# Kernel optimization log

Measured on AMD Instinct MI355X. Metric: run time of the kernel, lower is better.

The kernel has to match this reference:

```python
"""One inference step (DEPTH layers) of a hybrid streaming encoder trunk.

Layer (macaron, pre-RMSNorm, plain residuals):
  x = x + 1/2 * SwiGLU_1(RMSNorm(x))
  h = RMSNorm(x); one combined input projection h @ w_in, columns partitioned into
      GLA q|k|v|output-gate|low-rank forget-gate input, SWA q|k|v, merge gate GLA|SWA
  branch A: gated linear attention (GLA, per-token forward recurrence, evaluated in 64-frame blocks)
  branch B: chunk-causal sliding-window GQA (window 128 rounded to whole chunks) with per-head sinks, NoPE
  m = sigmoid(g_A) * (o_A @ w_branch_gla) + sigmoid(g_B) * (o_B @ w_branch_swa);  x = x + m @ w_out
  x = x + 1/2 * SwiGLU_2(RMSNorm(x))
Final RMSNorm.

Inputs:
  x_prompt (BATCH, SEQ, D_MODEL), x_sample (DEC_BATCH, DEC_SEQ, D_MODEL)
  state_gla   (DEPTH, DEC_BATCH, GLA_HEADS, GLA_DK, GLA_DV)  GLA recurrent matrix state
  cache_swa_k (DEPTH, DEC_BATCH, WINDOW, SWA_KV_HEADS, SWA_HD) newest WINDOW key rows
  cache_swa_v (DEPTH, DEC_BATCH, WINDOW, SWA_KV_HEADS, SWA_HD) newest WINDOW value rows
  followed by the layer weights (leading DEPTH axis) and the final norm gain.
Output tuple:
  (y_prompt (BATCH, SEQ, D_MODEL),
   y_sample (DEC_BATCH, DEC_SEQ, D_MODEL),
   state_gla_prompt   (DEPTH, BATCH, GLA_HEADS, GLA_DK, GLA_DV),
   cache_swa_k_prompt (DEPTH, BATCH, WINDOW, SWA_KV_HEADS, SWA_HD),
   cache_swa_v_prompt (DEPTH, BATCH, WINDOW, SWA_KV_HEADS, SWA_HD),
   state_gla_sample   (DEPTH, DEC_BATCH, GLA_HEADS, GLA_DK, GLA_DV),
   cache_swa_k_sample (DEPTH, DEC_BATCH, WINDOW, SWA_KV_HEADS, SWA_HD),
   cache_swa_v_sample (DEPTH, DEC_BATCH, WINDOW, SWA_KV_HEADS, SWA_HD))
"""
import jax, jax.numpy as jnp
from jax import lax

D_MODEL = 1024
BATCH = 8
SEQ = 4096
DEPTH = 1
DEC_BATCH = 8
DEC_SEQ = 32

CHUNK = 64
EPS = 1e-6
GLA_HEADS = 4
GLA_DK = 128
GLA_DV = 256
GLA_RANK = 16
GLA_TAU = 16.0
SWA_HEADS = 16
SWA_KV_HEADS = 2
SWA_HD = 64
SWA_GROUP = SWA_HEADS // SWA_KV_HEADS
WINDOW = 128
WIN_CHUNKS = WINDOW // CHUNK
D_FF = 2816

GLA_QK_W = GLA_HEADS * GLA_DK
GLA_V_W = GLA_HEADS * GLA_DV
SWA_Q_W = SWA_HEADS * SWA_HD
SWA_KV_W = SWA_KV_HEADS * SWA_HD
SPLITS = (GLA_QK_W, GLA_QK_W, GLA_V_W, GLA_V_W, GLA_RANK,
          SWA_Q_W, SWA_KV_W, SWA_KV_W, D_MODEL, D_MODEL)
IN_W = sum(SPLITS)


def rmsnorm(x, g):
    xf = x.astype(jnp.float32)
    y = xf * lax.rsqrt(jnp.mean(xf * xf, axis=-1, keepdims=True) + EPS)
    return (y * g.astype(jnp.float32)).astype(x.dtype)


def half_swiglu(x, norm_g, w_in, w_out):
    h = rmsnorm(x, norm_g)
    gate, up = jnp.split(h @ w_in, 2, axis=-1)
    return x + 0.5 * ((jax.nn.silu(gate) * up) @ w_out)


def in_projection(h, w_in):
    idx, off = [], 0
    for s in SPLITS[:-1]:
        off += s
        idx.append(off)
    return jnp.split(h @ w_in, idx, axis=-1)


def gla_features(q, k, v, glr, w_gate_up, b_gate):
    B, T, _ = q.shape
    def heads(a, d):
        return a.reshape(B, T, GLA_HEADS, d).transpose(0, 2, 1, 3)
    q = heads(q, GLA_DK) * (GLA_DK ** -0.5)
    k = heads(k, GLA_DK)
    v = heads(v, GLA_DV)
    logit = (glr @ w_gate_up + b_gate).astype(jnp.float32)
    log_alpha = heads(jax.nn.log_sigmoid(logit) / GLA_TAU, GLA_DK)
    return q, k, v, log_alpha


def gla_block(S, q, k, v, la):
    """Per-token GLA recurrence S_t = diag(alpha_t) S_{t-1} + k_t^T v_t, o_t = q_t S_t,
    evaluated exactly for one block of L frames. S (B,H,DK,DV); q,k,la (B,H,L,DK); v (B,H,L,DV)."""
    q, k, v = (a.astype(jnp.float32) for a in (q, k, v))
    L = q.shape[2]
    b = jnp.cumsum(la, axis=2)
    causal = jnp.arange(L)[:, None] >= jnp.arange(L)[None, :]
    diff = b[:, :, :, None, :] - b[:, :, None, :, :]
    decay = jnp.exp(jnp.where(causal[None, None, :, :, None], diff, -jnp.inf))
    A = jnp.einsum('bhtd,bhsd,bhtsd->bhts', q, k, decay)
    o = A @ v + jnp.einsum('bhtd,bhde->bhte', q * jnp.exp(b), S)
    bL = b[:, :, -1:, :]
    S_new = jnp.exp(bL[:, :, 0, :])[..., None] * S + \
        jnp.einsum('bhsd,bhse->bhde', k * jnp.exp(bL - b), v)
    return S_new, o


def gla_prompt(q, k, v, la):
    B, H, S, _ = q.shape
    nc = S // CHUNK
    def blocks(a):
        return a.reshape(B, H, nc, CHUNK, a.shape[-1]).transpose(2, 0, 1, 3, 4)
    S0 = jnp.zeros((B, H, GLA_DK, GLA_DV), jnp.float32)
    S_fin, o = lax.scan(lambda s, c: gla_block(s, *c), S0,
                        (blocks(q), blocks(k), blocks(v), blocks(la)))
    o = o.transpose(1, 2, 0, 3, 4).reshape(B, H, S, GLA_DV)
    return o, S_fin


def sink_softmax(s, sinks):
    """s (..., KVH, G, q, j) float32; sinks (SWA_HEADS,) learned per-head sink logits."""
    sk = sinks.astype(jnp.float32).reshape(SWA_KV_HEADS, SWA_GROUP)[:, :, None, None]
    m = jnp.maximum(jnp.max(s, axis=-1, keepdims=True), sk)
    p = jnp.exp(s - m)
    return p / (jnp.sum(p, axis=-1, keepdims=True) + jnp.exp(sk - m))


def swa_prompt(q, k, v, sinks):
    """Banded chunk-causal window: query chunk c reads key chunks c-WIN_CHUNKS..c."""
    B, S, _ = q.shape
    nc = S // CHUNK
    nk = (WIN_CHUNKS + 1) * CHUNK
    pad = WIN_CHUNKS * CHUNK
    q = q.reshape(B, nc, CHUNK, SWA_KV_HEADS, SWA_GROUP, SWA_HD)
    k = k.reshape(B, S, SWA_KV_HEADS, SWA_HD)
    v = v.reshape(B, S, SWA_KV_HEADS, SWA_HD)
    def band(a):
        ap = jnp.pad(a, ((0, 0), (pad, 0), (0, 0), (0, 0)))
        ap = ap.reshape(B, nc + WIN_CHUNKS, CHUNK, SWA_KV_HEADS, SWA_HD)
        return jnp.concatenate([ap[:, i:i + nc] for i in range(WIN_CHUNKS + 1)], axis=2)
    kb, vb = band(k), band(v)
    key_pos = (jnp.arange(nc) * CHUNK)[:, None] - pad + jnp.arange(nk)[None, :]
    valid = key_pos >= 0
    s = jnp.einsum('bcqkgd,bcjkd->bckgqj', q, kb).astype(jnp.float32) * (SWA_HD ** -0.5)
    s = jnp.where(valid[None, :, None, None, None, :], s, -jnp.inf)
    p = sink_softmax(s, sinks)
    o = jnp.einsum('bckgqj,bcjkd->bcqkgd', p.astype(vb.dtype), vb).reshape(B, S, SWA_Q_W)
    return o, k[:, -WINDOW:], v[:, -WINDOW:]


def swa_sample(q, k, v, sinks, cache_k, cache_v):
    """New frames open a new chunk: they read the cached WINDOW rows and each other."""
    B, T, _ = q.shape
    q = q.reshape(B, T, SWA_KV_HEADS, SWA_GROUP, SWA_HD)
    k_all = jnp.concatenate([cache_k.astype(k.dtype), k.reshape(B, T, SWA_KV_HEADS, SWA_HD)], axis=1)
    v_all = jnp.concatenate([cache_v.astype(v.dtype), v.reshape(B, T, SWA_KV_HEADS, SWA_HD)], axis=1)
    s = jnp.einsum('bqkgd,bjkd->bkgqj', q, k_all).astype(jnp.float32) * (SWA_HD ** -0.5)
    p = sink_softmax(s, sinks)
    o = jnp.einsum('bkgqj,bjkd->bqkgd', p.astype(v_all.dtype), v_all).reshape(B, T, SWA_Q_W)
    n = cache_k.shape[1]
    return o, k_all[:, -n:], v_all[:, -n:]


def token_mixing(x, norm_g, w_in, w_gate_up, b_gate, gla_norm_g, sinks,
                 w_br_gla, w_br_swa, w_out, state_gla=None, cache_k=None, cache_v=None):
    B, T, _ = x.shape
    h = rmsnorm(x, norm_g)
    gq, gk, gv, gr, glr, sq, sk, sv, gate_gla, gate_swa = in_projection(h, w_in)
    q, k, v, la = gla_features(gq, gk, gv, glr, w_gate_up, b_gate)
    if state_gla is None:
        o_gla, s_gla = gla_prompt(q, k, v, la)
    else:
        s_gla, o_gla = gla_block(state_gla.astype(jnp.float32), q, k, v, la)
    o_gla = rmsnorm(o_gla, gla_norm_g).astype(h.dtype)
    o_gla = o_gla.transpose(0, 2, 1, 3).reshape(B, T, GLA_V_W) * jax.nn.silu(gr)
    if cache_k is None:
        o_swa, k_keep, v_keep = swa_prompt(sq, sk, sv, sinks)
    else:
        o_swa, k_keep, v_keep = swa_sample(sq, sk, sv, sinks, cache_k, cache_v)
    merged = jax.nn.sigmoid(gate_gla) * (o_gla @ w_br_gla) + jax.nn.sigmoid(gate_swa) * (o_swa @ w_br_swa)
    return x + merged @ w_out, s_gla, k_keep, v_keep


def macaron_layer(x, ffn1, mix, ffn2, state_gla=None, cache_k=None, cache_v=None):
    x = half_swiglu(x, *ffn1)
    x, s_gla, k_keep, v_keep = token_mixing(x, *mix, state_gla=state_gla, cache_k=cache_k, cache_v=cache_v)
    x = half_swiglu(x, *ffn2)
    return x, s_gla, k_keep, v_keep


def setup_inputs(seed: int = 0) -> dict:
    key = jax.random.key(seed)
    ks = jax.random.split(key, 24)
    f32 = jnp.float32
    def nrm(k, shape, scale):
        return jax.random.normal(k, shape, f32) * scale
    L = DEPTH
    return {
        "x_prompt": nrm(ks[0], (BATCH, SEQ, D_MODEL), 1.0),
        "x_sample": nrm(ks[1], (DEC_BATCH, DEC_SEQ, D_MODEL), 1.0),
        "state_gla": nrm(ks[2], (L, DEC_BATCH, GLA_HEADS, GLA_DK, GLA_DV), 1.0),
        "cache_swa_k": nrm(ks[3], (L, DEC_BATCH, WINDOW, SWA_KV_HEADS, SWA_HD), 1.0),
        "cache_swa_v": nrm(ks[4], (L, DEC_BATCH, WINDOW, SWA_KV_HEADS, SWA_HD), 1.0),
        "norm_ffn1": 1.0 + nrm(ks[5], (L, D_MODEL), 0.02),
        "w_ffn1_in": nrm(ks[6], (L, D_MODEL, 2 * D_FF), D_MODEL ** -0.5),
        "w_ffn1_out": nrm(ks[7], (L, D_FF, D_MODEL), D_FF ** -0.5),
        "norm_mix": 1.0 + nrm(ks[8], (L, D_MODEL), 0.02),
        "w_in": nrm(ks[9], (L, D_MODEL, IN_W), D_MODEL ** -0.5),
        "w_gla_gate_up": nrm(ks[10], (L, GLA_RANK, GLA_QK_W), GLA_RANK ** -0.5),
        "b_gla_gate": nrm(ks[11], (L, GLA_QK_W), 0.1),
        "gla_norm": 1.0 + nrm(ks[12], (L, GLA_DV), 0.02),
        "swa_sinks": nrm(ks[13], (L, SWA_HEADS), 0.5),
        "w_branch_gla": nrm(ks[14], (L, GLA_V_W, D_MODEL), GLA_V_W ** -0.5),
        "w_branch_swa": nrm(ks[15], (L, SWA_Q_W, D_MODEL), SWA_Q_W ** -0.5),
        "w_out": nrm(ks[16], (L, D_MODEL, D_MODEL), D_MODEL ** -0.5),
        "norm_ffn2": 1.0 + nrm(ks[17], (L, D_MODEL), 0.02),
        "w_ffn2_in": nrm(ks[18], (L, D_MODEL, 2 * D_FF), D_MODEL ** -0.5),
        "w_ffn2_out": nrm(ks[19], (L, D_FF, D_MODEL), D_FF ** -0.5),
        "norm_final": 1.0 + nrm(ks[20], (D_MODEL,), 0.02),
    }


def reference(x_prompt, x_sample, state_gla, cache_swa_k, cache_swa_v,
              norm_ffn1, w_ffn1_in, w_ffn1_out, norm_mix, w_in, w_gla_gate_up, b_gla_gate,
              gla_norm, swa_sinks, w_branch_gla, w_branch_swa, w_out,
              norm_ffn2, w_ffn2_in, w_ffn2_out, norm_final):
    yp, ys = x_prompt, x_sample
    sg_p, sk_p, sv_p, sg_s, sk_s, sv_s = [], [], [], [], [], []
    for l in range(DEPTH):
        ffn1 = (norm_ffn1[l], w_ffn1_in[l], w_ffn1_out[l])
        mix = (norm_mix[l], w_in[l], w_gla_gate_up[l], b_gla_gate[l], gla_norm[l], swa_sinks[l],
               w_branch_gla[l], w_branch_swa[l], w_out[l])
        ffn2 = (norm_ffn2[l], w_ffn2_in[l], w_ffn2_out[l])
        yp, g_p, k_p, v_p = macaron_layer(yp, ffn1, mix, ffn2)
        ys, g_s, k_s, v_s = macaron_layer(ys, ffn1, mix, ffn2, state_gla[l], cache_swa_k[l], cache_swa_v[l])
        sg_p.append(g_p); sk_p.append(k_p); sv_p.append(v_p)
        sg_s.append(g_s); sk_s.append(k_s); sv_s.append(v_s)
    y_prompt = rmsnorm(yp, norm_final)
    y_sample = rmsnorm(ys, norm_final)
    return (y_prompt, y_sample,
            jnp.stack(sg_p), jnp.stack(sk_p), jnp.stack(sv_p),
            jnp.stack(sg_s), jnp.stack(sk_s), jnp.stack(sv_s))
```

## Files before the change

### kernel.hip

```cpp
#include <hip/hip_runtime.h>
#include <hip/hip_cooperative_groups.h>
#include <cstdio>
#include <cstdint>
namespace cg = cooperative_groups;


constexpr int D = 1024, NB = 8, SEQ = 4096, DEC_T = 32;
constexpr int MP = NB * SEQ, MS = NB * DEC_T, M = MP + MS;
constexpr int FF = 2816;
constexpr int GH = 4, GDK = 128, GDV = 256, GRANK = 16;
constexpr int SH = 16, SKV = 2, SHD = 64, WINDOW = 128;
constexpr float EPS = 1e-6f;
constexpr float LOG2E = 1.4426950408889634f;
constexpr int NA = 18 * 256;
constexpr int NBP = 8 * 256;
constexpr int S_GQ = 0, S_GK = 512, S_GV = 1024, S_GR = 2048, S_GLR = 3072, S_SQ = 3088, S_SK = 4112, S_SV = 4240, S_GG = 4368, S_GS = 5392, IN_W = 6416;

constexpr size_t O_Y = 0;
constexpr size_t O_SGP = (size_t)M * D;
constexpr size_t O_CKP = O_SGP + (size_t)NB * GH * GDK * GDV;
constexpr size_t O_CVP = O_CKP + (size_t)NB * WINDOW * SKV * SHD;
constexpr size_t O_SGS = O_CVP + (size_t)NB * WINDOW * SKV * SHD;
constexpr size_t O_CKS = O_SGS + (size_t)NB * GH * GDK * GDV;
constexpr size_t O_CVS = O_CKS + (size_t)NB * WINDOW * SKV * SHD;
constexpr size_t O_END = O_CVS + (size_t)NB * WINDOW * SKV * SHD;

constexpr size_t MiB = 1u << 20;
constexpr size_t R1 = (size_t)M * D * 2;
constexpr size_t WS_CTL = 0;
constexpr size_t WS_W1T = 1 * MiB;
constexpr size_t WS_W1OT = WS_W1T + (size_t)2 * FF * D * 2;
constexpr size_t WS_WAT = WS_W1OT + (size_t)D * FF * 2;
constexpr size_t WS_WBT = WS_WAT + (size_t)NA * D * 2;
constexpr size_t WS_WBRT = WS_WBT + (size_t)NBP * D * 2;
constexpr size_t WS_WOUTT = WS_WBRT + (size_t)D * 2 * D * 2;
constexpr size_t WS_W2T = WS_WOUTT + (size_t)D * D * 2;
constexpr size_t WS_W2OT = WS_W2T + (size_t)2 * FF * D * 2;
constexpr size_t WS_SSQ0 = WS_W2OT + (size_t)D * FF * 2;
constexpr size_t SSQ_BYTES = (size_t)M * 16 * 4;
constexpr size_t WS_SSQA = WS_SSQ0 + SSQ_BYTES;
constexpr size_t WS_SSQB = WS_SSQA + SSQ_BYTES;
constexpr int NUNIT_G = NB * 64 * GH + NB * GH;
constexpr size_t SSQS_BYTES = (size_t)MS * 64 * 4;
constexpr size_t WS_SSQ0S = WS_SSQB + SSQ_BYTES, WS_SSQAS = WS_SSQ0S + SSQS_BYTES, WS_SSQBS = WS_SSQAS + SSQS_BYTES;
constexpr size_t WS_GDEC = WS_SSQBS + SSQS_BYTES;
constexpr size_t WS_XB = (WS_GDEC + (size_t)NUNIT_G * 128 * 4 + 4095) & ~(size_t)4095;
constexpr size_t WS_T0 = WS_XB + R1;
constexpr size_t WS_T1 = WS_T0 + R1;
constexpr size_t WS_T2 = WS_T1 + R1;
constexpr size_t WS_T7 = WS_T2 + R1;
constexpr size_t WS_T8 = WS_T7 + R1;
constexpr size_t WS_SKV = WS_T8 + R1;
constexpr size_t WS_ABUF = WS_SKV + (size_t)M * 256 * 2;
constexpr size_t WS_GLR = WS_ABUF + (size_t)M * 256 * 2;
constexpr size_t WS_XSLOT = (WS_GLR + (size_t)M * 16 * 4 + 4095) & ~(size_t)4095;
constexpr size_t WS_END = WS_XSLOT + (size_t)(MP / 256) * 256 * 4 * 4;
constexpr int CW_PAN = 13312, CW_PAN_STRIDE = 16;
constexpr size_t WS_ACT = WS_T0;
static_assert((size_t)M * FF * 2 <= 5 * R1, "act overlay");
static_assert(WS_END <= 512 * MiB, "workspace map must fit 512 MiB");

constexpr int RING_BYTES = 131072;
constexpr int PHASE_LDS = 155648;
constexpr int MISC_OFF = PHASE_LDS + 320;
constexpr int LDS_BYTES = 159744;
constexpr int NWAVES = 8;

#define GAS __attribute__((address_space(1)))
#define LAS __attribute__((address_space(3)))
typedef unsigned short bf16;
typedef unsigned v4u __attribute__((ext_vector_type(4)));
typedef unsigned v2u __attribute__((ext_vector_type(2)));
typedef float f32x4 __attribute__((ext_vector_type(4)));
typedef float f32x16 __attribute__((ext_vector_type(16)));
typedef short bf16x8 __attribute__((ext_vector_type(8)));
typedef float f32x2_t __attribute__((ext_vector_type(2)));
typedef __bf16 bf16x2_t __attribute__((ext_vector_type(2)));
#define LDS_WAIT() asm volatile("s_waitcnt lgkmcnt(0)" ::: "memory")
#define VM_WAIT() asm volatile("s_waitcnt vmcnt(0)" ::: "memory")
#define LDS_BAR() do { asm volatile("s_waitcnt lgkmcnt(0)" ::: "memory"); __builtin_amdgcn_s_barrier(); asm volatile("" ::: "memory"); } while (0)
__device__ __forceinline__ unsigned pk2(float lo, float hi) { f32x2_t v = {lo, hi}; bf16x2_t b = __builtin_convertvector(v, bf16x2_t); return __builtin_bit_cast(unsigned, b); }
__device__ __forceinline__ unsigned short f2bf(float f) { return (unsigned short)(pk2(f, 0.f) & 0xffffu); }
__device__ __forceinline__ float bf2f(unsigned short b) { return __uint_as_float((unsigned)b << 16); }
__device__ __forceinline__ float bflo(unsigned w) { return __uint_as_float(w << 16); }
__device__ __forceinline__ float bfhi(unsigned w) { return __uint_as_float(w & 0xffff0000u); }
__device__ __forceinline__ float fast_exp2(float x) { return __builtin_amdgcn_exp2f(x); }
__device__ __forceinline__ float fast_exp(float x) { return __builtin_amdgcn_exp2f(x * LOG2E); }
__device__ __forceinline__ float fast_rcp(float x) { return __builtin_amdgcn_rcpf(x); }
__device__ __forceinline__ float sigmoidf_(float x) { return fast_rcp(1.0f + fast_exp(-x)); }
__device__ __forceinline__ float siluf_(float x) { return x * sigmoidf_(x); }
__device__ __forceinline__ float wave_sum(float v) {
#pragma unroll
    for (int o = 1; o < 64; o <<= 1) v += __shfl_xor(v, o);
    return v;
}
__device__ __forceinline__ void rows_rstd(float (&rs)[2][4], const float* ssqp, int row0, int fq) {
    f32x4 q[2][4];
#pragma unroll
    for (int ai = 0; ai < 2; ++ai)
#pragma unroll
        for (int m = 0; m < 4; ++m) q[ai][m] = *(const f32x4*)(ssqp + (size_t)(row0 + ai * 128 + m * 16) * 16 + fq * 4);
#pragma unroll
    for (int ai = 0; ai < 2; ++ai)
#pragma unroll
        for (int m = 0; m < 4; ++m) { float s = (q[ai][m].x + q[ai][m].y) + (q[ai][m].z + q[ai][m].w); s += __shfl_xor(s, 16); s += __shfl_xor(s, 32); rs[ai][m] = __builtin_amdgcn_rsqf(s * (1.0f / D) + EPS); }
}
__device__ __forceinline__ float row_rstd(const float* ssqp, int row) {
    const f32x4* p = (const f32x4*)(ssqp + (size_t)row * 16);
    const f32x4 a = p[0], b = p[1], c = p[2], d = p[3];
    const float s = ((a.x + a.y) + (a.z + a.w)) + ((b.x + b.y) + (b.z + b.w)) + ((c.x + c.y) + (c.z + c.w)) + ((d.x + d.y) + (d.z + d.w));
    return __builtin_amdgcn_rsqf(s * (1.0f / D) + EPS);
}

namespace pg8 {
#define PG8_LAS __attribute__((address_space(3)))
typedef unsigned short bf16_t;
typedef unsigned u32x4 __attribute__((ext_vector_type(4)));
constexpr int BM = 256, BK = 64, HALF = 128, HTB = HALF * BK * 2, STAGE_BYTES = 8 * HTB, NXCD = 8, WGM = 8;
__host__ __device__ __forceinline__ int lds_byte(int r, int c) { const int st = (r >> 4) * 2 + (c >> 5), rr = r & 15, cc = c & 31, ob = rr * 64 + cc * 2; return st * 1024 + (ob ^ (((ob >> 9) & 1) << 5)); }
__host__ __device__ __forceinline__ void stage_rc(int b, int& R, int& C) { const int st = b / 1024, sb = b % 1024, swz = sb ^ (((sb >> 9) & 1) << 5); R = (st >> 1) * 16 + swz / 64; C = (st & 1) * 32 + (swz % 64) / 2; }
__host__ __device__ __forceinline__ int perm32(int rho) { const int n = rho >> 4, i = rho & 15; return 8 * (i >> 2) + 4 * n + (i & 3); }

struct Unit { int pm, pn, sub; };
struct Gemm { const bf16_t* A0; const bf16_t* A1; const bf16_t* Bt; int lda, ldb, K, nsub; };

struct StaticOrder {
    int nM, nN, nwg, G, c, nsub;
    __device__ void init(int nM_, int nN_, int nsub_, int G_, int c_) { nM = nM_; nN = nN_; nwg = nM * nN; G = G_; c = c_; nsub = nsub_; }
    __device__ bool next(int i, Unit& u) const {
        const int ti = i / nsub; u.sub = i - ti * nsub;
        const long L = (long)ti * G + c; if (L >= nwg) return false;
        int wgid = (int)L; { const int q = nwg / NXCD, r = nwg % NXCD, xcd = wgid % NXCD, off = wgid / NXCD; wgid = (xcd < r ? xcd * (q + 1) : r * (q + 1) + (xcd - r) * q) + off; }
        const int nig = WGM * nN, gid = wgid / nig, fm = gid * WGM, gsz = (nM - fm) < WGM ? (nM - fm) : WGM;
        u.pm = fm + ((wgid % nig) % gsz); u.pn = (wgid % nig) / gsz; return true;
    }
};

typedef f32x4 Acc[2][2][4][2];

struct EpiSwiglu {
    static constexpr bool PERM = true, FUSED = false;
    bf16_t* O; const float* ssqp;
    __device__ __forceinline__ bool keep(const Unit&) const { return false; }
    __device__ __forceinline__ void operator()(Acc& acc, const Unit& u, int wr, int wc, int fr, int fq) const {
        const int row0 = u.pm * BM + wr * 64 + fr, col0 = u.pn * HALF + wc * 32 + 8 * fq;
        float rsa[2][4]; rows_rstd(rsa, ssqp, row0, fq);
#pragma unroll
        for (int ai = 0; ai < 2; ++ai)
#pragma unroll
            for (int m = 0; m < 4; ++m) {
                const int row = row0 + ai * HALF + m * 16; const float rs = rsa[ai][m];
                float o[8];
#pragma unroll
                for (int n = 0; n < 2; ++n)
#pragma unroll
                    for (int j = 0; j < 4; ++j) { const float g = acc[ai][0][m][n][j] * rs, up = acc[ai][1][m][n][j] * rs; o[n * 4 + j] = siluf_(g) * up; }
                u32x4 w; w.x = pk2(o[0], o[1]); w.y = pk2(o[2], o[3]); w.z = pk2(o[4], o[5]); w.w = pk2(o[6], o[7]);
                *(u32x4*)(O + (size_t)row * FF + col0) = w;
            }
    }
};
template <bool RES_BF16> struct EpiResid {
    static constexpr bool PERM = true, FUSED = false;
    const float* res_f32; bf16_t* XBo; float* ssqp; float alpha;
    __device__ __forceinline__ bool keep(const Unit&) const { return false; }
    __device__ __forceinline__ void operator()(Acc& acc, const Unit& u, int wr, int wc, int fr, int fq) const {
        const int col0 = u.pn * BM + wc * 32 + 8 * fq;
        const char* rbase = (const char*)XBo + (size_t)u.pm * BM * D * 2; const unsigned loff = (unsigned)((wr * 64 + fr) * D + col0) * 2u;
        u32x4 rb[2][4][2];
        if (RES_BF16) {
#pragma unroll
            for (int ai = 0; ai < 2; ++ai)
#pragma unroll
                for (int m = 0; m < 4; ++m)
#pragma unroll
                    for (int bj = 0; bj < 2; ++bj) rb[ai][m][bj] = *(const u32x4*)(rbase + (size_t)((ai * HALF + m * 16) * D + bj * HALF) * 2 + loff);
        }
#pragma unroll
        for (int ai = 0; ai < 2; ++ai)
#pragma unroll
            for (int m = 0; m < 4; ++m) {
                const int row = u.pm * BM + ai * HALF + wr * 64 + m * 16 + fr;
                float ss = 0.f;
#pragma unroll
                for (int bj = 0; bj < 2; ++bj) {
                    const size_t off = (size_t)row * D + col0 + bj * HALF;
                    f32x4 r0, r1;
                    if (RES_BF16) { const u32x4 q = rb[ai][m][bj]; r0 = (f32x4){bflo(q.x), bfhi(q.x), bflo(q.y), bfhi(q.y)}; r1 = (f32x4){bflo(q.z), bfhi(q.z), bflo(q.w), bfhi(q.w)}; }
                    else { r0 = *(const f32x4*)(res_f32 + off); r1 = *(const f32x4*)(res_f32 + off + 4); }
                    const f32x4 v0 = r0 + acc[ai][bj][m][0] * alpha, v1 = r1 + acc[ai][bj][m][1] * alpha;
                    u32x4 w; w.x = pk2(v0[0], v0[1]); w.y = pk2(v0[2], v0[3]); w.z = pk2(v1[0], v1[1]); w.w = pk2(v1[2], v1[3]);
                    *(u32x4*)((char*)rbase + (size_t)((ai * HALF + m * 16) * D + bj * HALF) * 2 + loff) = w;
                    ss += (v0[0] * v0[0] + v0[1] * v0[1]) + (v0[2] * v0[2] + v0[3] * v0[3]) + (v1[0] * v1[0] + v1[1] * v1[1]) + (v1[2] * v1[2] + v1[3] * v1[3]);
                }
                ss += __shfl_xor(ss, 16); ss += __shfl_xor(ss, 32);
                if (ssqp && fq == 0) ssqp[(size_t)row * 16 + u.pn * 4 + wc] = ss;
                if (!RES_BF16 && (m & 1)) asm volatile("" ::: "memory");
            }
    }
};
struct EpiProjA {
    static constexpr bool PERM = true, FUSED = false;
    bf16_t *QK, *V, *SQ, *GR, *SKVb; float* GLR; float* out; const float* ssqp;
    __device__ __forceinline__ bool keep(const Unit&) const { return false; }
    __device__ __forceinline__ void operator()(Acc& acc, const Unit& u, int wr, int wc, int fr, int fq) const {
        const int pn = u.pn;
        bf16_t* dst; int ld = D, cbase; float scale = 1.f; int mode = 0;
        if (pn < 4) { dst = QK; cbase = pn * BM; if (pn < 2) scale = 0.08838834764831845f; }
        else if (pn < 8) { dst = V; cbase = (pn - 4) * BM; }
        else if (pn < 12) { dst = SQ; cbase = (pn - 8) * BM; scale = 0.125f * LOG2E; }
        else if (pn < 16) { dst = GR; cbase = (pn - 12) * BM; mode = 1; }
        else if (pn == 16) { dst = SKVb; ld = 256; cbase = 0; mode = 2; }
        else { dst = SKVb; cbase = 0; mode = 3; }
        float rsa[2][4]; rows_rstd(rsa, ssqp, u.pm * BM + wr * 64 + fr, fq);
#pragma unroll
        for (int ai = 0; ai < 2; ++ai)
#pragma unroll
            for (int m = 0; m < 4; ++m) {
                const int row = u.pm * BM + ai * HALF + wr * 64 + m * 16 + fr; const float rs = rsa[ai][m] * scale;
#pragma unroll
                for (int bj = 0; bj < 2; ++bj) {
                    const int within = bj * HALF + wc * 32 + 8 * fq;
                    f32x4 v0 = acc[ai][bj][m][0] * rs, v1 = acc[ai][bj][m][1] * rs;
                    if (mode == 3) { if (within < GRANK) { *(f32x4*)(GLR + (size_t)row * 16 + within) = v0; *(f32x4*)(GLR + (size_t)row * 16 + within + 4) = v1; } continue; }
                    if (mode == 1) {
#pragma unroll
                        for (int j = 0; j < 4; ++j) { v0[j] = siluf_(v0[j]); v1[j] = siluf_(v1[j]); }
                    }
                    u32x4 w; w.x = pk2(v0[0], v0[1]); w.y = pk2(v0[2], v0[3]); w.z = pk2(v1[0], v1[1]); w.w = pk2(v1[2], v1[3]);
                    *(u32x4*)(dst + (size_t)row * ld + cbase + within) = w;
                    if (mode == 2) {
                        float* cp = nullptr;
                        if (u.pm >= MP / BM) { const int rs_ = row - MP, bs = rs_ >> 5, t = rs_ & 31; cp = out + (bj == 0 ? O_CKS : O_CVS) + ((size_t)(bs * WINDOW + 96 + t)) * 128 + (within & 127); }
                        else if ((u.pm & 15) == 15 && ai == 1) { const int b = row >> 12, t = row & 4095; cp = out + (bj == 0 ? O_CKP : O_CVP) + ((size_t)(b * WINDOW + (t - (SEQ - WINDOW)))) * 128 + (within & 127); }
                        if (cp) { *(f32x4*)cp = v0; *(f32x4*)(cp + 4) = v1; }
                    }
                }
            }
    }
};
struct EpiProjB {
    static constexpr bool PERM = true, FUSED = false;
    bf16_t *R, *SS; const float* ssqp;
    __device__ __forceinline__ bool keep(const Unit&) const { return false; }
    __device__ __forceinline__ void operator()(Acc& acc, const Unit& u, int wr, int wc, int fr, int fq) const {
        const int row0 = u.pm * BM + wr * 64 + fr, col0 = u.pn * HALF + wc * 32 + 8 * fq;
        float rsa[2][4]; rows_rstd(rsa, ssqp, row0, fq);
#pragma unroll
        for (int ai = 0; ai < 2; ++ai)
#pragma unroll
            for (int m = 0; m < 4; ++m) {
                const int row = row0 + ai * HALF + m * 16; const float rs = rsa[ai][m];
                float r[8], ss[8];
#pragma unroll
                for (int n = 0; n < 2; ++n)
#pragma unroll
                    for (int j = 0; j < 4; ++j) { const float eg = fast_exp(-acc[ai][0][m][n][j] * rs), es = fast_exp(-acc[ai][1][m][n][j] * rs);
                        ss[n * 4 + j] = fast_rcp(1.0f + es); r[n * 4 + j] = (1.0f + es) * fast_rcp(1.0f + eg); }
                u32x4 w; w.x = pk2(r[0], r[1]); w.y = pk2(r[2], r[3]); w.z = pk2(r[4], r[5]); w.w = pk2(r[6], r[7]);
                *(u32x4*)(R + (size_t)row * D + col0) = w;
                w.x = pk2(ss[0], ss[1]); w.y = pk2(ss[2], ss[3]); w.z = pk2(ss[4], ss[5]); w.w = pk2(ss[6], ss[7]);
                *(u32x4*)(SS + (size_t)row * D + col0) = w;
            }
    }
};
struct EpiBranch {
    static constexpr bool PERM = true, FUSED = false;
    const bf16_t *R, *SS; bf16_t* O;
    __device__ __forceinline__ bool keep(const Unit& u) const { return u.sub == 0; }
    __device__ __forceinline__ void operator()(Acc& acc, const Unit& u, int wr, int wc, int fr, int fq) const {
        const int col0 = u.pn * BM + wc * 32 + 8 * fq;
        const bf16_t* G = u.sub == 0 ? R : SS;
        const size_t tbase = (size_t)u.pm * BM * D * 2; const unsigned loff = (unsigned)((wr * 64 + fr) * D + col0) * 2u;
        const char* gbase = (const char*)G + tbase; char* obase = (char*)O + tbase;
        u32x4 gq[2][4][2];
#pragma unroll
        for (int ai = 0; ai < 2; ++ai)
#pragma unroll
            for (int m = 0; m < 4; ++m)
#pragma unroll
                for (int bj = 0; bj < 2; ++bj) gq[ai][m][bj] = *(const u32x4*)(gbase + (size_t)((ai * HALF + m * 16) * D + bj * HALF) * 2 + loff);
#pragma unroll
        for (int ai = 0; ai < 2; ++ai)
#pragma unroll
            for (int m = 0; m < 4; ++m) {
#pragma unroll
                for (int bj = 0; bj < 2; ++bj) {
                    const u32x4 s = gq[ai][m][bj];
                    const float gv[8] = {bflo(s.x), bfhi(s.x), bflo(s.y), bfhi(s.y), bflo(s.z), bfhi(s.z), bflo(s.w), bfhi(s.w)};
                    if (u.sub == 0) {
#pragma unroll
                        for (int j = 0; j < 4; ++j) { acc[ai][bj][m][0][j] *= gv[j]; acc[ai][bj][m][1][j] *= gv[4 + j]; }
                    } else {
                        float o[8];
#pragma unroll
                        for (int j = 0; j < 4; ++j) { o[j] = acc[ai][bj][m][0][j] * gv[j]; o[4 + j] = acc[ai][bj][m][1][j] * gv[4 + j]; }
                        u32x4 w; w.x = pk2(o[0], o[1]); w.y = pk2(o[2], o[3]); w.z = pk2(o[4], o[5]); w.w = pk2(o[6], o[7]);
                        *(u32x4*)(obase + (size_t)((ai * HALF + m * 16) * D + bj * HALF) * 2 + loff) = w;
                    }
                }
            }
    }
};
constexpr int EX_OFF = 131072;
struct EpiFinal {
    static constexpr bool PERM = true, FUSED = true;
    const bf16_t* XBr; float* Y; const float* gfin; unsigned* xslot; unsigned* cnt; float alpha;
    __device__ __forceinline__ bool keep(const Unit&) const { return false; }
    __device__ __forceinline__ void fused(Acc& acc, const Unit& u, int wr, int wc, int fr, int fq, PG8_LAS unsigned char* lds, int wid, int lane) const {
        PG8_LAS float* P = (PG8_LAS float*)(lds + EX_OFF); PG8_LAS float* Sx = (PG8_LAS float*)(lds + EX_OFF + 4096);
        const int col0 = u.pn * BM + wc * 32 + 8 * fq;
        const char* rbase = (const char*)XBr + (size_t)u.pm * BM * D * 2; const unsigned loff = (unsigned)((wr * 64 + fr) * D + col0) * 2u;
        u32x4 rq[2][4][2];
#pragma unroll
        for (int ai = 0; ai < 2; ++ai)
#pragma unroll
            for (int m = 0; m < 4; ++m)
#pragma unroll
                for (int bj = 0; bj < 2; ++bj) rq[ai][m][bj] = *(const u32x4*)(rbase + (size_t)((ai * HALF + m * 16) * D + bj * HALF) * 2 + loff);
#pragma unroll
        for (int ai = 0; ai < 2; ++ai)
#pragma unroll
            for (int m = 0; m < 4; ++m) {
                const int lr = ai * HALF + wr * 64 + m * 16 + fr;
                float ss = 0.f;
#pragma unroll
                for (int bj = 0; bj < 2; ++bj) {
                    const u32x4 rb = rq[ai][m][bj];
                    const f32x4 r0 = {bflo(rb.x), bfhi(rb.x), bflo(rb.y), bfhi(rb.y)}, r1 = {bflo(rb.z), bfhi(rb.z), bflo(rb.w), bfhi(rb.w)};
                    const f32x4 v0 = r0 + acc[ai][bj][m][0] * alpha, v1 = r1 + acc[ai][bj][m][1] * alpha;
                    acc[ai][bj][m][0] = v0; acc[ai][bj][m][1] = v1;
                    ss += (v0[0] * v0[0] + v0[1] * v0[1]) + (v0[2] * v0[2] + v0[3] * v0[3]) + (v1[0] * v1[0] + v1[1] * v1[1]) + (v1[2] * v1[2] + v1[3] * v1[3]);
                }
                ss += __shfl_xor(ss, 16); ss += __shfl_xor(ss, 32);
                if (fq == 0) P[lr * 4 + wc] = ss;
            }
        asm volatile("s_waitcnt lgkmcnt(0)" ::: "memory"); __builtin_amdgcn_s_barrier(); asm volatile("" ::: "memory");
        const int row = wid * 32 + (lane & 31);
        if (lane < 32) {
            const float s4 = (P[row * 4 + 0] + P[row * 4 + 1]) + (P[row * 4 + 2] + P[row * 4 + 3]);
            __hip_atomic_store(xslot + ((size_t)(u.pm * BM + row) * 4 + u.pn), __float_as_uint(s4), __ATOMIC_RELAXED, __HIP_MEMORY_SCOPE_AGENT);
        }
        asm volatile("s_waitcnt vmcnt(0)" ::: "memory");
        if (lane == 0) __hip_atomic_fetch_add(cnt + CW_PAN_STRIDE * u.pm, 1u, __ATOMIC_RELAXED, __HIP_MEMORY_SCOPE_AGENT);
        if (wid == 0) {
            unsigned spins = 0;
            while ((unsigned)__builtin_amdgcn_readfirstlane((int)__hip_atomic_load(cnt + CW_PAN_STRIDE * u.pm, __ATOMIC_RELAXED, __HIP_MEMORY_SCOPE_AGENT)) < 32u) { __builtin_amdgcn_s_sleep(2); if (++spins > (1u << 24)) break; }
            __builtin_amdgcn_fence(__ATOMIC_ACQUIRE, "agent");
        }
        asm volatile("s_waitcnt vmcnt(0) lgkmcnt(0)" ::: "memory"); __builtin_amdgcn_s_barrier(); asm volatile("" ::: "memory");
        if (lane < 32) {
            const unsigned* sl = xslot + (size_t)(u.pm * BM + row) * 4; float t = 0.f;
#pragma unroll
            for (int q = 0; q < 4; ++q) t += __uint_as_float(__hip_atomic_load(sl + q, __ATOMIC_RELAXED, __HIP_MEMORY_SCOPE_AGENT));
            Sx[row] = __builtin_amdgcn_rsqf(t * (1.0f / D) + EPS);
        }
        asm volatile("s_waitcnt lgkmcnt(0)" ::: "memory"); __builtin_amdgcn_s_barrier(); asm volatile("" ::: "memory");
        f32x4 gv[2][2];
#pragma unroll
        for (int bj = 0; bj < 2; ++bj) { gv[bj][0] = *(const f32x4*)(gfin + col0 + bj * HALF); gv[bj][1] = *(const f32x4*)(gfin + col0 + bj * HALF + 4); }
#pragma unroll
        for (int ai = 0; ai < 2; ++ai)
#pragma unroll
            for (int m = 0; m < 4; ++m) {
                const int lr = ai * HALF + wr * 64 + m * 16 + fr; const size_t grow = (size_t)(u.pm * BM + lr) * D; const float rs = Sx[lr];
#pragma unroll
                for (int bj = 0; bj < 2; ++bj) {
                    *(f32x4*)(Y + grow + col0 + bj * HALF) = acc[ai][bj][m][0] * rs * gv[bj][0];
                    *(f32x4*)(Y + grow + col0 + bj * HALF + 4) = acc[ai][bj][m][1] * rs * gv[bj][1];
                }
            }
    }
};

template <class Epi, bool ALIGN_EPI>
__device__ __forceinline__ void gemm_phase(PG8_LAS unsigned char* lds, const Gemm g, const StaticOrder& S, const Epi& E) {
    const int tid = threadIdx.x, wid = __builtin_amdgcn_readfirstlane(tid >> 6), lane = tid & 63, wr = wid >> 2, wc = wid & 3, fr = lane & 15, fq = lane >> 4;
    const int K = g.K, nt = K / BK;
    unsigned voffA[2], voffB[2];
#pragma unroll
    for (int i = 0; i < 2; ++i) { int R, C; stage_rc(tid * 16 + i * 8192, R, C); const int Rb = Epi::PERM ? ((R & ~31) + perm32(R & 31)) : R;
        voffA[i] = (unsigned)(R * g.lda + C) * 2u; voffB[i] = (unsigned)(Rb * g.ldb + C) * 2u; }
    const size_t kstep = (size_t)(BK * 2);
    const size_t hstepA = (size_t)HALF * g.lda * 2, hstepB = (size_t)HALF * g.ldb * 2;
    const size_t tstepA = 2 * hstepA, tstepB = 2 * hstepB;
    const unsigned ldsw = (unsigned)wid * 1024u;
    const int aoff = lds_byte(wr * 64 + fr, fq * 8), boff = lds_byte(wc * 32 + fr, fq * 8);
#define PG8_SA(b, h) (((b) * 2 + (h)) * HTB)
#define PG8_SB(b, h) ((4 + (b) * 2 + (h)) * HTB)
#define PG8_STAGE(bufoff, gbase, voff) do { _Pragma("unroll") for (int _i = 0; _i < 2; ++_i) \
        __builtin_amdgcn_global_load_lds((const unsigned*)((const char*)(gbase) + (voff)[_i]), (PG8_LAS unsigned*)(lds + (bufoff) + ldsw + _i * 8192), 16, 0, 0); } while (0)
#define PG8_LDA(dst, b, h) do { _Pragma("unroll") for (int m = 0; m < 4; ++m) _Pragma("unroll") for (int k = 0; k < 2; ++k) dst[m][k] = *(const PG8_LAS bf16x8*)(lds + PG8_SA(b, h) + aoff + m * 2048 + k * 1024); } while (0)
#define PG8_LDB(dst, b, h) do { _Pragma("unroll") for (int n = 0; n < 2; ++n) _Pragma("unroll") for (int k = 0; k < 2; ++k) dst[n][k] = *(const PG8_LAS bf16x8*)(lds + PG8_SB(b, h) + boff + n * 2048 + k * 1024); } while (0)
#define PG8_MMA(ai, bj, At, Bt) do { __builtin_amdgcn_s_setprio(1); _Pragma("unroll") for (int m = 0; m < 4; ++m) _Pragma("unroll") for (int n = 0; n < 2; ++n) _Pragma("unroll") for (int k = 0; k < 2; ++k) \
        acc[ai][bj][m][n] = __builtin_amdgcn_mfma_f32_16x16x32_bf16(Bt[n][k], At[m][k], acc[ai][bj][m][n], 0, 0, 0); __builtin_amdgcn_s_setprio(0); } while (0)
#define PG8_WAIT_V(n) asm volatile("s_waitcnt vmcnt(" #n ")" ::: "memory")
#define PG8_WAIT_L(n) asm volatile("s_waitcnt lgkmcnt(" #n ")" ::: "memory")
#define PG8_BAR __builtin_amdgcn_s_barrier()
#define PG8_SCHED __builtin_amdgcn_sched_barrier(0)
#define PG8_ABASE(u) ((const char*)((u).sub ? g.A1 : g.A0) + (size_t)(u).pm * tstepA)
#define PG8_BBASE(u) ((const char*)g.Bt + (size_t)(u).pn * tstepB + (size_t)(u).sub * K * 2)
    Unit cur, nxt; int ui = 0;
    if (!S.next(0, cur)) return;
    Acc acc;
#pragma unroll
    for (int a = 0; a < 2; ++a)
#pragma unroll
        for (int b = 0; b < 2; ++b)
#pragma unroll
            for (int m = 0; m < 4; ++m)
#pragma unroll
                for (int n = 0; n < 2; ++n) acc[a][b][m][n] = (f32x4){0.f, 0.f, 0.f, 0.f};
    bf16x8 At[4][2], B0[2][2], B1[2][2];
    const char* cA = PG8_ABASE(cur); const char* cB = PG8_BBASE(cur);
    PG8_STAGE(PG8_SB(0, 0), cB, voffB); PG8_STAGE(PG8_SB(0, 1), cB + hstepB, voffB); PG8_STAGE(PG8_SA(0, 0), cA, voffA); PG8_STAGE(PG8_SA(0, 1), cA + hstepA, voffA);
    if (wr == 1) PG8_BAR;
    PG8_WAIT_V(2); PG8_BAR;
    PG8_STAGE(PG8_SB(1, 0), cB + kstep, voffB); PG8_STAGE(PG8_SA(1, 0), cA + kstep, voffA); PG8_STAGE(PG8_SB(1, 1), cB + hstepB + kstep, voffB);
    PG8_WAIT_V(6); PG8_BAR;
    for (;;) {
        const bool has_next = S.next(ui + 1, nxt);
        const char* nA = has_next ? PG8_ABASE(nxt) : cA; const char* nB = has_next ? PG8_BBASE(nxt) : cB;
        for (int t = 0; t < nt; t += 2) {
            const bool last = (t == nt - 2);
            const char* a1 = cA + (size_t)(t + 1) * kstep;
            const char* a2 = last ? nA : cA + (size_t)(t + 2) * kstep; const char* b2 = last ? nB : cB + (size_t)(t + 2) * kstep;
            const char* a3 = a2 + kstep; const char* b3 = b2 + kstep;
            PG8_LDB(B0, 0, 0); PG8_LDB(B1, 0, 1); PG8_SCHED; PG8_LDA(At, 0, 0); PG8_STAGE(PG8_SA(1, 1), a1 + hstepA, voffA);
            PG8_WAIT_V(8); PG8_WAIT_L(0); PG8_BAR; PG8_MMA(0, 0, At, B0); PG8_MMA(0, 1, At, B1); PG8_BAR; PG8_SCHED;
            PG8_LDA(At, 0, 1); PG8_STAGE(PG8_SB(0, 0), b2, voffB); PG8_STAGE(PG8_SB(0, 1), b2 + hstepB, voffB); PG8_STAGE(PG8_SA(0, 0), a2, voffA);
            PG8_WAIT_V(8); PG8_WAIT_L(0); PG8_BAR; PG8_MMA(1, 0, At, B0); PG8_MMA(1, 1, At, B1); PG8_BAR; PG8_SCHED;
            PG8_LDB(B0, 1, 0); PG8_LDB(B1, 1, 1); PG8_SCHED; PG8_LDA(At, 1, 0); PG8_STAGE(PG8_SA(0, 1), a2 + hstepA, voffA);
            PG8_WAIT_V(8); PG8_WAIT_L(0); PG8_BAR; PG8_MMA(0, 0, At, B0); PG8_MMA(0, 1, At, B1); PG8_BAR; PG8_SCHED;
            PG8_LDA(At, 1, 1); PG8_STAGE(PG8_SB(1, 0), b3, voffB); PG8_STAGE(PG8_SB(1, 1), b3 + hstepB, voffB); PG8_STAGE(PG8_SA(1, 0), a3, voffA);
            PG8_WAIT_V(8); PG8_WAIT_L(0); PG8_BAR; PG8_MMA(1, 0, At, B0); PG8_MMA(1, 1, At, B1); PG8_BAR; PG8_SCHED;
        }
        if constexpr (ALIGN_EPI) { if (wr == 0) PG8_BAR; }
        if constexpr (Epi::FUSED) E.fused(acc, cur, wr, wc, fr, fq, lds, wid, lane); else E(acc, cur, wr, wc, fr, fq);
        if (!has_next) break;
        if (!E.keep(cur)) {
#pragma unroll
            for (int a = 0; a < 2; ++a)
#pragma unroll
                for (int b = 0; b < 2; ++b)
#pragma unroll
                    for (int m = 0; m < 4; ++m)
#pragma unroll
                        for (int n = 0; n < 2; ++n) acc[a][b][m][n] = (f32x4){0.f, 0.f, 0.f, 0.f};
        }
        cur = nxt; cA = nA; cB = nB; ++ui;
        if constexpr (ALIGN_EPI) { if (wr == 1) PG8_BAR; }
    }
    PG8_WAIT_V(0);
    if constexpr (!ALIGN_EPI) { if (wr == 0) PG8_BAR; }
    PG8_BAR;
#undef PG8_SA
#undef PG8_SB
#undef PG8_STAGE
#undef PG8_LDA
#undef PG8_LDB
#undef PG8_MMA
#undef PG8_WAIT_V
#undef PG8_WAIT_L
#undef PG8_BAR
#undef PG8_SCHED
#undef PG8_ABASE
#undef PG8_BBASE
}
}


#define XB_TMO      128
#define XB_XCNT(j)  (256  + 64 * (j))
#define XB_XSUB(j)  (1280 + 64 * (j))
#define XB_XGEN(j)  (2304 + 64 * (j))
#define XB_TOP      3328
#define XB_TOPGEN   3392
#define XCD_BAR_WORDS 3456
#define XB_SPIN_CAP (1u << 22)
__device__ __forceinline__ unsigned xb_ld(unsigned* p)              { return __hip_atomic_load(p, __ATOMIC_RELAXED, __HIP_MEMORY_SCOPE_AGENT); }
__device__ __forceinline__ unsigned xb_add(unsigned* p, unsigned v) { return __hip_atomic_fetch_add(p, v, __ATOMIC_RELAXED, __HIP_MEMORY_SCOPE_AGENT); }
__device__ __forceinline__ unsigned xb_xcc_id() { return (unsigned)__builtin_amdgcn_s_getreg((3 << 11) | 20) & 0xFu; }
#define XB_SPIN(cond, bar) do { unsigned _sp = 0; while (cond) { __builtin_amdgcn_s_sleep(1); \
    if ((++_sp & 255u) == 0u) { if (xb_ld(&(bar)[XB_TMO])) break; if (_sp > XB_SPIN_CAP) { atomicAdd(&(bar)[XB_TMO], 1u); break; } } } } while (0)
struct XcdBarrier { unsigned* bar; unsigned x; volatile LAS unsigned* st; };
__device__ __forceinline__ XcdBarrier xcd_barrier_post(unsigned* bar, volatile LAS unsigned* st) {
    XcdBarrier b; b.bar = bar; b.x = xb_xcc_id(); b.st = st;
    if (threadIdx.x == 0) (void)xb_add(&bar[XB_XCNT(b.x)], 1u);
    return b;
}
__device__ __forceinline__ void xcd_barrier_complete(unsigned* bar, unsigned x, unsigned& nloc, unsigned& nx) {
    const unsigned G = gridDim.x * gridDim.y * gridDim.z;
    unsigned sum, cnt, mine, sp = 0u;
    for (;;) {
        sum = 0u; cnt = 0u; mine = 0u;
#pragma unroll
        for (unsigned j = 0; j < 16; ++j) { const unsigned c = xb_ld(&bar[XB_XCNT(j)]); sum += c; cnt += (c > 0u) ? 1u : 0u; mine = (j == x) ? c : mine; }
        if (sum == G) break;
        __builtin_amdgcn_s_sleep(1);
        if ((++sp & 255u) == 0u) { if (xb_ld(&bar[XB_TMO])) break; if (sp > XB_SPIN_CAP) { atomicAdd(&bar[XB_TMO], 1u); break; } }
    }
    nloc = mine > 0u ? mine : 1u; nx = cnt > 0u ? cnt : 1u;
}
__device__ __forceinline__ void xcd_barrier(const XcdBarrier& b) {
    asm volatile("s_waitcnt vmcnt(0)" ::: "memory");
    __syncthreads();
    if (threadIdx.x == 0) {
        unsigned* bar = b.bar;
        __builtin_amdgcn_s_waitcnt(0);
        unsigned nloc = b.st[0], nx = b.st[1];
        if (nloc == 0u) { xcd_barrier_complete(bar, b.x, nloc, nx); b.st[0] = nloc; b.st[1] = nx; }
        const unsigned old = xb_add(&bar[XB_XSUB(b.x)], 1u);
        const unsigned gen = old / nloc;
        if (old + 1u == (gen + 1u) * nloc) {
            __builtin_amdgcn_fence(__ATOMIC_RELEASE, "agent");
            asm volatile("s_waitcnt vmcnt(0)" ::: "memory");
            const unsigned og = xb_add(&bar[XB_TOP], 1u);
            const unsigned target = (og / nx + 1u) * nx;
            if (og + 1u != target) XB_SPIN(xb_ld(&bar[XB_TOP]) < target, bar);
            xb_add(&bar[XB_XGEN(b.x)], 1u);
            __builtin_amdgcn_fence(__ATOMIC_ACQUIRE, "agent");
            asm volatile("s_waitcnt vmcnt(0)" ::: "memory");
        } else {
            XB_SPIN(xb_ld(&bar[XB_XGEN(b.x)]) == gen, bar);
            __builtin_amdgcn_fence(__ATOMIC_ACQUIRE, "agent");
            asm volatile("s_waitcnt vmcnt(0)" ::: "memory");
        }
    }
    __syncthreads();
}

struct Args { const float* in[21]; float* out; unsigned char* ws; int ph_lo, ph_hi; };
struct Frame {
    LAS unsigned char* lds;
    int tid, lane, wave, vcu, G;
    const float* const* in_unused;
    float* out; unsigned char* ws;
};

__device__ __forceinline__ void p0_item(const float* W, int N, int scol0, int nvalid, const float* gain, int gmask, bf16* WT, int ldk, int koff, int drow0, int k0, LAS float* scr, int lane) {
    const bool al16 = ((scol0 & 3) == 0) && ((N & 3) == 0) && nvalid == 32;
    if (al16) {
        f32x4 v[8];
#pragma unroll
        for (int i = 0; i < 8; ++i) { const int p_ = lane + 64 * i; v[i] = *(const f32x4*)(W + (size_t)(k0 + (p_ >> 3)) * N + scol0 + (p_ & 7) * 4); }
#pragma unroll
        for (int i = 0; i < 8; ++i) { const int p_ = lane + 64 * i, kk = p_ >> 3, c = (p_ & 7) * 4; const float g = gain ? gain[(k0 + kk) & gmask] : 1.0f;
            scr[kk * 33 + c] = v[i][0] * g; scr[kk * 33 + c + 1] = v[i][1] * g; scr[kk * 33 + c + 2] = v[i][2] * g; scr[kk * 33 + c + 3] = v[i][3] * g; }
    } else {
        float v[32];
#pragma unroll
        for (int i = 0; i < 32; ++i) { const int kk = 2 * i + (lane >> 5), c = lane & 31; v[i] = 0.f; if (c < nvalid) v[i] = W[(size_t)(k0 + kk) * N + scol0 + c]; }
#pragma unroll
        for (int i = 0; i < 32; ++i) { const int kk = 2 * i + (lane >> 5), c = lane & 31; scr[kk * 33 + c] = (gain && c < nvalid) ? v[i] * gain[(k0 + kk) & gmask] : v[i]; }
    }
    LDS_WAIT(); asm volatile("" ::: "memory");
    const int c8 = lane & 7;
#pragma unroll
    for (int j = 0; j < 4; ++j) { const int n = (lane >> 3) + 8 * j; const LAS float* s = scr + (8 * c8) * 33 + n;
        v4u o; o.x = pk2(s[0 * 33], s[1 * 33]); o.y = pk2(s[2 * 33], s[3 * 33]); o.z = pk2(s[4 * 33], s[5 * 33]); o.w = pk2(s[6 * 33], s[7 * 33]);
        *(v4u*)(WT + (size_t)(drow0 + n) * ldk + koff + k0 + 8 * c8) = o; }
    LDS_WAIT(); asm volatile("" ::: "memory");
}
__device__ __forceinline__ int map_ffn_in(int blk) { const int tile = blk >> 3, w = blk & 7; return w < 4 ? tile * 128 + w * 32 : FF + tile * 128 + (w - 4) * 32; }
__device__ __forceinline__ int map_proj_a(int blk, int& nvalid) {
    nvalid = 32;
    if (blk < 16) return S_GQ + 32 * blk;
    if (blk < 32) return S_GK + 32 * (blk - 16);
    if (blk < 64) return S_GV + 32 * (blk - 32);
    if (blk < 96) return S_SQ + 32 * (blk - 64);
    if (blk < 128) return S_GR + 32 * (blk - 96);
    if (blk < 132) return S_SK + 32 * (blk - 128);
    if (blk < 136) return S_SV + 32 * (blk - 132);
    if (blk == 136) { nvalid = GRANK; return S_GLR; }
    nvalid = 0; return 0;
}
__device__ __forceinline__ int map_proj_b(int blk) { const int tile = blk >> 3, w = blk & 7; return w < 4 ? S_GG + tile * 128 + w * 32 : S_GS + tile * 128 + (w - 4) * 32; }


constexpr int P0_I1 = (D / 64) * 176, P0_I1O = (FF / 64) * 32, P0_IA = (D / 64) * 144, P0_IB = (D / 64) * 64, P0_IBR = (D / 64) * 32, P0_IO = (D / 64) * 32;
constexpr int P0_NEARLY = P0_I1 + P0_I1O + P0_IA, P0_NLATE = P0_I1 + P0_I1O + P0_IB + 2 * P0_IBR + P0_IO;
__device__ __forceinline__ void p0_weight_item(const Args& a, int idx, LAS float* scr, int lane) {
    unsigned char* ws = a.ws;
    int r;
    if (idx < P0_NEARLY) {
        r = idx;
        if (r < P0_I1) { const int kb = r / 176, blk = r % 176; p0_item(a.in[6], 2 * FF, map_ffn_in(blk), 32, a.in[5], 1023, (bf16*)(ws + WS_W1T), D, 0, blk * 32, kb * 64, scr, lane); return; }
        r -= P0_I1;
        if (r < P0_I1O) { const int kb = r / 32, blk = r % 32; p0_item(a.in[7], D, blk * 32, 32, nullptr, 0, (bf16*)(ws + WS_W1OT), FF, 0, blk * 32, kb * 64, scr, lane); return; }
        r -= P0_I1O;
        { const int kb = r / 144, blk = r % 144; int nv; const int sc = map_proj_a(blk, nv); p0_item(a.in[9], IN_W, sc, nv, a.in[8], 1023, (bf16*)(ws + WS_WAT), D, 0, blk * 32, kb * 64, scr, lane); return; }
    }
    r = idx - P0_NEARLY;
    if (r < P0_I1) { const int kb = r / 176, blk = r % 176; p0_item(a.in[18], 2 * FF, map_ffn_in(blk), 32, a.in[17], 1023, (bf16*)(ws + WS_W2T), D, 0, blk * 32, kb * 64, scr, lane); return; }
    r -= P0_I1;
    if (r < P0_I1O) { const int kb = r / 32, blk = r % 32; p0_item(a.in[19], D, blk * 32, 32, nullptr, 0, (bf16*)(ws + WS_W2OT), FF, 0, blk * 32, kb * 64, scr, lane); return; }
    r -= P0_I1O;
    if (r < P0_IB) { const int kb = r / 64, blk = r % 64; p0_item(a.in[9], IN_W, map_proj_b(blk), 32, a.in[8], 1023, (bf16*)(ws + WS_WBT), D, 0, blk * 32, kb * 64, scr, lane); return; }
    r -= P0_IB;
    if (r < 2 * P0_IBR) { const int which = r / P0_IBR; r -= which * P0_IBR; const int kb = r / 32, blk = r % 32;
        p0_item(a.in[which ? 15 : 14], D, blk * 32, 32, which ? nullptr : a.in[12], 255, (bf16*)(ws + WS_WBRT), 2 * D, which * D, blk * 32, kb * 64, scr, lane); return; }
    r -= 2 * P0_IBR;
    { const int kb = r / 32, blk = r % 32; p0_item(a.in[16], D, blk * 32, 32, nullptr, 0, (bf16*)(ws + WS_WOUTT), D, 0, blk * 32, kb * 64, scr, lane); }
}
__device__ __forceinline__ void p0_prologue(const Args& a, Frame& F) {
    LAS float* scr = (LAS float*)(F.lds + F.wave * 16384);
    const int gw = F.vcu * NWAVES + F.wave, NGW = F.G * NWAVES;
    unsigned char* ws = a.ws;
    for (int it = gw; it < P0_NEARLY; it += NGW) p0_weight_item(a, it, scr, F.lane);
    bf16* XB = (bf16*)(ws + WS_XB); float* ssq0 = (float*)(ws + WS_SSQ0);
    for (int m0 = gw; m0 < M; m0 += 4 * NGW) {
        f32x4 v[4][4];
#pragma unroll
        for (int r = 0; r < 4; ++r) { const int m = m0 + r * NGW;
            if (m < M) { const f32x4* xr = (const f32x4*)(m < MP ? a.in[0] + (size_t)m * D : a.in[1] + (size_t)(m - MP) * D) + F.lane;
#pragma unroll
                for (int j = 0; j < 4; ++j) v[r][j] = xr[64 * j]; } }
#pragma unroll
        for (int r = 0; r < 4; ++r) { const int m = m0 + r * NGW;
            if (m < M) {
                float s = 0.f;
#pragma unroll
                for (int j = 0; j < 4; ++j) s += (v[r][j].x * v[r][j].x + v[r][j].y * v[r][j].y) + (v[r][j].z * v[r][j].z + v[r][j].w * v[r][j].w);
                s = wave_sum(s);
                unsigned long long* o8 = (unsigned long long*)(XB + (size_t)m * D) + F.lane;
#pragma unroll
                for (int j = 0; j < 4; ++j) o8[64 * j] = (unsigned long long)pk2(v[r][j].x, v[r][j].y) | ((unsigned long long)pk2(v[r][j].z, v[r][j].w) << 32);
                if (m < MP) { if (F.lane < 16) ssq0[(size_t)m * 16 + F.lane] = F.lane == 0 ? s : 0.f; }
                else ((float*)(ws + WS_SSQ0S))[(size_t)(m - MP) * 64 + F.lane] = F.lane == 0 ? s : 0.f;
            } }
    }
    const int gt = gw * 64 + F.lane, NGT = NGW * 64;
    for (int i = gt; i < 2 * NB * 96 * 32; i += NGT) {
        const int which = i / (NB * 96 * 32), r = i % (NB * 96 * 32), b = r / (96 * 32), rr = r % (96 * 32);
        const f32x4 v = *((const f32x4*)(a.in[which ? 4 : 3] + ((size_t)b * WINDOW + 32) * 128) + rr);
        *((f32x4*)(a.out + (which ? O_CVS : O_CKS) + (size_t)b * WINDOW * 128) + rr) = v;
    }
}

constexpr int SWA_KLD_B = 144;
constexpr int SWA_VLD_B = 392;
constexpr int SWA_K_OFF = 0, SWA_V_OFF = 192 * SWA_KLD_B;
__device__ __forceinline__ void swa_unit(const Args& a, Frame& F, int seq, int chunk, int kvh) {
    const int tid = F.tid, lane = F.lane, wave = F.wave, r32 = lane & 31, hi = lane >> 5;
    const bool samp = seq >= NB; const int b = samp ? seq - NB : seq;
    bf16* SQ = (bf16*)(a.ws + WS_T2); const bf16* SKVb = (const bf16*)(a.ws + WS_SKV);
    const int rowq0 = samp ? MP + b * DEC_T : b * SEQ + chunk * 64;
    const int ntb = samp ? 1 : 2, nkb = samp ? 5 : 6, kb0 = samp ? 0 : (chunk >= 2 ? 0 : (2 - chunk) * 2);
    const int nkeys = nkb * 32;
    LAS unsigned char* Kl = F.lds + SWA_K_OFF; LAS unsigned char* Vl = F.lds + SWA_V_OFF;
    __syncthreads();
    for (int it = tid; it < nkeys * 8; it += NWAVES * 64) {
        const int key = it >> 3, c8 = it & 7;
        if (key < kb0 * 32) continue;
        v4u kk, vv;
        if (samp && key < WINDOW) {
            const float* ck = a.in[3] + ((size_t)(b * WINDOW + key) * SKV + kvh) * SHD + c8 * 8; const float* cv = a.in[4] + ((size_t)(b * WINDOW + key) * SKV + kvh) * SHD + c8 * 8;
            const f32x4 k0 = *(const f32x4*)ck, k1 = *(const f32x4*)(ck + 4), v0 = *(const f32x4*)cv, v1 = *(const f32x4*)(cv + 4);
            kk.x = pk2(k0[0], k0[1]); kk.y = pk2(k0[2], k0[3]); kk.z = pk2(k1[0], k1[1]); kk.w = pk2(k1[2], k1[3]);
            vv.x = pk2(v0[0], v0[1]); vv.y = pk2(v0[2], v0[3]); vv.z = pk2(v1[0], v1[1]); vv.w = pk2(v1[2], v1[3]);
        } else {
            const int mrow = samp ? MP + b * DEC_T + (key - WINDOW) : b * SEQ + (chunk - 2) * 64 + key;
            kk = *(const v4u*)(SKVb + (size_t)mrow * 256 + kvh * 64 + c8 * 8); vv = *(const v4u*)(SKVb + (size_t)mrow * 256 + 128 + kvh * 64 + c8 * 8);
        }
        *(LAS v4u*)(Kl + key * SWA_KLD_B + c8 * 16) = kk;
        LAS unsigned short* vt = (LAS unsigned short*)(Vl + (c8 * 8) * SWA_VLD_B + key * 2);
        vt[0 * (SWA_VLD_B / 2)] = (unsigned short)(vv.x & 0xffff); vt[1 * (SWA_VLD_B / 2)] = (unsigned short)(vv.x >> 16);
        vt[2 * (SWA_VLD_B / 2)] = (unsigned short)(vv.y & 0xffff); vt[3 * (SWA_VLD_B / 2)] = (unsigned short)(vv.y >> 16);
        vt[4 * (SWA_VLD_B / 2)] = (unsigned short)(vv.z & 0xffff); vt[5 * (SWA_VLD_B / 2)] = (unsigned short)(vv.z >> 16);
        vt[6 * (SWA_VLD_B / 2)] = (unsigned short)(vv.w & 0xffff); vt[7 * (SWA_VLD_B / 2)] = (unsigned short)(vv.w >> 16);
    }
    __syncthreads();
    const int head = kvh * 8 + wave;
    const float sink2 = a.in[13][head] * LOG2E;
    for (int tb = 0; tb < ntb; ++tb) {
        bf16* qrow = SQ + (size_t)(rowq0 + tb * 32 + r32) * D + head * SHD;
        bf16x8 qf[4];
#pragma unroll
        for (int s = 0; s < 4; ++s) qf[s] = *(const bf16x8*)(qrow + s * 16 + hi * 8);
        f32x16 sacc[6];
#pragma unroll
        for (int kb = 0; kb < 6; ++kb) {
            if (kb >= kb0 && kb < nkb) {
                f32x16 c = {0.f, 0.f, 0.f, 0.f, 0.f, 0.f, 0.f, 0.f, 0.f, 0.f, 0.f, 0.f, 0.f, 0.f, 0.f, 0.f};
#pragma unroll
                for (int s = 0; s < 4; ++s) { const bf16x8 kf = *(const LAS bf16x8*)(Kl + (kb * 32 + r32) * SWA_KLD_B + s * 32 + hi * 16); c = __builtin_amdgcn_mfma_f32_32x32x16_bf16(kf, qf[s], c, 0, 0, 0); }
                sacc[kb] = c;
            }
        }
        float mx = sink2;
#pragma unroll
        for (int kb = 0; kb < 6; ++kb) if (kb >= kb0 && kb < nkb) {
#pragma unroll
            for (int r = 0; r < 16; ++r) mx = fmaxf(mx, sacc[kb][r]); }
        mx = fmaxf(mx, __shfl_xor(mx, 32));
        float l = 0.f;
#pragma unroll
        for (int kb = 0; kb < 6; ++kb) if (kb >= kb0 && kb < nkb) {
#pragma unroll
            for (int r = 0; r < 16; ++r) { const float p = fast_exp2(sacc[kb][r] - mx); sacc[kb][r] = p; l += p; } }
        l += __shfl_xor(l, 32); l += fast_exp2(sink2 - mx);
        f32x16 o[2];
#pragma unroll
        for (int db = 0; db < 2; ++db) o[db] = (f32x16){0.f, 0.f, 0.f, 0.f, 0.f, 0.f, 0.f, 0.f, 0.f, 0.f, 0.f, 0.f, 0.f, 0.f, 0.f, 0.f};
#pragma unroll
        for (int kb = 0; kb < 6; ++kb) if (kb >= kb0 && kb < nkb) {
#pragma unroll
            for (int s2 = 0; s2 < 2; ++s2) {
                v4u pw; pw.x = pk2(sacc[kb][8 * s2 + 0], sacc[kb][8 * s2 + 1]); pw.y = pk2(sacc[kb][8 * s2 + 2], sacc[kb][8 * s2 + 3]);
                pw.z = pk2(sacc[kb][8 * s2 + 4], sacc[kb][8 * s2 + 5]); pw.w = pk2(sacc[kb][8 * s2 + 6], sacc[kb][8 * s2 + 7]);
                const bf16x8 pb = __builtin_bit_cast(bf16x8, pw);
#pragma unroll
                for (int db = 0; db < 2; ++db) {
                    const LAS unsigned char* vp = Vl + (db * 32 + r32) * SWA_VLD_B + (kb * 32 + s2 * 16 + 4 * hi) * 2;
                    const v2u lo = *(const LAS v2u*)vp, hi8 = *(const LAS v2u*)(vp + 16);
                    v4u av; av.x = lo.x; av.y = lo.y; av.z = hi8.x; av.w = hi8.y;
                    o[db] = __builtin_amdgcn_mfma_f32_32x32x16_bf16(__builtin_bit_cast(bf16x8, av), pb, o[db], 0, 0, 0);
                }
            }
        }
        const float inv = fast_rcp(l);
#pragma unroll
        for (int db = 0; db < 2; ++db)
#pragma unroll
            for (int g4 = 0; g4 < 4; ++g4) {
                v2u w; w.x = pk2(o[db][4 * g4 + 0] * inv, o[db][4 * g4 + 1] * inv); w.y = pk2(o[db][4 * g4 + 2] * inv, o[db][4 * g4 + 3] * inv);
                *(v2u*)(qrow + db * 32 + 8 * g4 + 4 * hi) = w;
            }
    }
}

struct SwaRegs { v4u kk[3], vv[3]; };
__device__ __forceinline__ void swa_p_load(SwaRegs& R, const Args& a, int u, int tid) {
    const int b = u >> 7, chunk = (u >> 1) & 63, kvh = u & 1;
    const bf16* SKVb = (const bf16*)(a.ws + WS_SKV);
    const char* base = (const char*)(SKVb + ((size_t)b * SEQ + (size_t)(chunk - 2) * 64) * 256 + kvh * 64);
#pragma unroll
    for (int i = 0; i < 3; ++i) {
        const int it = tid + 512 * i, key = it >> 3, c8 = it & 7;
        R.kk[i] = (v4u){0u, 0u, 0u, 0u}; R.vv[i] = (v4u){0u, 0u, 0u, 0u};
        if (key + (chunk - 2) * 64 >= 0) { R.kk[i] = *(const v4u*)(base + (size_t)key * 512 + c8 * 16); R.vv[i] = *(const v4u*)(base + (size_t)key * 512 + 256 + c8 * 16); }
    }
}
__device__ __forceinline__ void swa_p_compute(SwaRegs& R, const Args& a, Frame& F, int u) {
    const int tid = F.tid, lane = F.lane, wave = F.wave, r32 = lane & 31, hi = lane >> 5;
    const int b = u >> 7, chunk = (u >> 1) & 63, kvh = u & 1;
    bf16* SQ = (bf16*)(a.ws + WS_T2);
    const int rowq0 = b * SEQ + chunk * 64, kb0 = chunk >= 2 ? 0 : (2 - chunk) * 2;
    LAS unsigned char* Kl = F.lds + SWA_K_OFF; LAS unsigned char* Vl = F.lds + SWA_V_OFF;
    const int head = kvh * 8 + wave;
    bf16* qrow0 = SQ + (size_t)(rowq0 + r32) * D + head * SHD;
    bf16x8 qf[2][4];
#pragma unroll
    for (int s = 0; s < 4; ++s) qf[0][s] = *(const bf16x8*)(qrow0 + s * 16 + hi * 8);
    const float sink2 = a.in[13][head] * LOG2E;
    LDS_BAR();
#pragma unroll
    for (int i = 0; i < 3; ++i) {
        const int it = tid + 512 * i, key = it >> 3, c8 = it & 7;
        *(LAS v4u*)(Kl + key * SWA_KLD_B + c8 * 16) = R.kk[i];
        LAS unsigned short* vt = (LAS unsigned short*)(Vl + (c8 * 8) * SWA_VLD_B + key * 2);
        const unsigned w_[4] = {R.vv[i].x, R.vv[i].y, R.vv[i].z, R.vv[i].w};
#pragma unroll
        for (int q = 0; q < 4; ++q) { vt[(2 * q) * (SWA_VLD_B / 2)] = (unsigned short)(w_[q] & 0xffffu); vt[(2 * q + 1) * (SWA_VLD_B / 2)] = (unsigned short)(w_[q] >> 16); }
    }
    LDS_BAR();
#pragma unroll
    for (int tb = 0; tb < 2; ++tb) {
        bf16* qrow = qrow0 + (size_t)tb * 32 * D;
        f32x16 sacc[6];
#pragma unroll
        for (int kb = 0; kb < 6; ++kb) {
            if (kb >= kb0) {
                f32x16 c = {0.f, 0.f, 0.f, 0.f, 0.f, 0.f, 0.f, 0.f, 0.f, 0.f, 0.f, 0.f, 0.f, 0.f, 0.f, 0.f};
                bf16x8 kf[4];
#pragma unroll
                for (int s = 0; s < 4; ++s) kf[s] = *(const LAS bf16x8*)(Kl + (kb * 32 + r32) * SWA_KLD_B + s * 32 + hi * 16);
#pragma unroll
                for (int s = 0; s < 4; ++s) c = __builtin_amdgcn_mfma_f32_32x32x16_bf16(kf[s], qf[tb][s], c, 0, 0, 0);
                sacc[kb] = c;
            }
        }
        if (tb == 0) {
#pragma unroll
            for (int s = 0; s < 4; ++s) qf[1][s] = *(const bf16x8*)(qrow0 + (size_t)32 * D + s * 16 + hi * 8);
        }
        float mx = sink2;
#pragma unroll
        for (int kb = 0; kb < 6; ++kb) if (kb >= kb0) {
#pragma unroll
            for (int r = 0; r < 16; ++r) mx = fmaxf(mx, sacc[kb][r]); }
        mx = fmaxf(mx, __shfl_xor(mx, 32));
        float l = 0.f;
#pragma unroll
        for (int kb = 0; kb < 6; ++kb) if (kb >= kb0) {
#pragma unroll
            for (int r = 0; r < 16; ++r) { const float p = fast_exp2(sacc[kb][r] - mx); sacc[kb][r] = p; l += p; } }
        l += __shfl_xor(l, 32); l += fast_exp2(sink2 - mx);
        f32x16 o[2];
#pragma unroll
        for (int db = 0; db < 2; ++db) o[db] = (f32x16){0.f, 0.f, 0.f, 0.f, 0.f, 0.f, 0.f, 0.f, 0.f, 0.f, 0.f, 0.f, 0.f, 0.f, 0.f, 0.f};
#pragma unroll
        for (int kb = 0; kb < 6; ++kb) if (kb >= kb0) {
            v2u vlo[2][2], vhi[2][2];
#pragma unroll
            for (int s2 = 0; s2 < 2; ++s2)
#pragma unroll
                for (int db = 0; db < 2; ++db) {
                    const LAS unsigned char* vp = Vl + (db * 32 + r32) * SWA_VLD_B + (kb * 32 + s2 * 16 + 4 * hi) * 2;
                    vlo[s2][db] = *(const LAS v2u*)vp; vhi[s2][db] = *(const LAS v2u*)(vp + 16);
                }
            bf16x8 pb[2];
#pragma unroll
            for (int s2 = 0; s2 < 2; ++s2) {
                v4u pw; pw.x = pk2(sacc[kb][8 * s2 + 0], sacc[kb][8 * s2 + 1]); pw.y = pk2(sacc[kb][8 * s2 + 2], sacc[kb][8 * s2 + 3]);
                pw.z = pk2(sacc[kb][8 * s2 + 4], sacc[kb][8 * s2 + 5]); pw.w = pk2(sacc[kb][8 * s2 + 6], sacc[kb][8 * s2 + 7]);
                pb[s2] = __builtin_bit_cast(bf16x8, pw);
            }
            asm volatile("s_waitcnt lgkmcnt(0)" ::: "memory"); __builtin_amdgcn_sched_barrier(0);
#pragma unroll
            for (int s2 = 0; s2 < 2; ++s2)
#pragma unroll
                for (int db = 0; db < 2; ++db) {
                    v4u av; av.x = vlo[s2][db].x; av.y = vlo[s2][db].y; av.z = vhi[s2][db].x; av.w = vhi[s2][db].y;
                    o[db] = __builtin_amdgcn_mfma_f32_32x32x16_bf16(__builtin_bit_cast(bf16x8, av), pb[s2], o[db], 0, 0, 0);
                }
            __builtin_amdgcn_sched_barrier(0);
        }
        const float inv = fast_rcp(l);
#pragma unroll
        for (int db = 0; db < 2; ++db)
#pragma unroll
            for (int g4 = 0; g4 < 4; ++g4) {
                v2u w; w.x = pk2(o[db][4 * g4 + 0] * inv, o[db][4 * g4 + 1] * inv); w.y = pk2(o[db][4 * g4 + 2] * inv, o[db][4 * g4 + 3] * inv);
                *(v2u*)(qrow + db * 32 + 8 * g4 + 4 * hi) = w;
            }
    }
}

constexpr int G1_GLR_OFF = 0, G1_TOT_OFF = 4096, G1_Q_OFF = 6144, G1_LD_B = 272, G1_K_OFF = G1_Q_OFF + 64 * G1_LD_B;
struct G1Regs { v4u qraw[2], kraw[2]; f32x4 gl; };
__device__ __forceinline__ void g1_load(G1Regs& R, const Args& a, int seq, int chunk, int h, int tid) {
    const bool samp = seq >= NB; const int b = samp ? seq - NB : seq;
    const int row0 = samp ? MP + b * DEC_T : b * SEQ + chunk * 64, L = samp ? DEC_T : 64;
    const bf16* QK = (const bf16*)(a.ws + WS_T0); const float* GLR = (const float*)(a.ws + WS_GLR);
#pragma unroll
    for (int j = 0; j < 2; ++j) { const int idx = tid + 512 * j, t = idx >> 4, c16 = idx & 15;
        R.qraw[j] = (v4u){0u, 0u, 0u, 0u}; R.kraw[j] = (v4u){0u, 0u, 0u, 0u};
        if (t < L) { const bf16* src = QK + (size_t)(row0 + t) * D + h * 128 + c16 * 8; R.qraw[j] = *(const v4u*)src; R.kraw[j] = *(const v4u*)(src + 512); } }
    R.gl = (f32x4){0.f, 0.f, 0.f, 0.f};
    if (tid < 256) { const int t = tid >> 2, c4 = tid & 3; if (t < L) R.gl = *(const f32x4*)(GLR + (size_t)(row0 + t) * 16 + c4 * 4); }
}
__device__ __forceinline__ void g1_compute(G1Regs& R, const float (&w)[16], float bias, const Args& a, Frame& F, int seq, int chunk, int h) {
    const int tid = F.tid, lane = F.lane, wave = F.wave, fr = lane & 15, fq = lane >> 4;
    const bool samp = seq >= NB; const int b = samp ? seq - NB : seq;
    const int row0 = samp ? MP + b * DEC_T : b * SEQ + chunk * 64, L = samp ? DEC_T : 64;
    const int uid = samp ? NB * 64 * GH + b * GH + h : (b * 64 + chunk) * GH + h;
    bf16* QK = (bf16*)(a.ws + WS_T0); bf16* KT = (bf16*)(a.ws + WS_T7); bf16* ABUF = (bf16*)(a.ws + WS_ABUF);
    float* gdec = (float*)(a.ws + WS_GDEC);
    LAS float* glr_l = (LAS float*)(F.lds + G1_GLR_OFF); LAS float* tot = (LAS float*)(F.lds + G1_TOT_OFF);
    LAS unsigned char* ql = F.lds + G1_Q_OFF; LAS unsigned char* kl = F.lds + G1_K_OFF;
    const int d = tid & 127, strip = tid >> 7, t0 = strip * 16;
    LDS_BAR();
#pragma unroll
    for (int j = 0; j < 2; ++j) { const int idx = tid + 512 * j, t = idx >> 4, c16 = idx & 15; *(LAS v4u*)(ql + t * G1_LD_B + c16 * 16) = R.qraw[j]; *(LAS v4u*)(kl + t * G1_LD_B + c16 * 16) = R.kraw[j]; }
    if (tid < 256) *(LAS f32x4*)(glr_l + (tid >> 2) * 16 + (tid & 3) * 4) = R.gl;
    LDS_BAR();
    float bc[16]; float run = 0.f;
#pragma unroll
    for (int i = 0; i < 16; ++i) {
        const int t = t0 + i; float lg = bias;
#pragma unroll
        for (int r4 = 0; r4 < 4; ++r4) { const f32x4 gv = *(const LAS f32x4*)(glr_l + t * 16 + r4 * 4); lg += gv[0] * w[r4 * 4] + gv[1] * w[r4 * 4 + 1] + gv[2] * w[r4 * 4 + 2] + gv[3] * w[r4 * 4 + 3]; }
        const float ls = fminf(lg, 0.f) - __logf(1.0f + __expf(-fabsf(lg)));
        run += (t < L) ? ls * (1.0f / 16.0f) : 0.f; bc[i] = run;
    }
    tot[strip * 128 + d] = run;
    LDS_BAR();
    float off = 0.f, bL = 0.f;
#pragma unroll
    for (int s = 0; s < 4; ++s) { const float tv = tot[s * 128 + d]; bL += tv; if (s < strip) off += tv; }
    unsigned short kp[16];
    const float ebL = __expf(bL);
#pragma unroll
    for (int i = 0; i < 16; ++i) {
        const int t = t0 + i; const float bt = bc[i] + off;
        LAS unsigned short* qe = (LAS unsigned short*)(ql + t * G1_LD_B + d * 2); LAS unsigned short* ke = (LAS unsigned short*)(kl + t * G1_LD_B + d * 2);
        const float q = bf2f(*qe), k = bf2f(*ke);
        const float eb = __expf(bt), ebi = fast_rcp(eb);
        kp[i] = f2bf(k * (ebL * ebi));
        *qe = f2bf(q * eb); *ke = f2bf(k * ebi);
    }
    { v4u o0, o1; o0.x = kp[0] | ((unsigned)kp[1] << 16); o0.y = kp[2] | ((unsigned)kp[3] << 16); o0.z = kp[4] | ((unsigned)kp[5] << 16); o0.w = kp[6] | ((unsigned)kp[7] << 16);
      o1.x = kp[8] | ((unsigned)kp[9] << 16); o1.y = kp[10] | ((unsigned)kp[11] << 16); o1.z = kp[12] | ((unsigned)kp[13] << 16); o1.w = kp[14] | ((unsigned)kp[15] << 16);
      v4u* kd = (v4u*)(KT + ((size_t)uid * 128 + d) * 64 + t0); kd[0] = o0; kd[1] = o1; }
    if (strip == 0) gdec[(size_t)uid * 128 + d] = ebL;
    LDS_BAR();
#pragma unroll
    for (int j = 0; j < 2; ++j) { const int idx = tid + 512 * j, t = idx >> 4, c16 = idx & 15;
        if (t < L) *(v4u*)(QK + (size_t)(row0 + t) * D + h * 128 + c16 * 8) = *(const LAS v4u*)(ql + t * G1_LD_B + c16 * 16); }
    const int sb = wave >> 1;
    bf16x8 kf[4];
#pragma unroll
    for (int kd = 0; kd < 4; ++kd) kf[kd] = *(const LAS bf16x8*)(kl + (sb * 16 + fr) * G1_LD_B + (kd * 32 + 8 * fq) * 2);
#pragma unroll
    for (int x = 0; x < 2; ++x) {
        const int tb = 2 * (wave & 1) + x;
        f32x4 c = {0.f, 0.f, 0.f, 0.f};
#pragma unroll
        for (int kd = 0; kd < 4; ++kd) { const bf16x8 qf = *(const LAS bf16x8*)(ql + (tb * 16 + fr) * G1_LD_B + (kd * 32 + 8 * fq) * 2); c = __builtin_amdgcn_mfma_f32_16x16x32_bf16(kf[kd], qf, c, 0, 0, 0); }
        const int t = tb * 16 + fr, s0 = sb * 16 + 4 * fq;
        float v[4];
#pragma unroll
        for (int j = 0; j < 4; ++j) v[j] = (t >= s0 + j) ? c[j] : 0.f;
        if (t < L) { v2u o; o.x = pk2(v[0], v[1]); o.y = pk2(v[2], v[3]); *(v2u*)(ABUF + (size_t)(row0 + t) * 256 + h * 64 + s0) = o; }
    }
}

constexpr int H2_A_OFF = 0, H2_A_LD = 160, H2_Q_OFF = 64 * H2_A_LD, H2_Q_LD = 288, H2_KT_OFF = H2_Q_OFF + 64 * H2_Q_LD, H2_KT_LD = 160, H2_VT_OFF = H2_KT_OFF + 128 * H2_KT_LD, H2_VT_LD = 160,
              H2_ST_OFF = H2_VT_OFF + 64 * H2_VT_LD, H2_ST_LD = 288, H2_END = H2_ST_OFF + 64 * H2_ST_LD;
constexpr int H2_BUF = 77824;
static_assert(H2_END <= H2_BUF && 2 * H2_BUF <= PHASE_LDS, "G2 LDS map");
struct H2Regs { v4u a; v4u q[2]; v4u kt[2]; v4u v; f32x4 g4; };
struct H2Off { unsigned a, q, k, v, g, o; };
template <bool SAMP> __device__ __forceinline__ void h2_load(H2Regs& R, const Args& a, const H2Off& O, int row0, int uid, int h, int es, int tid, int lane) {
    const char* bA = (const char*)(a.ws + WS_ABUF) + ((size_t)row0 * 256 + h * 64) * 2;
    const char* bQ = (const char*)(a.ws + WS_T0) + ((size_t)row0 * D + h * 128) * 2;
    const char* bK = (const char*)(a.ws + WS_T7) + (size_t)uid * 16384;
    const char* bV = (const char*)(a.ws + WS_T1) + ((size_t)row0 * D + h * 256 + es * 64) * 2;
    const char* bG = (const char*)(a.ws + WS_GDEC) + (size_t)uid * 512;
    const v4u z = {0u, 0u, 0u, 0u};
    R.a = z; if (!SAMP || (tid >> 3) < DEC_T) R.a = *(const v4u*)(bA + O.a);
#pragma unroll
    for (int j = 0; j < 2; ++j) { R.q[j] = z; if (!SAMP || j == 0) R.q[j] = *(const v4u*)(bQ + O.q + j * 65536); }
#pragma unroll
    for (int j = 0; j < 2; ++j) R.kt[j] = *(const v4u*)(bK + O.k + j * 8192);
    R.v = z; if (!SAMP || lane < DEC_T) R.v = *(const v4u*)(bV + O.v);
    R.g4 = *(const f32x4*)(bG + O.g);
}
__device__ __forceinline__ void h2_stage(const H2Regs& R, LAS unsigned char* lds, int tid, int lane, int wave) {
    { const int t = tid >> 3, ch = tid & 7; *(LAS v4u*)(lds + H2_A_OFF + t * H2_A_LD + ch * 16) = R.a; }
#pragma unroll
    for (int j = 0; j < 2; ++j) { const int p = tid + 512 * j; *(LAS v4u*)(lds + H2_Q_OFF + (p >> 4) * H2_Q_LD + (p & 15) * 16) = R.q[j]; *(LAS v4u*)(lds + H2_KT_OFF + (p >> 3) * H2_KT_LD + (p & 7) * 16) = R.kt[j]; }
    { LAS unsigned short* vt = (LAS unsigned short*)(lds + H2_VT_OFF + (wave * 8) * H2_VT_LD + lane * 2); const unsigned w_[4] = {R.v.x, R.v.y, R.v.z, R.v.w};
#pragma unroll
      for (int i = 0; i < 4; ++i) { vt[(2 * i) * (H2_VT_LD / 2)] = (unsigned short)(w_[i] & 0xffffu); vt[(2 * i + 1) * (H2_VT_LD / 2)] = (unsigned short)(w_[i] >> 16); } }
}
template <bool SAMP> __device__ __forceinline__ void g2_item(const Args& a, Frame& F, int bh, int es) {
    const int tid = F.tid, lane = F.lane, wave = F.wave, fr = lane & 15, fq = lane >> 4;
    constexpr int nch = SAMP ? 1 : 64; const int b = bh >> 2, h = bh & 3;
    const int tb = wave >> 1, eb0 = (wave & 1) * 2;
    bf16* OG = (bf16*)(a.ws + WS_T1);
    LAS unsigned char* lds0 = F.lds;
    H2Off OF; OF.a = (unsigned)((tid >> 3) * 512 + (tid & 7) * 16); OF.q = (unsigned)((tid >> 4) * 2048 + (tid & 15) * 16); OF.k = (unsigned)(tid * 16);
    OF.v = (unsigned)(lane * 2048 + wave * 16); OF.g = (unsigned)((16 * wave + 4 * fq) * 4); OF.o = (unsigned)(((tb * 16 + fr) * D + eb0 * 16 + 4 * fq) * 2);
    f32x4 S[4];
#pragma unroll
    for (int eb = 0; eb < 4; ++eb)
#pragma unroll
        for (int r = 0; r < 4; ++r) S[eb][r] = SAMP ? a.in[2][((size_t)bh * 128 + 16 * wave + 4 * fq + r) * 256 + es * 64 + eb * 16 + fr] : 0.f;
    H2Regs R0, R1, R2;
#define H2_LOADC(R, cc) do { const int c_ = (cc) < nch ? (cc) : nch - 1; \
        h2_load<SAMP>(R, a, OF, SAMP ? MP + b * DEC_T : b * SEQ + c_ * 64, SAMP ? NB * 64 * GH + bh : (b * 64 + c_) * GH + h, h, es, tid, lane); } while (0)
#define H2_STEP(R, NXT, cc, PAR) do { \
        const int row0 = SAMP ? MP + b * DEC_T : b * SEQ + (cc) * 64; \
        LAS unsigned char* lds = lds0 + (PAR) * H2_BUF; \
        asm volatile("" : "+v"(R.a), "+v"(R.q[0]), "+v"(R.q[1]), "+v"(R.kt[0]), "+v"(R.kt[1]), "+v"(R.v), "+v"(R.g4)); \
        h2_stage(R, lds, tid, lane, wave); \
        const f32x4 g4 = R.g4; \
        _Pragma("unroll") for (int eb = 0; eb < 4; ++eb) { v2u o; o.x = pk2(S[eb][0], S[eb][1]); o.y = pk2(S[eb][2], S[eb][3]); *(LAS v2u*)(lds + H2_ST_OFF + (eb * 16 + fr) * H2_ST_LD + (16 * wave + 4 * fq) * 2) = o; } \
        LDS_BAR(); \
        if (!SAMP) H2_LOADC(NXT, (cc) + 2); \
        { bf16x8 afr[2], qfr[4], vo[2][2], sf[2][4]; \
          _Pragma("unroll") for (int ks = 0; ks < 2; ++ks) afr[ks] = *(const LAS bf16x8*)(lds + H2_A_OFF + (tb * 16 + fr) * H2_A_LD + ks * 64 + fq * 16); \
          _Pragma("unroll") for (int kd = 0; kd < 4; ++kd) qfr[kd] = *(const LAS bf16x8*)(lds + H2_Q_OFF + (tb * 16 + fr) * H2_Q_LD + kd * 64 + fq * 16); \
          _Pragma("unroll") for (int j = 0; j < 2; ++j) { \
              _Pragma("unroll") for (int ks = 0; ks < 2; ++ks) vo[j][ks] = *(const LAS bf16x8*)(lds + H2_VT_OFF + ((eb0 + j) * 16 + fr) * H2_VT_LD + ks * 64 + fq * 16); \
              _Pragma("unroll") for (int kd = 0; kd < 4; ++kd) sf[j][kd] = *(const LAS bf16x8*)(lds + H2_ST_OFF + ((eb0 + j) * 16 + fr) * H2_ST_LD + kd * 64 + fq * 16); } \
          asm volatile("s_waitcnt lgkmcnt(0)" ::: "memory"); __builtin_amdgcn_sched_barrier(0); \
          f32x4 acc0 = {0.f, 0.f, 0.f, 0.f}, acc1 = {0.f, 0.f, 0.f, 0.f}; \
          _Pragma("unroll") for (int ks = 0; ks < 2; ++ks) { acc0 = __builtin_amdgcn_mfma_f32_16x16x32_bf16(vo[0][ks], afr[ks], acc0, 0, 0, 0); acc1 = __builtin_amdgcn_mfma_f32_16x16x32_bf16(vo[1][ks], afr[ks], acc1, 0, 0, 0); } \
          _Pragma("unroll") for (int kd = 0; kd < 4; ++kd) { acc0 = __builtin_amdgcn_mfma_f32_16x16x32_bf16(sf[0][kd], qfr[kd], acc0, 0, 0, 0); acc1 = __builtin_amdgcn_mfma_f32_16x16x32_bf16(sf[1][kd], qfr[kd], acc1, 0, 0, 0); } \
          __builtin_amdgcn_sched_barrier(0); \
          bf16x8 kfr[2], vb[4][2]; \
          _Pragma("unroll") for (int ks = 0; ks < 2; ++ks) kfr[ks] = *(const LAS bf16x8*)(lds + H2_KT_OFF + (16 * wave + fr) * H2_KT_LD + ks * 64 + fq * 16); \
          _Pragma("unroll") for (int eb = 0; eb < 4; ++eb) _Pragma("unroll") for (int ks = 0; ks < 2; ++ks) vb[eb][ks] = *(const LAS bf16x8*)(lds + H2_VT_OFF + (eb * 16 + fr) * H2_VT_LD + ks * 64 + fq * 16); \
          _Pragma("unroll") for (int eb = 0; eb < 4; ++eb) S[eb] = S[eb] * g4; \
          asm volatile("s_waitcnt lgkmcnt(0)" ::: "memory"); __builtin_amdgcn_sched_barrier(0); \
          _Pragma("unroll") for (int ks = 0; ks < 2; ++ks) _Pragma("unroll") for (int eb = 0; eb < 4; ++eb) S[eb] = __builtin_amdgcn_mfma_f32_16x16x32_bf16(kfr[ks], vb[eb][ks], S[eb], 0, 0, 0); \
          if (!SAMP || tb < 2) { v2u o; o.x = pk2(acc0[0], acc0[1]); o.y = pk2(acc0[2], acc0[3]); *(v2u*)((char*)OG + ((size_t)row0 * D + h * 256 + es * 64) * 2 + OF.o) = o; \
                                 o.x = pk2(acc1[0], acc1[1]); o.y = pk2(acc1[2], acc1[3]); *(v2u*)((char*)OG + ((size_t)row0 * D + h * 256 + es * 64) * 2 + OF.o + 32) = o; } } \
    } while (0)
    H2_LOADC(R0, 0); if (!SAMP) H2_LOADC(R1, 1);
    LDS_BAR();
    if (SAMP) { H2_STEP(R0, R2, 0, 0); }
    else {
        H2_STEP(R0, R2, 0, 0); H2_STEP(R1, R0, 1, 1);
        for (int c = 2; c < 62; c += 6) { H2_STEP(R2, R1, c, 0); H2_STEP(R0, R2, c + 1, 1); H2_STEP(R1, R0, c + 2, 0); H2_STEP(R2, R1, c + 3, 1); H2_STEP(R0, R2, c + 4, 0); H2_STEP(R1, R0, c + 5, 1); }
        H2_STEP(R2, R1, 62, 0); H2_STEP(R0, R2, 63, 1);
    }
#undef H2_STEP
#undef H2_LOADC
    float* so = a.out + (SAMP ? O_SGS : O_SGP);
#pragma unroll
    for (int eb = 0; eb < 4; ++eb)
#pragma unroll
        for (int r = 0; r < 4; ++r) so[((size_t)bh * 128 + 16 * wave + 4 * fq + r) * 256 + es * 64 + eb * 16 + fr] = S[eb][r];
}

template <int RM, int RN> __device__ __forceinline__ void sg_kloop2(f32x4 (&c)[RM][RN], const bf16* ap, int arow16, const bf16* (&bp)[RN], int K) {
#pragma unroll 4
    for (int k0 = 0; k0 < K; k0 += 32) {
        bf16x8 av[RM], bv[RN];
#pragma unroll
        for (int r = 0; r < RM; ++r) av[r] = *(const bf16x8*)(ap + (size_t)r * arow16 + k0);
#pragma unroll
        for (int n = 0; n < RN; ++n) bv[n] = *(const bf16x8*)(bp[n] + k0);
#pragma unroll
        for (int r = 0; r < RM; ++r)
#pragma unroll
            for (int n = 0; n < RN; ++n) c[r][n] = __builtin_amdgcn_mfma_f32_16x16x32_bf16(bv[n], av[r], c[r][n], 0, 0, 0);
    }
}
__device__ __forceinline__ float sg_rstd(const float* ssqs, int lr, int fq) {
    const f32x4* p = (const f32x4*)(ssqs + (size_t)lr * 64 + fq * 16);
    const f32x4 a = p[0], b = p[1], c = p[2], d = p[3];
    float s = ((a.x + a.y) + (a.z + a.w)) + ((b.x + b.y) + (b.z + b.w)) + ((c.x + c.y) + (c.z + c.w)) + ((d.x + d.y) + (d.z + d.w));
    s += __shfl_xor(s, 16); s += __shfl_xor(s, 32);
    return __builtin_amdgcn_rsqf(s * (1.0f / D) + EPS);
}
__device__ __forceinline__ void sg_swiglu(const Args& a, Frame& F, const bf16* Wt, const float* ssqs) {
    const int gw = F.vcu * NWAVES + F.wave, NGW = F.G * NWAVES, fr = F.lane & 15, fq = F.lane >> 4;
    const bf16* XB = (const bf16*)(a.ws + WS_XB); bf16* ACT = (bf16*)(a.ws + WS_ACT);
    LAS f32x4* xch = (LAS f32x4*)F.lds;
    for (int it = gw; it < 2 * 4 * (FF / 16); it += NGW) {
        const int id = it >> 1, kh = it & 1, mq = id & 3, jb = id >> 2, g0 = 16 * jb;
        const int grow = 256 * (g0 >> 7) + (g0 & 127);
        const bf16* bp[2] = {Wt + (size_t)(grow + fr) * D + kh * (D / 2) + 8 * fq, Wt + (size_t)(grow + 128 + fr) * D + kh * (D / 2) + 8 * fq};
        f32x4 c[4][2];
#pragma unroll
        for (int r = 0; r < 4; ++r) { c[r][0] = (f32x4){0.f, 0.f, 0.f, 0.f}; c[r][1] = (f32x4){0.f, 0.f, 0.f, 0.f}; }
        sg_kloop2<4, 2>(c, XB + (size_t)(MP + mq * 64 + fr) * D + kh * (D / 2) + 8 * fq, 16 * D, bp, D / 2);
        __syncthreads();
        if (kh) {
#pragma unroll
            for (int r = 0; r < 4; ++r) { xch[((F.wave >> 1) * 8 + 2 * r) * 64 + F.lane] = c[r][0]; xch[((F.wave >> 1) * 8 + 2 * r + 1) * 64 + F.lane] = c[r][1]; }
        }
        __syncthreads();
        if (!kh) {
#pragma unroll
            for (int r = 0; r < 4; ++r) {
                const int lr = mq * 64 + r * 16 + fr, m = MP + lr;
                const f32x4 g = c[r][0] + xch[((F.wave >> 1) * 8 + 2 * r) * 64 + F.lane], up = c[r][1] + xch[((F.wave >> 1) * 8 + 2 * r + 1) * 64 + F.lane];
                const float rs = sg_rstd(ssqs, lr, fq);
                float o[4];
#pragma unroll
                for (int j = 0; j < 4; ++j) o[j] = siluf_(g[j] * rs) * (up[j] * rs);
                v2u w; w.x = pk2(o[0], o[1]); w.y = pk2(o[2], o[3]);
                *(v2u*)(ACT + (size_t)m * FF + g0 + 4 * fq) = w;
            }
        }
    }
}
__device__ __forceinline__ void sg_resid(const Args& a, Frame& F, const bf16* A, int lda, const bf16* Wt, int K, const float* res_f32, float alpha, float* ssqs_out) {
    const int fr = F.lane & 15, fq = F.lane >> 4;
    bf16* XB = (bf16*)(a.ws + WS_XB);
    LAS f32x4* xch = (LAS f32x4*)F.lds;
    const int Ks = K >> 3, ks = F.wave * Ks;
    for (int u = F.vcu; u < 8 * (D / 32); u += F.G) {
        const int mp = u & 7, np = u >> 3;
        const bf16* bp[2] = {Wt + (size_t)(32 * np + fr) * K + ks + 8 * fq, Wt + (size_t)(32 * np + 16 + fr) * K + ks + 8 * fq};
        f32x4 c[2][2] = {{{0.f, 0.f, 0.f, 0.f}, {0.f, 0.f, 0.f, 0.f}}, {{0.f, 0.f, 0.f, 0.f}, {0.f, 0.f, 0.f, 0.f}}};
        sg_kloop2<2, 2>(c, A + (size_t)(MP + mp * 32 + fr) * lda + ks + 8 * fq, 16 * lda, bp, Ks);
        __syncthreads();
#pragma unroll
        for (int r = 0; r < 2; ++r) { xch[(F.wave * 4 + 2 * r) * 64 + F.lane] = c[r][0]; xch[(F.wave * 4 + 2 * r + 1) * 64 + F.lane] = c[r][1]; }
        __syncthreads();
        if (F.wave < 4) {
            f32x4 s = xch[F.wave * 64 + F.lane];
#pragma unroll
            for (int q = 1; q < 8; ++q) s += xch[(q * 4 + F.wave) * 64 + F.lane];
            const int r = F.wave >> 1, nb = 2 * np + (F.wave & 1), lr = mp * 32 + r * 16 + fr, m = MP + lr, n0 = 16 * nb + 4 * fq;
            f32x4 rr;
            if (res_f32) rr = *(const f32x4*)(res_f32 + (size_t)lr * D + n0);
            else { const v2u rb = *(const v2u*)(XB + (size_t)m * D + n0); rr = (f32x4){bflo(rb.x), bfhi(rb.x), bflo(rb.y), bfhi(rb.y)}; }
            const f32x4 v = rr + s * alpha;
            { v2u w; w.x = pk2(v[0], v[1]); w.y = pk2(v[2], v[3]); *(v2u*)(XB + (size_t)m * D + n0) = w; }
            if (ssqs_out) { float ss = (v[0] * v[0] + v[1] * v[1]) + (v[2] * v[2] + v[3] * v[3]); ss += __shfl_xor(ss, 16); ss += __shfl_xor(ss, 32); if (fq == 0) ssqs_out[(size_t)lr * 64 + nb] = ss; }
        }
    }
}
__device__ __forceinline__ void sg_proj(const Args& a, Frame& F) {
    const int gw = F.vcu * NWAVES + F.wave, NGW = F.G * NWAVES, fr = F.lane & 15, fq = F.lane >> 4;
    unsigned char* ws = a.ws;
    const bf16* XB = (const bf16*)(ws + WS_XB); const bf16* Wt = (const bf16*)(ws + WS_WAT); const float* ssqs = (const float*)(ws + WS_SSQAS);
    constexpr int NBLK = (NA - 240) / 16, NPAIR = (NBLK + 1) / 2;
    LAS f32x4* xch = (LAS f32x4*)F.lds;
    for (int it = gw; it < 2 * 4 * NPAIR; it += NGW) {
        const int id = it >> 1, kh = it & 1, mq = id & 3, jp = id >> 2;
        const bf16* bp[2] = {Wt + (size_t)(32 * jp + fr) * D + kh * (D / 2) + 8 * fq, Wt + (size_t)(32 * jp + 16 + fr) * D + kh * (D / 2) + 8 * fq};
        f32x4 c[4][2];
#pragma unroll
        for (int r = 0; r < 4; ++r) { c[r][0] = (f32x4){0.f, 0.f, 0.f, 0.f}; c[r][1] = (f32x4){0.f, 0.f, 0.f, 0.f}; }
        sg_kloop2<4, 2>(c, XB + (size_t)(MP + mq * 64 + fr) * D + kh * (D / 2) + 8 * fq, 16 * D, bp, D / 2);
        __syncthreads();
        if (kh) {
#pragma unroll
            for (int r = 0; r < 4; ++r) { xch[((F.wave >> 1) * 8 + 2 * r) * 64 + F.lane] = c[r][0]; xch[((F.wave >> 1) * 8 + 2 * r + 1) * 64 + F.lane] = c[r][1]; }
        }
        __syncthreads();
        if (kh) continue;
#pragma unroll
        for (int r = 0; r < 4; ++r) {
            const int lr = mq * 64 + r * 16 + fr, m = MP + lr;
            const float rs = sg_rstd(ssqs, lr, fq);
#pragma unroll
            for (int n = 0; n < 2; ++n) {
                const int n0 = 32 * jp + 16 * n, nq = n0 + 4 * fq;
                if (n0 >= 16 * NBLK) continue;
                f32x4 v = (c[r][n] + xch[((F.wave >> 1) * 8 + 2 * r + n) * 64 + F.lane]) * rs;
                if (n0 >= 4352) {
                    *(f32x4*)((float*)(ws + WS_GLR) + (size_t)m * 16 + 4 * fq) = v;
                } else if (n0 >= 4096) {
                    v2u w; w.x = pk2(v[0], v[1]); w.y = pk2(v[2], v[3]);
                    *(v2u*)((bf16*)(ws + WS_SKV) + (size_t)m * 256 + (nq - 4096)) = w;
                    const int bs = lr >> 5, t = lr & 31;
                    *(f32x4*)(a.out + (nq < 4224 ? O_CKS : O_CVS) + ((size_t)(bs * WINDOW + 96 + t)) * 128 + ((nq - 4096) & 127)) = v;
                } else {
                    bf16* dst; int col;
                    if (n0 < 1024) { dst = (bf16*)(ws + WS_T0); col = nq; if (n0 < 512) v = v * 0.08838834764831845f; }
                    else if (n0 < 2048) { dst = (bf16*)(ws + WS_T1); col = nq - 1024; }
                    else if (n0 < 3072) { dst = (bf16*)(ws + WS_T2); col = nq - 2048; v = v * (0.125f * LOG2E); }
                    else { dst = (bf16*)(ws + WS_T8); col = nq - 3072;
#pragma unroll
                        for (int j = 0; j < 4; ++j) v[j] = siluf_(v[j]); }
                    v2u w; w.x = pk2(v[0], v[1]); w.y = pk2(v[2], v[3]);
                    *(v2u*)(dst + (size_t)m * D + col) = w;
                }
            }
        }
    }
}
__device__ __forceinline__ void sg_gates(const Args& a, Frame& F) {
    const int fr = F.lane & 15, fq = F.lane >> 4;
    unsigned char* ws = a.ws;
    const bf16* XB = (const bf16*)(ws + WS_XB); const bf16* Wt = (const bf16*)(ws + WS_WBT); const float* ssqs = (const float*)(ws + WS_SSQAS);
    bf16* R = (bf16*)(ws + WS_T0); bf16* SS = (bf16*)(ws + WS_T7);
    LAS f32x4* xch = (LAS f32x4*)F.lds;
    const int ks = F.wave * (D / 8);
    for (int u = F.vcu; u < 4 * (D / 16); u += F.G) {
        const int mq = u & 3, nb = u >> 2, n0 = 16 * nb;
        const int grow = 256 * (n0 >> 7) + (n0 & 127);
        const bf16* bp[2] = {Wt + (size_t)(grow + fr) * D + ks + 8 * fq, Wt + (size_t)(grow + 128 + fr) * D + ks + 8 * fq};
        f32x4 c[4][2];
#pragma unroll
        for (int r = 0; r < 4; ++r) { c[r][0] = (f32x4){0.f, 0.f, 0.f, 0.f}; c[r][1] = (f32x4){0.f, 0.f, 0.f, 0.f}; }
        sg_kloop2<4, 2>(c, XB + (size_t)(MP + mq * 64 + fr) * D + ks + 8 * fq, 16 * D, bp, D / 8);
        __syncthreads();
#pragma unroll
        for (int r = 0; r < 4; ++r) { xch[(F.wave * 8 + 2 * r) * 64 + F.lane] = c[r][0]; xch[(F.wave * 8 + 2 * r + 1) * 64 + F.lane] = c[r][1]; }
        __syncthreads();
        if (F.wave < 4) {
            f32x4 cg = xch[(2 * F.wave) * 64 + F.lane], cs = xch[(2 * F.wave + 1) * 64 + F.lane];
#pragma unroll
            for (int q = 1; q < 8; ++q) { cg += xch[(q * 8 + 2 * F.wave) * 64 + F.lane]; cs += xch[(q * 8 + 2 * F.wave + 1) * 64 + F.lane]; }
            const int lr = mq * 64 + F.wave * 16 + fr, m = MP + lr;
            const float rs = sg_rstd(ssqs, lr, fq);
            float r[4], ss[4];
#pragma unroll
            for (int j = 0; j < 4; ++j) { const float eg = fast_exp(-cg[j] * rs), es = fast_exp(-cs[j] * rs); ss[j] = fast_rcp(1.0f + es); r[j] = (1.0f + es) * fast_rcp(1.0f + eg); }
            v2u w; w.x = pk2(r[0], r[1]); w.y = pk2(r[2], r[3]); *(v2u*)(R + (size_t)m * D + n0 + 4 * fq) = w;
            w.x = pk2(ss[0], ss[1]); w.y = pk2(ss[2], ss[3]); *(v2u*)(SS + (size_t)m * D + n0 + 4 * fq) = w;
        }
    }
}
__device__ __forceinline__ void sg_branch(const Args& a, Frame& F) {
    const int fr = F.lane & 15, fq = F.lane >> 4;
    unsigned char* ws = a.ws;
    const bf16* Wt = (const bf16*)(ws + WS_WBRT);
    const bf16* GG = (const bf16*)(ws + WS_T0); const bf16* GS = (const bf16*)(ws + WS_T7); bf16* O = (bf16*)(ws + WS_T8);
    LAS f32x4* xch = (LAS f32x4*)F.lds;
    const int half = F.wave >> 2, kq = (F.wave & 3) * (D / 4);
    const bf16* Asrc = (const bf16*)(ws + (half ? WS_T2 : WS_T1));
    for (int u = F.vcu; u < 8 * (D / 32); u += F.G) {
        const int mp = u & 7, np = u >> 3;
        const bf16* bp[2] = {Wt + (size_t)(32 * np + fr) * (2 * D) + half * D + kq + 8 * fq, Wt + (size_t)(32 * np + 16 + fr) * (2 * D) + half * D + kq + 8 * fq};
        f32x4 c[2][2] = {{{0.f, 0.f, 0.f, 0.f}, {0.f, 0.f, 0.f, 0.f}}, {{0.f, 0.f, 0.f, 0.f}, {0.f, 0.f, 0.f, 0.f}}};
        sg_kloop2<2, 2>(c, Asrc + (size_t)(MP + mp * 32 + fr) * D + kq + 8 * fq, 16 * D, bp, D / 4);
        __syncthreads();
#pragma unroll
        for (int r = 0; r < 2; ++r) { xch[(F.wave * 4 + 2 * r) * 64 + F.lane] = c[r][0]; xch[(F.wave * 4 + 2 * r + 1) * 64 + F.lane] = c[r][1]; }
        __syncthreads();
        if (F.wave < 4) {
            f32x4 ca = xch[F.wave * 64 + F.lane], cb = xch[(16 + F.wave) * 64 + F.lane];
#pragma unroll
            for (int q = 1; q < 4; ++q) { ca += xch[(q * 4 + F.wave) * 64 + F.lane]; cb += xch[((4 + q) * 4 + F.wave) * 64 + F.lane]; }
            const int r = F.wave >> 1, m = MP + mp * 32 + r * 16 + fr, n0 = 16 * (2 * np + (F.wave & 1)) + 4 * fq;
            const v2u g = *(const v2u*)(GG + (size_t)m * D + n0), sv = *(const v2u*)(GS + (size_t)m * D + n0);
            const float rr[4] = {bflo(g.x), bfhi(g.x), bflo(g.y), bfhi(g.y)}, ss[4] = {bflo(sv.x), bfhi(sv.x), bflo(sv.y), bfhi(sv.y)};
            v2u w; w.x = pk2((ca[0] * rr[0] + cb[0]) * ss[0], (ca[1] * rr[1] + cb[1]) * ss[1]); w.y = pk2((ca[2] * rr[2] + cb[2]) * ss[2], (ca[3] * rr[3] + cb[3]) * ss[3]);
            *(v2u*)(O + (size_t)m * D + n0) = w;
        }
    }
}

template <int K> __device__ __forceinline__ void run_phase(const Args& args, LAS unsigned char* ldsp) {
    Frame F;
    { int t = threadIdx.x; asm volatile("" : "+v"(t)); F.tid = t; }
    F.lds = ldsp; F.lane = F.tid & 63; F.wave = __builtin_amdgcn_readfirstlane(F.tid >> 6);
    F.G = gridDim.x; { const int bx = blockIdx.x; F.vcu = (F.G % 8 == 0) ? (bx % 8) * (F.G / 8) + bx / 8 : bx; }
    F.out = args.out; F.ws = args.ws;
    unsigned char* ws = args.ws;
    const int gw = F.vcu * NWAVES + F.wave, NGW = F.G * NWAVES;
    bf16* XB = (bf16*)(ws + WS_XB); bf16* ACT = (bf16*)(ws + WS_ACT);
    float* X = args.out + O_Y;
    (void)gw; (void)NGW; (void)XB; (void)ACT; (void)X;
    if constexpr (K == 0) { p0_prologue(args, F); }
    if constexpr (K == 1) {
        pg8::Gemm g{XB, XB, (const bf16*)(ws + WS_W1T), D, D, D, 1}; pg8::StaticOrder S; S.init(MP / 256, 2 * FF / 256, 1, F.G, (int)blockIdx.x);
        pg8::EpiSwiglu E{ACT, (const float*)(ws + WS_SSQ0)};
        pg8::gemm_phase<pg8::EpiSwiglu, true>(F.lds, g, S, E);
        sg_swiglu(args, F, (const bf16*)(ws + WS_W1T), (const float*)(ws + WS_SSQ0S));
    }
    if constexpr (K == 2) {
        pg8::Gemm g{ACT, ACT, (const bf16*)(ws + WS_W1OT), FF, FF, FF, 1}; pg8::StaticOrder S; S.init(MP / 256, D / 256, 1, F.G, (int)blockIdx.x);
        pg8::EpiResid<true> E{nullptr, XB, (float*)(ws + WS_SSQA), 0.5f};
        pg8::gemm_phase<pg8::EpiResid<true>, true>(F.lds, g, S, E);
        sg_resid(args, F, ACT, FF, (const bf16*)(ws + WS_W1OT), FF, nullptr, 0.5f, (float*)(ws + WS_SSQAS));
    }
    if constexpr (K == 3) {
        pg8::Gemm g{XB, XB, (const bf16*)(ws + WS_WAT), D, D, D, 1}; pg8::StaticOrder S; S.init(MP / 256, NA / 256, 1, F.G, (int)blockIdx.x);
        pg8::EpiProjA E{(bf16*)(ws + WS_T0), (bf16*)(ws + WS_T1), (bf16*)(ws + WS_T2), (bf16*)(ws + WS_T8), (bf16*)(ws + WS_SKV), (float*)(ws + WS_GLR), args.out, (const float*)(ws + WS_SSQA)};
        pg8::gemm_phase<pg8::EpiProjA, true>(F.lds, g, S, E);
        sg_proj(args, F);
    }
    if constexpr (K == 4) {
#define G1_SEQ(u) ((u) < NB * 64 * GH ? (u) >> 8 : NB + (((u) - NB * 64 * GH) >> 2))
#define G1_CHK(u) ((u) < NB * 64 * GH ? ((u) >> 2) & 63 : 0)
        const int hh = F.vcu & 3, dcol = F.tid & 127;
        float w[16];
#pragma unroll
        for (int r = 0; r < 16; ++r) w[r] = args.in[10][r * 512 + hh * 128 + dcol];
        const float bias = args.in[11][hh * 128 + dcol];
        G1Regs RA, RB;
        int u = F.vcu;
        if (u < NUNIT_G) g1_load(RA, args, G1_SEQ(u), G1_CHK(u), hh, F.tid);
        while (u < NUNIT_G) {
            const int u1 = u + F.G; if (u1 < NUNIT_G) g1_load(RB, args, G1_SEQ(u1), G1_CHK(u1), hh, F.tid);
            g1_compute(RA, w, bias, args, F, G1_SEQ(u), G1_CHK(u), hh);
            if (u1 >= NUNIT_G) break;
            const int u2 = u1 + F.G; if (u2 < NUNIT_G) g1_load(RA, args, G1_SEQ(u2), G1_CHK(u2), hh, F.tid);
            g1_compute(RB, w, bias, args, F, G1_SEQ(u1), G1_CHK(u1), hh);
            u = u2;
        }
#undef G1_SEQ
#undef G1_CHK
    }
    if constexpr (K == 5) {
        const int nh = F.G >> 1;
        constexpr int NSWA_P = NB * 64 * SKV, NSWA_S = NB * SKV;
        if ((F.vcu & 1) == 0) {
            for (int it = F.vcu >> 1; it < NB * GH * 4; it += nh) { g2_item<false>(args, F, it >> 2, it & 3); g2_item<true>(args, F, it >> 2, it & 3); }
        } else {
            for (int us = F.vcu >> 1; us < NSWA_S; us += nh) swa_unit(args, F, NB + (us >> 1), 0, us & 1);
        }
    }
    if constexpr (K == 12) {
        constexpr int NSWA_P = NB * 64 * SKV;
        unsigned* qhead = (unsigned*)(ws + WS_CTL) + 12288;
        volatile LAS unsigned* qslot = (volatile LAS unsigned*)(F.lds + MISC_OFF) + 16;
        unsigned t0 = 0, t1 = 0;
        if (F.tid == 0) { t0 = __hip_atomic_fetch_add(qhead, 1u, __ATOMIC_RELAXED, __HIP_MEMORY_SCOPE_AGENT); t1 = __hip_atomic_fetch_add(qhead, 1u, __ATOMIC_RELAXED, __HIP_MEMORY_SCOPE_AGENT); qslot[0] = t0; qslot[1] = t1; }
        __syncthreads();
        int u = (int)qslot[0], u1 = (int)qslot[1];
        SwaRegs RA, RB;
        if (u < NSWA_P) swa_p_load(RA, args, u, F.tid);
        while (u < NSWA_P) {
            unsigned tn = 0;
            if (F.tid == 0) tn = __hip_atomic_fetch_add(qhead, 1u, __ATOMIC_RELAXED, __HIP_MEMORY_SCOPE_AGENT);
            if (u1 < NSWA_P) swa_p_load(RB, args, u1, F.tid);
            swa_p_compute(RA, args, F, u);
            if (F.tid == 0) qslot[2] = tn;
            LDS_BAR();
            const int u2 = (int)qslot[2];
            if (u1 >= NSWA_P) break;
            if (F.tid == 0) tn = __hip_atomic_fetch_add(qhead, 1u, __ATOMIC_RELAXED, __HIP_MEMORY_SCOPE_AGENT);
            if (u2 < NSWA_P) swa_p_load(RA, args, u2, F.tid);
            swa_p_compute(RB, args, F, u1);
            if (F.tid == 0) qslot[3] = tn;
            LDS_BAR();
            u = u2; u1 = (int)qslot[3];
        }
        if (F.vcu & 1) {
            LDS_BAR();
            LAS float* scr = (LAS float*)(F.lds + F.wave * 16384);
            for (int l = (F.vcu >> 1) * NWAVES + F.wave; l < P0_NLATE; l += (F.G >> 1) * NWAVES) p0_weight_item(args, P0_NEARLY + l, scr, F.lane);
        }
    }
    if constexpr (K == 6) {
        bf16* OG = (bf16*)(ws + WS_T1); const bf16* GR = (const bf16*)(ws + WS_T8);
        for (int m0 = gw; m0 < M; m0 += 4 * NGW) {
            v4u ov[4][2], gv4[4][2];
#pragma unroll
            for (int r = 0; r < 4; ++r) { const int m = m0 + r * NGW; if (m < M) {
                ov[r][0] = *(const v4u*)(OG + (size_t)m * D + 16 * F.lane); ov[r][1] = *(const v4u*)(OG + (size_t)m * D + 16 * F.lane + 8);
                gv4[r][0] = *(const v4u*)(GR + (size_t)m * D + 16 * F.lane); gv4[r][1] = *(const v4u*)(GR + (size_t)m * D + 16 * F.lane + 8); } }
#pragma unroll
            for (int r = 0; r < 4; ++r) { const int m = m0 + r * NGW; if (m < M) {
                const v4u o0 = ov[r][0], o1 = ov[r][1], g0 = gv4[r][0], g1 = gv4[r][1];
                float ovf[16] = {bflo(o0.x), bfhi(o0.x), bflo(o0.y), bfhi(o0.y), bflo(o0.z), bfhi(o0.z), bflo(o0.w), bfhi(o0.w), bflo(o1.x), bfhi(o1.x), bflo(o1.y), bfhi(o1.y), bflo(o1.z), bfhi(o1.z), bflo(o1.w), bfhi(o1.w)};
                const float gvf[16] = {bflo(g0.x), bfhi(g0.x), bflo(g0.y), bfhi(g0.y), bflo(g0.z), bfhi(g0.z), bflo(g0.w), bfhi(g0.w), bflo(g1.x), bfhi(g1.x), bflo(g1.y), bfhi(g1.y), bflo(g1.z), bfhi(g1.z), bflo(g1.w), bfhi(g1.w)};
                float ss = 0.f;
#pragma unroll
                for (int j = 0; j < 16; ++j) ss += ovf[j] * ovf[j];
                ss += __shfl_xor(ss, 1); ss += __shfl_xor(ss, 2); ss += __shfl_xor(ss, 4); ss += __shfl_xor(ss, 8);
                const float rs = __builtin_amdgcn_rsqf(ss * (1.0f / GDV) + EPS);
#pragma unroll
                for (int j = 0; j < 16; ++j) ovf[j] = ovf[j] * rs * gvf[j];
                v4u w0, w1;
                w0.x = pk2(ovf[0], ovf[1]); w0.y = pk2(ovf[2], ovf[3]); w0.z = pk2(ovf[4], ovf[5]); w0.w = pk2(ovf[6], ovf[7]);
                w1.x = pk2(ovf[8], ovf[9]); w1.y = pk2(ovf[10], ovf[11]); w1.z = pk2(ovf[12], ovf[13]); w1.w = pk2(ovf[14], ovf[15]);
                *(v4u*)(OG + (size_t)m * D + 16 * F.lane) = w0; *(v4u*)(OG + (size_t)m * D + 16 * F.lane + 8) = w1; } }
        }
        __syncthreads();
        pg8::Gemm g{XB, XB, (const bf16*)(ws + WS_WBT), D, D, D, 1}; pg8::StaticOrder S; S.init(MP / 256, NBP / 256, 1, F.G, (int)blockIdx.x);
        pg8::EpiProjB E{(bf16*)(ws + WS_T0), (bf16*)(ws + WS_T7), (const float*)(ws + WS_SSQA)};
        pg8::gemm_phase<pg8::EpiProjB, true>(F.lds, g, S, E);
        sg_gates(args, F);
    }
    if constexpr (K == 7) {
        pg8::Gemm g{(const bf16*)(ws + WS_T1), (const bf16*)(ws + WS_T2), (const bf16*)(ws + WS_WBRT), D, 2 * D, D, 2}; pg8::StaticOrder S; S.init(MP / 256, D / 256, 2, F.G, (int)blockIdx.x);
        pg8::EpiBranch E{(const bf16*)(ws + WS_T0), (const bf16*)(ws + WS_T7), (bf16*)(ws + WS_T8)};
        pg8::gemm_phase<pg8::EpiBranch, true>(F.lds, g, S, E);
        sg_branch(args, F);
    }
    if constexpr (K == 8) {
        pg8::Gemm g{(const bf16*)(ws + WS_T8), (const bf16*)(ws + WS_T8), (const bf16*)(ws + WS_WOUTT), D, D, D, 1}; pg8::StaticOrder S; S.init(MP / 256, D / 256, 1, F.G, (int)blockIdx.x);
        pg8::EpiResid<true> E{nullptr, XB, (float*)(ws + WS_SSQB), 1.0f};
        pg8::gemm_phase<pg8::EpiResid<true>, true>(F.lds, g, S, E);
        sg_resid(args, F, (const bf16*)(ws + WS_T8), D, (const bf16*)(ws + WS_WOUTT), D, nullptr, 1.0f, (float*)(ws + WS_SSQBS));
    }
    if constexpr (K == 9) {
        pg8::Gemm g{XB, XB, (const bf16*)(ws + WS_W2T), D, D, D, 1}; pg8::StaticOrder S; S.init(MP / 256, 2 * FF / 256, 1, F.G, (int)blockIdx.x);
        pg8::EpiSwiglu E{ACT, (const float*)(ws + WS_SSQB)};
        pg8::gemm_phase<pg8::EpiSwiglu, true>(F.lds, g, S, E);
        sg_swiglu(args, F, (const bf16*)(ws + WS_W2T), (const float*)(ws + WS_SSQBS));
    }
    if constexpr (K == 10) {
        pg8::Gemm g{ACT, ACT, (const bf16*)(ws + WS_W2OT), FF, FF, FF, 1}; pg8::StaticOrder S; S.init(MP / 256, D / 256, 1, F.G, (int)blockIdx.x);
        pg8::EpiFinal E{XB, X, args.in[20], (unsigned*)(ws + WS_XSLOT), (unsigned*)(ws + WS_CTL) + CW_PAN, 0.5f};
        pg8::gemm_phase<pg8::EpiFinal, true>(F.lds, g, S, E);
        sg_resid(args, F, ACT, FF, (const bf16*)(ws + WS_W2OT), FF, nullptr, 0.5f, nullptr);
    }
    if constexpr (K == 11) {
        const f32x4* gf = (const f32x4*)args.in[20];
        f32x4 g4[4];
#pragma unroll
        for (int q = 0; q < 4; ++q) g4[q] = gf[4 * F.lane + q];
        for (int m0 = MP + gw; m0 < M; m0 += 4 * NGW) {
            v4u xv[4][2];
#pragma unroll
            for (int r = 0; r < 4; ++r) { const int m = m0 + r * NGW; if (m < M) { xv[r][0] = *(const v4u*)(XB + (size_t)m * D + 16 * F.lane); xv[r][1] = *(const v4u*)(XB + (size_t)m * D + 16 * F.lane + 8); } }
#pragma unroll
            for (int r = 0; r < 4; ++r) { const int m = m0 + r * NGW; if (m < M) {
                const v4u x0 = xv[r][0], x1 = xv[r][1];
                float v[16] = {bflo(x0.x), bfhi(x0.x), bflo(x0.y), bfhi(x0.y), bflo(x0.z), bfhi(x0.z), bflo(x0.w), bfhi(x0.w), bflo(x1.x), bfhi(x1.x), bflo(x1.y), bfhi(x1.y), bflo(x1.z), bfhi(x1.z), bflo(x1.w), bfhi(x1.w)};
                float s2 = 0.f;
#pragma unroll
                for (int j = 0; j < 16; ++j) s2 += v[j] * v[j];
                const float rs = __builtin_amdgcn_rsqf(wave_sum(s2) * (1.0f / D) + EPS);
                f32x4* yr = (f32x4*)(X + (size_t)m * D + 16 * F.lane);
#pragma unroll
                for (int q = 0; q < 4; ++q) yr[q] = (f32x4){v[4 * q] * rs * g4[q][0], v[4 * q + 1] * rs * g4[q][1], v[4 * q + 2] * rs * g4[q][2], v[4 * q + 3] * rs * g4[q][3]}; } }
        }
    }
}

#ifndef MK_SEQ
#define MK_SEQ P(0) S P(1) S P(2) S P(3) S P(4) S P(5) P(12) S P(6) S P(7) S P(8) S P(9) S P(10) S P(11)
#endif
__global__ void __launch_bounds__(NWAVES * 64, 2) mk_fwd(Args args) {
    extern __shared__ __attribute__((aligned(16))) unsigned char lds[];
    LAS unsigned char* ldsp = (LAS unsigned char*)lds;
    volatile LAS unsigned* MISC = (volatile LAS unsigned*)(ldsp + MISC_OFF);
    if (threadIdx.x < 32) MISC[threadIdx.x] = 0u;
    __syncthreads();
    XcdBarrier bar = xcd_barrier_post((unsigned*)(args.ws + WS_CTL) + 4096, MISC + 8);
#define P(k) if (args.ph_hi > (k)) run_phase<k>(args, ldsp);
#define S xcd_barrier(bar);
    MK_SEQ
#undef P
#undef S
}

extern "C" void kernel_launch(void* const* d_in, const int* in_sizes, int n_in, void* d_out, int out_size, void* d_ws, size_t ws_size, hipStream_t stream) {
    static int grid = 0;
    if (grid == 0) {
        if (n_in != 21 || in_sizes[0] != MP * D || (size_t)out_size != O_END || ws_size < WS_END) { fprintf(stderr, "kernel_launch: unexpected shapes (n_in %d in0 %d out %d ws %zu need %zu)\n", n_in, n_in > 0 ? in_sizes[0] : -1, out_size, ws_size, (size_t)WS_END); grid = -1; return; }
        int dev = 0, cus = 0, per_cu = 0;
        if (hipGetDevice(&dev) != hipSuccess || hipDeviceGetAttribute(&cus, hipDeviceAttributeMultiprocessorCount, dev) != hipSuccess) { grid = -1; return; }
        if (hipFuncSetAttribute((const void*)mk_fwd, hipFuncAttributeMaxDynamicSharedMemorySize, LDS_BYTES) != hipSuccess) { fprintf(stderr, "kernel_launch: hipFuncSetAttribute failed\n"); grid = -1; return; }
        if (hipOccupancyMaxActiveBlocksPerMultiprocessor(&per_cu, (const void*)mk_fwd, NWAVES * 64, LDS_BYTES) != hipSuccess || per_cu < 1) { fprintf(stderr, "kernel_launch: occupancy query says %d\n", per_cu); per_cu = 1; }
        (void)hipGetLastError();
        grid = cus;
    }
    if (grid < 0) return;
    Args a{};
    for (int i = 0; i < 21; ++i) a.in[i] = (const float*)d_in[i];
    a.out = (float*)d_out; a.ws = (unsigned char*)d_ws;
    if (hipMemsetAsync((char*)d_ws + WS_CTL, 0, 65536, stream) != hipSuccess) { fprintf(stderr, "kernel_launch: memset failed\n"); return; }
    a.ph_lo = 0; a.ph_hi = 13;
    void* kargs[] = {&a};
    hipError_t e = hipLaunchCooperativeKernel((const void*)mk_fwd, dim3(grid), dim3(NWAVES * 64), kargs, LDS_BYTES, stream);
    if (e != hipSuccess) fprintf(stderr, "kernel_launch: cooperative launch failed: %s\n", hipGetErrorString(e));
}
```

Baseline: 1.950 ms.

## Store GEMM activations in tile-blocked layout, precompute row rstd in LDS, reorder sample work

Intermediate activations (XB, SwiGLU output, branch outputs, gate tensors) are now written and read in a pre-swizzled 256x64 tile-blocked layout. This lets the GEMM A-operand staging use contiguous tile offsets instead of strided row addressing. Per-row RMSNorm reciprocal scales are prefetched and reduced into LDS before the main loop rather than recomputed in every epilogue. Small-batch sample work is split into pre- and post-GEMM halves, the GLA gate step gains a counter-based handoff, weight loads become nontemporal, and the gate-norm loop is reorganized. The changes cover many kernels, and the layout change makes every producer and consumer depend on the new addressing being consistent.

```diff
diff --git a/kernel.hip b/kernel.hip
--- a/kernel.hip
+++ b/kernel.hip
@@ -55,7 +55,7 @@
 constexpr size_t WS_GLR = WS_ABUF + (size_t)M * 256 * 2;
 constexpr size_t WS_XSLOT = (WS_GLR + (size_t)M * 16 * 4 + 4095) & ~(size_t)4095;
 constexpr size_t WS_END = WS_XSLOT + (size_t)(MP / 256) * 256 * 4 * 4;
-constexpr int CW_PAN = 13312, CW_PAN_STRIDE = 16;
+constexpr int CW_PAN = 13312, CW_PAN_STRIDE = 16, CW_G1S = 12352;
 constexpr size_t WS_ACT = WS_T0;
 static_assert((size_t)M * FF * 2 <= 5 * R1, "act overlay");
 static_assert(WS_END <= 512 * MiB, "workspace map must fit 512 MiB");
@@ -121,6 +121,10 @@
 __host__ __device__ __forceinline__ void stage_rc(int b, int& R, int& C) { const int st = b / 1024, sb = b % 1024, swz = sb ^ (((sb >> 9) & 1) << 5); R = (st >> 1) * 16 + swz / 64; C = (st & 1) * 32 + (swz % 64) / 2; }
 __host__ __device__ __forceinline__ int perm32(int rho) { const int n = rho >> 4, i = rho & 15; return 8 * (i >> 2) + 4 * n + (i & 3); }
 
+__device__ __forceinline__ size_t xb_off(int pm, int rr, int cc) { return ((size_t)(pm * (1024 / BK) + (cc >> 6))) * (2 * HTB) + (size_t)((rr >> 7) * HTB + lds_byte(rr & 127, cc & 63)); }
+__device__ __forceinline__ size_t xb_piece(int pm, int pn, int wr, int wc, int ai, int m, int bj) {
+    return ((size_t)(pm * (1024 / BK) + pn * 4 + bj * 2 + (wc >> 1))) * (2 * HTB) + (size_t)(ai * HTB + (((wr * 4 + m) * 2 + (wc & 1)) << 10));
+}
 struct Unit { int pm, pn, sub; };
 struct Gemm { const bf16_t* A0; const bf16_t* A1; const bf16_t* Bt; int lda, ldb, K, nsub; };
 
@@ -139,12 +143,11 @@
 typedef f32x4 Acc[2][2][4][2];
 
 struct EpiSwiglu {
-    static constexpr bool PERM = true, FUSED = false;
+    static constexpr bool PERM = true, FUSED = false, RSTD_LDS = true;
     bf16_t* O; const float* ssqp;
     __device__ __forceinline__ bool keep(const Unit&) const { return false; }
-    __device__ __forceinline__ void operator()(Acc& acc, const Unit& u, int wr, int wc, int fr, int fq) const {
+    __device__ __forceinline__ void operator()(Acc& acc, const Unit& u, int wr, int wc, int fr, int fq, const float (&rsa)[2][4]) const {
         const int row0 = u.pm * BM + wr * 64 + fr, col0 = u.pn * HALF + wc * 32 + 8 * fq;
-        float rsa[2][4]; rows_rstd(rsa, ssqp, row0, fq);
 #pragma unroll
         for (int ai = 0; ai < 2; ++ai)
 #pragma unroll
@@ -156,17 +159,18 @@
 #pragma unroll
                     for (int j = 0; j < 4; ++j) { const float g = acc[ai][0][m][n][j] * rs, up = acc[ai][1][m][n][j] * rs; o[n * 4 + j] = siluf_(g) * up; }
                 u32x4 w; w.x = pk2(o[0], o[1]); w.y = pk2(o[2], o[3]); w.z = pk2(o[4], o[5]); w.w = pk2(o[6], o[7]);
-                *(u32x4*)(O + (size_t)row * FF + col0) = w;
+                const int rr = row & (BM - 1);
+                *(u32x4*)((char*)O + ((size_t)(u.pm * (FF / BK) + (col0 >> 6))) * (2 * HTB) + (rr >> 7) * HTB + lds_byte(rr & 127, col0 & 63)) = w;
             }
     }
 };
 template <bool RES_BF16> struct EpiResid {
-    static constexpr bool PERM = true, FUSED = false;
+    static constexpr bool PERM = true, FUSED = false, RSTD_LDS = false;
     const float* res_f32; bf16_t* XBo; float* ssqp; float alpha;
     __device__ __forceinline__ bool keep(const Unit&) const { return false; }
     __device__ __forceinline__ void operator()(Acc& acc, const Unit& u, int wr, int wc, int fr, int fq) const {
         const int col0 = u.pn * BM + wc * 32 + 8 * fq;
-        const char* rbase = (const char*)XBo + (size_t)u.pm * BM * D * 2; const unsigned loff = (unsigned)((wr * 64 + fr) * D + col0) * 2u;
+        const unsigned xlo = (unsigned)lds_byte(fr, 8 * fq);
         u32x4 rb[2][4][2];
         if (RES_BF16) {
 #pragma unroll
@@ -174,7 +178,7 @@
 #pragma unroll
                 for (int m = 0; m < 4; ++m)
 #pragma unroll
-                    for (int bj = 0; bj < 2; ++bj) rb[ai][m][bj] = *(const u32x4*)(rbase + (size_t)((ai * HALF + m * 16) * D + bj * HALF) * 2 + loff);
+                    for (int bj = 0; bj < 2; ++bj) rb[ai][m][bj] = *(const u32x4*)((const char*)XBo + xb_piece(u.pm, u.pn, wr, wc, ai, m, bj) + xlo);
         }
 #pragma unroll
         for (int ai = 0; ai < 2; ++ai)
@@ -190,7 +194,7 @@
                     else { r0 = *(const f32x4*)(res_f32 + off); r1 = *(const f32x4*)(res_f32 + off + 4); }
                     const f32x4 v0 = r0 + acc[ai][bj][m][0] * alpha, v1 = r1 + acc[ai][bj][m][1] * alpha;
                     u32x4 w; w.x = pk2(v0[0], v0[1]); w.y = pk2(v0[2], v0[3]); w.z = pk2(v1[0], v1[1]); w.w = pk2(v1[2], v1[3]);
-                    *(u32x4*)((char*)rbase + (size_t)((ai * HALF + m * 16) * D + bj * HALF) * 2 + loff) = w;
+                    *(u32x4*)((char*)XBo + xb_piece(u.pm, u.pn, wr, wc, ai, m, bj) + xlo) = w;
                     ss += (v0[0] * v0[0] + v0[1] * v0[1]) + (v0[2] * v0[2] + v0[3] * v0[3]) + (v1[0] * v1[0] + v1[1] * v1[1]) + (v1[2] * v1[2] + v1[3] * v1[3]);
                 }
                 ss += __shfl_xor(ss, 16); ss += __shfl_xor(ss, 32);
@@ -200,10 +204,10 @@
     }
 };
 struct EpiProjA {
-    static constexpr bool PERM = true, FUSED = false;
+    static constexpr bool PERM = true, FUSED = false, RSTD_LDS = true;
     bf16_t *QK, *V, *SQ, *GR, *SKVb; float* GLR; float* out; const float* ssqp;
     __device__ __forceinline__ bool keep(const Unit&) const { return false; }
-    __device__ __forceinline__ void operator()(Acc& acc, const Unit& u, int wr, int wc, int fr, int fq) const {
+    __device__ __forceinline__ void operator()(Acc& acc, const Unit& u, int wr, int wc, int fr, int fq, const float (&rsa)[2][4]) const {
         const int pn = u.pn;
         bf16_t* dst; int ld = D, cbase; float scale = 1.f; int mode = 0;
         if (pn < 4) { dst = QK; cbase = pn * BM; if (pn < 2) scale = 0.08838834764831845f; }
@@ -212,7 +216,6 @@
         else if (pn < 16) { dst = GR; cbase = (pn - 12) * BM; mode = 1; }
         else if (pn == 16) { dst = SKVb; ld = 256; cbase = 0; mode = 2; }
         else { dst = SKVb; cbase = 0; mode = 3; }
-        float rsa[2][4]; rows_rstd(rsa, ssqp, u.pm * BM + wr * 64 + fr, fq);
 #pragma unroll
         for (int ai = 0; ai < 2; ++ai)
 #pragma unroll
@@ -240,12 +243,11 @@
     }
 };
 struct EpiProjB {
-    static constexpr bool PERM = true, FUSED = false;
+    static constexpr bool PERM = true, FUSED = false, RSTD_LDS = true;
     bf16_t *R, *SS; const float* ssqp;
     __device__ __forceinline__ bool keep(const Unit&) const { return false; }
-    __device__ __forceinline__ void operator()(Acc& acc, const Unit& u, int wr, int wc, int fr, int fq) const {
+    __device__ __forceinline__ void operator()(Acc& acc, const Unit& u, int wr, int wc, int fr, int fq, const float (&rsa)[2][4]) const {
         const int row0 = u.pm * BM + wr * 64 + fr, col0 = u.pn * HALF + wc * 32 + 8 * fq;
-        float rsa[2][4]; rows_rstd(rsa, ssqp, row0, fq);
 #pragma unroll
         for (int ai = 0; ai < 2; ++ai)
 #pragma unroll
@@ -257,20 +259,22 @@
 #pragma unroll
                     for (int j = 0; j < 4; ++j) { const float eg = fast_exp(-acc[ai][0][m][n][j] * rs), es = fast_exp(-acc[ai][1][m][n][j] * rs);
                         ss[n * 4 + j] = fast_rcp(1.0f + es); r[n * 4 + j] = (1.0f + es) * fast_rcp(1.0f + eg); }
+                const size_t po = ((size_t)(u.pm * 8 + u.pn) << 16) + (size_t)((((wr * 4 + wc) * 8 + ai * 4 + m) << 10) + (fq * 16 + fr) * 16);
                 u32x4 w; w.x = pk2(r[0], r[1]); w.y = pk2(r[2], r[3]); w.z = pk2(r[4], r[5]); w.w = pk2(r[6], r[7]);
-                *(u32x4*)(R + (size_t)row * D + col0) = w;
+                *(u32x4*)((char*)R + po) = w;
                 w.x = pk2(ss[0], ss[1]); w.y = pk2(ss[2], ss[3]); w.z = pk2(ss[4], ss[5]); w.w = pk2(ss[6], ss[7]);
-                *(u32x4*)(SS + (size_t)row * D + col0) = w;
+                *(u32x4*)((char*)SS + po) = w;
             }
     }
 };
 struct EpiBranch {
-    static constexpr bool PERM = true, FUSED = false;
+    static constexpr bool PERM = true, FUSED = false, RSTD_LDS = false;
     const bf16_t *R, *SS; bf16_t* O;
     __device__ __forceinline__ bool keep(const Unit& u) const { return u.sub == 0; }
     __device__ __forceinline__ void operator()(Acc& acc, const Unit& u, int wr, int wc, int fr, int fq) const {
         const int col0 = u.pn * BM + wc * 32 + 8 * fq;
         const bf16_t* G = u.sub == 0 ? R : SS;
+        const unsigned xlo = (unsigned)lds_byte(fr, 8 * fq);
         const size_t tbase = (size_t)u.pm * BM * D * 2; const unsigned loff = (unsigned)((wr * 64 + fr) * D + col0) * 2u;
         const char* gbase = (const char*)G + tbase; char* obase = (char*)O + tbase;
         u32x4 gq[2][4][2];
@@ -279,7 +283,7 @@
 #pragma unroll
             for (int m = 0; m < 4; ++m)
 #pragma unroll
-                for (int bj = 0; bj < 2; ++bj) gq[ai][m][bj] = *(const u32x4*)(gbase + (size_t)((ai * HALF + m * 16) * D + bj * HALF) * 2 + loff);
+                for (int bj = 0; bj < 2; ++bj) gq[ai][m][bj] = *(const u32x4*)((const char*)G + ((size_t)(u.pm * 8 + 2 * u.pn + bj) << 16) + (size_t)((((wr * 4 + wc) * 8 + ai * 4 + m) << 10) + (fq * 16 + fr) * 16));
 #pragma unroll
         for (int ai = 0; ai < 2; ++ai)
 #pragma unroll
@@ -296,7 +300,7 @@
 #pragma unroll
                         for (int j = 0; j < 4; ++j) { o[j] = acc[ai][bj][m][0][j] * gv[j]; o[4 + j] = acc[ai][bj][m][1][j] * gv[4 + j]; }
                         u32x4 w; w.x = pk2(o[0], o[1]); w.y = pk2(o[2], o[3]); w.z = pk2(o[4], o[5]); w.w = pk2(o[6], o[7]);
-                        *(u32x4*)(obase + (size_t)((ai * HALF + m * 16) * D + bj * HALF) * 2 + loff) = w;
+                        *(u32x4*)((char*)O + xb_piece(u.pm, u.pn, wr, wc, ai, m, bj) + xlo) = w;
                     }
                 }
             }
@@ -304,20 +308,20 @@
 };
 constexpr int EX_OFF = 131072;
 struct EpiFinal {
-    static constexpr bool PERM = true, FUSED = true;
+    static constexpr bool PERM = true, FUSED = true, RSTD_LDS = false;
     const bf16_t* XBr; float* Y; const float* gfin; unsigned* xslot; unsigned* cnt; float alpha;
     __device__ __forceinline__ bool keep(const Unit&) const { return false; }
     __device__ __forceinline__ void fused(Acc& acc, const Unit& u, int wr, int wc, int fr, int fq, PG8_LAS unsigned char* lds, int wid, int lane) const {
         PG8_LAS float* P = (PG8_LAS float*)(lds + EX_OFF); PG8_LAS float* Sx = (PG8_LAS float*)(lds + EX_OFF + 4096);
         const int col0 = u.pn * BM + wc * 32 + 8 * fq;
-        const char* rbase = (const char*)XBr + (size_t)u.pm * BM * D * 2; const unsigned loff = (unsigned)((wr * 64 + fr) * D + col0) * 2u;
+        const unsigned xlo = (unsigned)lds_byte(fr, 8 * fq);
         u32x4 rq[2][4][2];
 #pragma unroll
         for (int ai = 0; ai < 2; ++ai)
 #pragma unroll
             for (int m = 0; m < 4; ++m)
 #pragma unroll
-                for (int bj = 0; bj < 2; ++bj) rq[ai][m][bj] = *(const u32x4*)(rbase + (size_t)((ai * HALF + m * 16) * D + bj * HALF) * 2 + loff);
+                for (int bj = 0; bj < 2; ++bj) rq[ai][m][bj] = *(const u32x4*)((const char*)XBr + xb_piece(u.pm, u.pn, wr, wc, ai, m, bj) + xlo);
 #pragma unroll
         for (int ai = 0; ai < 2; ++ai)
 #pragma unroll
@@ -373,17 +377,17 @@
     }
 };
 
-template <class Epi, bool ALIGN_EPI>
+template <class Epi, bool ALIGN_EPI, bool ABLK = false>
 __device__ __forceinline__ void gemm_phase(PG8_LAS unsigned char* lds, const Gemm g, const StaticOrder& S, const Epi& E) {
     const int tid = threadIdx.x, wid = __builtin_amdgcn_readfirstlane(tid >> 6), lane = tid & 63, wr = wid >> 2, wc = wid & 3, fr = lane & 15, fq = lane >> 4;
     const int K = g.K, nt = K / BK;
     unsigned voffA[2], voffB[2];
 #pragma unroll
     for (int i = 0; i < 2; ++i) { int R, C; stage_rc(tid * 16 + i * 8192, R, C); const int Rb = Epi::PERM ? ((R & ~31) + perm32(R & 31)) : R;
-        voffA[i] = (unsigned)(R * g.lda + C) * 2u; voffB[i] = (unsigned)(Rb * g.ldb + C) * 2u; }
-    const size_t kstep = (size_t)(BK * 2);
-    const size_t hstepA = (size_t)HALF * g.lda * 2, hstepB = (size_t)HALF * g.ldb * 2;
-    const size_t tstepA = 2 * hstepA, tstepB = 2 * hstepB;
+        voffA[i] = ABLK ? (unsigned)(tid * 16 + i * 8192) : (unsigned)(R * g.lda + C) * 2u; voffB[i] = (unsigned)(Rb * g.ldb + C) * 2u; }
+    const size_t kstepB = (size_t)(BK * 2), kstepA = ABLK ? (size_t)(2 * HTB) : (size_t)(BK * 2);
+    const size_t hstepA = ABLK ? (size_t)HTB : (size_t)HALF * g.lda * 2, hstepB = (size_t)HALF * g.ldb * 2;
+    const size_t tstepA = ABLK ? (size_t)(g.K / BK) * (2 * HTB) : 2 * hstepA, tstepB = 2 * hstepB;
     const unsigned ldsw = (unsigned)wid * 1024u;
     const int aoff = lds_byte(wr * 64 + fr, fq * 8), boff = lds_byte(wc * 32 + fr, fq * 8);
 #define PG8_SA(b, h) (((b) * 2 + (h)) * HTB)
@@ -413,19 +417,34 @@
                 for (int n = 0; n < 2; ++n) acc[a][b][m][n] = (f32x4){0.f, 0.f, 0.f, 0.f};
     bf16x8 At[4][2], B0[2][2], B1[2][2];
     const char* cA = PG8_ABASE(cur); const char* cB = PG8_BBASE(cur);
+    constexpr int RS_MAXT = 12;
+    PG8_LAS float* RS = (PG8_LAS float*)(lds + EX_OFF);
+    f32x4 rq[RS_MAXT][2];
+    if constexpr (Epi::RSTD_LDS) {
+#pragma unroll
+        for (int i = 0; i < RS_MAXT; ++i) { Unit t; if (S.next(i, t)) { const float* p = E.ssqp + (size_t)(t.pm * BM + wid * 32 + (lane & 31)) * 16 + (lane >> 5) * 8; rq[i][0] = *(const f32x4*)p; rq[i][1] = *(const f32x4*)(p + 4); } }
+    }
     PG8_STAGE(PG8_SB(0, 0), cB, voffB); PG8_STAGE(PG8_SB(0, 1), cB + hstepB, voffB); PG8_STAGE(PG8_SA(0, 0), cA, voffA); PG8_STAGE(PG8_SA(0, 1), cA + hstepA, voffA);
+    if constexpr (Epi::RSTD_LDS) {
+        const int prow = wid * 32 + (lane & 31), slot = (((prow >> 6) & 1) * 16 + (prow & 15)) * 8 + (prow >> 7) * 4 + ((prow >> 4) & 3);
+#pragma unroll
+        for (int i = 0; i < RS_MAXT; ++i) { Unit t; if (S.next(i, t)) {
+            float sm = ((rq[i][0].x + rq[i][0].y) + (rq[i][0].z + rq[i][0].w)) + ((rq[i][1].x + rq[i][1].y) + (rq[i][1].z + rq[i][1].w));
+            sm += __shfl_xor(sm, 32);
+            if (lane < 32) RS[i * 256 + slot] = __builtin_amdgcn_rsqf(sm * (1.0f / D) + EPS); } }
+    }
     if (wr == 1) PG8_BAR;
     PG8_WAIT_V(2); PG8_BAR;
-    PG8_STAGE(PG8_SB(1, 0), cB + kstep, voffB); PG8_STAGE(PG8_SA(1, 0), cA + kstep, voffA); PG8_STAGE(PG8_SB(1, 1), cB + hstepB + kstep, voffB);
+    PG8_STAGE(PG8_SB(1, 0), cB + kstepB, voffB); PG8_STAGE(PG8_SA(1, 0), cA + kstepA, voffA); PG8_STAGE(PG8_SB(1, 1), cB + hstepB + kstepB, voffB);
     PG8_WAIT_V(6); PG8_BAR;
     for (;;) {
         const bool has_next = S.next(ui + 1, nxt);
         const char* nA = has_next ? PG8_ABASE(nxt) : cA; const char* nB = has_next ? PG8_BBASE(nxt) : cB;
         for (int t = 0; t < nt; t += 2) {
             const bool last = (t == nt - 2);
-            const char* a1 = cA + (size_t)(t + 1) * kstep;
-            const char* a2 = last ? nA : cA + (size_t)(t + 2) * kstep; const char* b2 = last ? nB : cB + (size_t)(t + 2) * kstep;
-            const char* a3 = a2 + kstep; const char* b3 = b2 + kstep;
+            const char* a1 = cA + (size_t)(t + 1) * kstepA;
+            const char* a2 = last ? nA : cA + (size_t)(t + 2) * kstepA; const char* b2 = last ? nB : cB + (size_t)(t + 2) * kstepB;
+            const char* a3 = a2 + kstepA; const char* b3 = b2 + kstepB;
             PG8_LDB(B0, 0, 0); PG8_LDB(B1, 0, 1); PG8_SCHED; PG8_LDA(At, 0, 0); PG8_STAGE(PG8_SA(1, 1), a1 + hstepA, voffA);
             PG8_WAIT_V(8); PG8_WAIT_L(0); PG8_BAR; PG8_MMA(0, 0, At, B0); PG8_MMA(0, 1, At, B1); PG8_BAR; PG8_SCHED;
             PG8_LDA(At, 0, 1); PG8_STAGE(PG8_SB(0, 0), b2, voffB); PG8_STAGE(PG8_SB(0, 1), b2 + hstepB, voffB); PG8_STAGE(PG8_SA(0, 0), a2, voffA);
@@ -436,7 +455,15 @@
             PG8_WAIT_V(8); PG8_WAIT_L(0); PG8_BAR; PG8_MMA(1, 0, At, B0); PG8_MMA(1, 1, At, B1); PG8_BAR; PG8_SCHED;
         }
         if constexpr (ALIGN_EPI) { if (wr == 0) PG8_BAR; }
-        if constexpr (Epi::FUSED) E.fused(acc, cur, wr, wc, fr, fq, lds, wid, lane); else E(acc, cur, wr, wc, fr, fq);
+        if constexpr (Epi::FUSED) E.fused(acc, cur, wr, wc, fr, fq, lds, wid, lane);
+        else if constexpr (Epi::RSTD_LDS) {
+            float rsa[2][4];
+            if (ui < RS_MAXT) { const f32x4 r0 = *(const PG8_LAS f32x4*)(RS + ui * 256 + (wr * 16 + fr) * 8), r1 = *(const PG8_LAS f32x4*)(RS + ui * 256 + (wr * 16 + fr) * 8 + 4);
+#pragma unroll
+                for (int m = 0; m < 4; ++m) { rsa[0][m] = r0[m]; rsa[1][m] = r1[m]; } }
+            else rows_rstd(rsa, E.ssqp, cur.pm * BM + wr * 64 + fr, fq);
+            E(acc, cur, wr, wc, fr, fq, rsa);
+        } else E(acc, cur, wr, wc, fr, fq);
         if (!has_next) break;
         if (!E.keep(cur)) {
 #pragma unroll
@@ -543,7 +570,7 @@
     if (al16) {
         f32x4 v[8];
 #pragma unroll
-        for (int i = 0; i < 8; ++i) { const int p_ = lane + 64 * i; v[i] = *(const f32x4*)(W + (size_t)(k0 + (p_ >> 3)) * N + scol0 + (p_ & 7) * 4); }
+        for (int i = 0; i < 8; ++i) { const int p_ = lane + 64 * i; v[i] = __builtin_nontemporal_load((const f32x4*)(W + (size_t)(k0 + (p_ >> 3)) * N + scol0 + (p_ & 7) * 4)); }
 #pragma unroll
         for (int i = 0; i < 8; ++i) { const int p_ = lane + 64 * i, kk = p_ >> 3, c = (p_ & 7) * 4; const float g = gain ? gain[(k0 + kk) & gmask] : 1.0f;
             scr[kk * 33 + c] = v[i][0] * g; scr[kk * 33 + c + 1] = v[i][1] * g; scr[kk * 33 + c + 2] = v[i][2] * g; scr[kk * 33 + c + 3] = v[i][3] * g; }
@@ -609,27 +636,41 @@
     unsigned char* ws = a.ws;
     for (int it = gw; it < P0_NEARLY; it += NGW) p0_weight_item(a, it, scr, F.lane);
     bf16* XB = (bf16*)(ws + WS_XB); float* ssq0 = (float*)(ws + WS_SSQ0);
-    for (int m0 = gw; m0 < M; m0 += 4 * NGW) {
+#define P0_XDONE(V, m) do { \
+        float s_ = 0.f; \
+        _Pragma("unroll") for (int j = 0; j < 4; ++j) s_ += (V[j].x * V[j].x + V[j].y * V[j].y) + (V[j].z * V[j].z + V[j].w * V[j].w); \
+        s_ = wave_sum(s_); \
+        _Pragma("unroll") for (int j = 0; j < 4; ++j) { const int k_ = 4 * (F.lane + 64 * j); \
+            unsigned long long* o8 = (m) < MP ? (unsigned long long*)((char*)XB + ((size_t)(((m) >> 8) * (D / 64) + (k_ >> 6))) * 32768 + ((((m) & 255) >> 7) * 16384) + pg8::lds_byte((m) & 127, k_ & 63)) \
+                                              : (unsigned long long*)(XB + (size_t)(m) * D + k_); \
+            *o8 = (unsigned long long)pk2(V[j].x, V[j].y) | ((unsigned long long)pk2(V[j].z, V[j].w) << 32); } \
+        if ((m) < MP) { if (F.lane < 16) ssq0[(size_t)(m) * 16 + F.lane] = F.lane == 0 ? s_ : 0.f; } \
+        else ((float*)(ws + WS_SSQ0S))[(size_t)((m) - MP) * 64 + F.lane] = F.lane == 0 ? s_ : 0.f; } while (0)
+    const int nfull = P0_NEARLY % NGW; int sidx = gw - nfull; if (sidx < 0) sidx += NGW;
+    const int ms = MP + sidx; const bool hasS = ms < M;
+    f32x4 vs[4];
+    if (hasS) { const f32x4* xr = (const f32x4*)(a.in[1] + (size_t)sidx * D) + F.lane;
+#pragma unroll
+        for (int j = 0; j < 4; ++j) vs[j] = __builtin_nontemporal_load(xr + 64 * j); }
+    for (int m0 = 4 * gw; m0 < MP; m0 += 4 * NGW) {
         f32x4 v[4][4];
 #pragma unroll
-        for (int r = 0; r < 4; ++r) { const int m = m0 + r * NGW;
-            if (m < M) { const f32x4* xr = (const f32x4*)(m < MP ? a.in[0] + (size_t)m * D : a.in[1] + (size_t)(m - MP) * D) + F.lane;
-#pragma unroll
-                for (int j = 0; j < 4; ++j) v[r][j] = xr[64 * j]; } }
-#pragma unroll
-        for (int r = 0; r < 4; ++r) { const int m = m0 + r * NGW;
-            if (m < M) {
-                float s = 0.f;
-#pragma unroll
-                for (int j = 0; j < 4; ++j) s += (v[r][j].x * v[r][j].x + v[r][j].y * v[r][j].y) + (v[r][j].z * v[r][j].z + v[r][j].w * v[r][j].w);
-                s = wave_sum(s);
-                unsigned long long* o8 = (unsigned long long*)(XB + (size_t)m * D) + F.lane;
-#pragma unroll
-                for (int j = 0; j < 4; ++j) o8[64 * j] = (unsigned long long)pk2(v[r][j].x, v[r][j].y) | ((unsigned long long)pk2(v[r][j].z, v[r][j].w) << 32);
-                if (m < MP) { if (F.lane < 16) ssq0[(size_t)m * 16 + F.lane] = F.lane == 0 ? s : 0.f; }
-                else ((float*)(ws + WS_SSQ0S))[(size_t)(m - MP) * 64 + F.lane] = F.lane == 0 ? s : 0.f;
-            } }
-    }
+        for (int r = 0; r < 4; ++r) { const int m = m0 + r;
+            if (m < MP) { const f32x4* xr = (const f32x4*)(a.in[0] + (size_t)m * D) + F.lane;
+#pragma unroll
+                for (int j = 0; j < 4; ++j) v[r][j] = __builtin_nontemporal_load(xr + 64 * j); } }
+#pragma unroll
+        for (int r = 0; r < 4; ++r) { const int m = m0 + r; if (m < MP) P0_XDONE(v[r], m); }
+    }
+    if (hasS) P0_XDONE(vs, ms);
+    for (int m = ms + NGW; m < M; m += NGW) {
+        const f32x4* xr = (const f32x4*)(a.in[1] + (size_t)(m - MP) * D) + F.lane;
+        f32x4 v1[4];
+#pragma unroll
+        for (int j = 0; j < 4; ++j) v1[j] = xr[64 * j];
+        P0_XDONE(v1, m);
+    }
+#undef P0_XDONE
     const int gt = gw * 64 + F.lane, NGT = NGW * 64;
     for (int i = gt; i < 2 * NB * 96 * 32; i += NGT) {
         const int which = i / (NB * 96 * 32), r = i % (NB * 96 * 32), b = r / (96 * 32), rr = r % (96 * 32);
@@ -1008,117 +1049,159 @@
         for (int r = 0; r < 4; ++r) so[((size_t)bh * 128 + 16 * wave + 4 * fq + r) * 256 + es * 64 + eb * 16 + fr] = S[eb][r];
 }
 
-template <int RM, int RN> __device__ __forceinline__ void sg_kloop2(f32x4 (&c)[RM][RN], const bf16* ap, int arow16, const bf16* (&bp)[RN], int K) {
-#pragma unroll 4
-    for (int k0 = 0; k0 < K; k0 += 32) {
-        bf16x8 av[RM], bv[RN];
-#pragma unroll
-        for (int r = 0; r < RM; ++r) av[r] = *(const bf16x8*)(ap + (size_t)r * arow16 + k0);
-#pragma unroll
-        for (int n = 0; n < RN; ++n) bv[n] = *(const bf16x8*)(bp[n] + k0);
-#pragma unroll
-        for (int r = 0; r < RM; ++r)
-#pragma unroll
-            for (int n = 0; n < RN; ++n) c[r][n] = __builtin_amdgcn_mfma_f32_16x16x32_bf16(bv[n], av[r], c[r][n], 0, 0, 0);
-    }
-}
-__device__ __forceinline__ float sg_rstd(const float* ssqs, int lr, int fq) {
-    const f32x4* p = (const f32x4*)(ssqs + (size_t)lr * 64 + fq * 16);
-    const f32x4 a = p[0], b = p[1], c = p[2], d = p[3];
-    float s = ((a.x + a.y) + (a.z + a.w)) + ((b.x + b.y) + (b.z + b.w)) + ((c.x + c.y) + (c.z + c.w)) + ((d.x + d.y) + (d.z + d.w));
+template <int RM, int RN> struct SgT {
+    static constexpr int TM = 64 * RM, TN = 32 * RN, NLD = (TM + TN) / 8, LPW = (NLD + 7) / 8, STAGE = (TM + TN) * 128, NST = (RM == 2 ? 6 : 12);
+};
+#define SG_ROW(i)   (8 * (F.wave + 8 * (i)) + (F.lane >> 3))
+#define SG_KOFF(R)  (((F.lane & 7) ^ (((R) >> 1) & 7)) * 8)
+template <int RM, int RN, class Hook>
+__device__ __forceinline__ void sgemm(f32x4 (&c)[RM][RN], f32x4 (&cs)[RM][RN], LAS unsigned char* lds, int wave, int lane,
+                                      const bf16* (&p0)[SgT<RM, RN>::LPW], const bf16* (&p1)[SgT<RM, RN>::LPW], int NC, int ks, Hook&& hook) {
+    typedef SgT<RM, RN> T;
+    constexpr int LPW = T::LPW, NST = T::NST, STAGE = T::STAGE, TM = T::TM;
+    const int fr = lane & 15, fq = lane >> 4, wr4 = wave >> 1, wc2 = wave & 1;
+    const bool full = (wave + 8 * (LPW - 1)) < T::NLD;
+    unsigned aoff[RM][2], boff[RN][2];
+#pragma unroll
+    for (int r = 0; r < RM; ++r) { const int R = wr4 * 16 * RM + r * 16 + fr, g = (R >> 1) & 7;
+#pragma unroll
+        for (int j = 0; j < 2; ++j) aoff[r][j] = (unsigned)(R * 128 + (((4 * j + fq) ^ g) * 16)); }
+#pragma unroll
+    for (int n = 0; n < RN; ++n) { const int R = TM + wc2 * 16 * RN + n * 16 + fr, g = (R >> 1) & 7;
+#pragma unroll
+        for (int j = 0; j < 2; ++j) boff[n][j] = (unsigned)(R * 128 + (((4 * j + fq) ^ g) * 16)); }
+    int kci = 0, si = 0, sr = 0;
+#define SG_ISSUE() do { const int kk = kci < NC ? kci : NC - 1; LAS unsigned char* st = lds + si * STAGE; \
+        _Pragma("unroll") for (int i = 0; i < LPW; ++i) if (i < LPW - 1 || full) { const bf16* src = kk < ks ? p0[i] + kk * 64 : p1[i] + (kk - ks) * 64; \
+            __builtin_amdgcn_global_load_lds((const unsigned*)src, (LAS unsigned*)(st + (wave + 8 * i) * 1024), 16, 0, 0); } \
+        ++kci; si = (si + 1 == NST) ? 0 : si + 1; } while (0)
+#pragma unroll 1
+    for (int i = 0; i < NST - 1; ++i) SG_ISSUE();
+    hook();
+#pragma unroll 1
+    for (int kc = 0; kc < NC; ++kc) {
+        if (full) asm volatile("s_waitcnt vmcnt(%0)" :: "n"((NST - 2) * LPW) : "memory"); else asm volatile("s_waitcnt vmcnt(%0)" :: "n"((NST - 2) * (LPW - 1)) : "memory");
+        __builtin_amdgcn_s_barrier(); asm volatile("" ::: "memory");
+        SG_ISSUE();
+        if (kc == ks) {
+#pragma unroll
+            for (int r = 0; r < RM; ++r)
+#pragma unroll
+                for (int n = 0; n < RN; ++n) { cs[r][n] = c[r][n]; c[r][n] = (f32x4){0.f, 0.f, 0.f, 0.f}; }
+        }
+        const LAS unsigned char* st = lds + sr * STAGE; sr = (sr + 1 == NST) ? 0 : sr + 1;
+        bf16x8 av[RM][2], bv[RN][2];
+#pragma unroll
+        for (int r = 0; r < RM; ++r) { av[r][0] = *(const LAS bf16x8*)(st + aoff[r][0]); av[r][1] = *(const LAS bf16x8*)(st + aoff[r][1]); }
+#pragma unroll
+        for (int n = 0; n < RN; ++n) { bv[n][0] = *(const LAS bf16x8*)(st + boff[n][0]); bv[n][1] = *(const LAS bf16x8*)(st + boff[n][1]); }
+#pragma unroll
+        for (int j = 0; j < 2; ++j)
+#pragma unroll
+            for (int r = 0; r < RM; ++r)
+#pragma unroll
+                for (int n = 0; n < RN; ++n) c[r][n] = __builtin_amdgcn_mfma_f32_16x16x32_bf16(bv[n][j], av[r][j], c[r][n], 0, 0, 0);
+    }
+    asm volatile("s_waitcnt vmcnt(0)" ::: "memory");
+    __builtin_amdgcn_s_barrier(); asm volatile("" ::: "memory");
+#undef SG_ISSUE
+}
+#define SG_UNITS(u, NU) const int sg_half = F.G >> 1, sg_nf = (NU) < sg_half ? (NU) : sg_half; \
+    for (int u = (part == 0 ? ((F.vcu & 1) ? (F.vcu >> 1) : (NU)) : ((F.vcu & 1) ? (NU) : sg_nf + (F.vcu >> 1))); u < (part == 0 ? sg_nf : (NU)); u += sg_half)
+__device__ __forceinline__ unsigned sg_touch(const bf16* p) { return *(const unsigned*)p; }
+#define SG_SINK1(x) asm volatile("" :: "v"(x))
+struct SgSsq { f32x4 a, b, c, d; };
+__device__ __forceinline__ void sg_ssq_ld(SgSsq& q, const float* ssqs, int lr, int fq) { const f32x4* p = (const f32x4*)(ssqs + (size_t)lr * 64 + fq * 16); q.a = p[0]; q.b = p[1]; q.c = p[2]; q.d = p[3]; }
+__device__ __forceinline__ float sg_ssq_rstd(const SgSsq& q) {
+    float s = ((q.a.x + q.a.y) + (q.a.z + q.a.w)) + ((q.b.x + q.b.y) + (q.b.z + q.b.w)) + ((q.c.x + q.c.y) + (q.c.z + q.c.w)) + ((q.d.x + q.d.y) + (q.d.z + q.d.w));
     s += __shfl_xor(s, 16); s += __shfl_xor(s, 32);
     return __builtin_amdgcn_rsqf(s * (1.0f / D) + EPS);
 }
-__device__ __forceinline__ void sg_swiglu(const Args& a, Frame& F, const bf16* Wt, const float* ssqs) {
-    const int gw = F.vcu * NWAVES + F.wave, NGW = F.G * NWAVES, fr = F.lane & 15, fq = F.lane >> 4;
+__device__ __forceinline__ int sg_gate_row(int cg, int b) { const int blk = b >> 4, g0 = 16 * (2 * cg + (blk >> 1)); return 256 * (g0 >> 7) + (g0 & 127) + (blk & 1) * 128 + (b & 15); }
+__device__ __forceinline__ void sg_swiglu(const Args& a, Frame& F, const bf16* Wt, const float* ssqs, int part) {
+    const int fr = F.lane & 15, fq = F.lane >> 4, wr4 = F.wave >> 1, wc2 = F.wave & 1;
     const bf16* XB = (const bf16*)(a.ws + WS_XB); bf16* ACT = (bf16*)(a.ws + WS_ACT);
-    LAS f32x4* xch = (LAS f32x4*)F.lds;
-    for (int it = gw; it < 2 * 4 * (FF / 16); it += NGW) {
-        const int id = it >> 1, kh = it & 1, mq = id & 3, jb = id >> 2, g0 = 16 * jb;
-        const int grow = 256 * (g0 >> 7) + (g0 & 127);
-        const bf16* bp[2] = {Wt + (size_t)(grow + fr) * D + kh * (D / 2) + 8 * fq, Wt + (size_t)(grow + 128 + fr) * D + kh * (D / 2) + 8 * fq};
-        f32x4 c[4][2];
-#pragma unroll
-        for (int r = 0; r < 4; ++r) { c[r][0] = (f32x4){0.f, 0.f, 0.f, 0.f}; c[r][1] = (f32x4){0.f, 0.f, 0.f, 0.f}; }
-        sg_kloop2<4, 2>(c, XB + (size_t)(MP + mq * 64 + fr) * D + kh * (D / 2) + 8 * fq, 16 * D, bp, D / 2);
-        __syncthreads();
-        if (kh) {
-#pragma unroll
-            for (int r = 0; r < 4; ++r) { xch[((F.wave >> 1) * 8 + 2 * r) * 64 + F.lane] = c[r][0]; xch[((F.wave >> 1) * 8 + 2 * r + 1) * 64 + F.lane] = c[r][1]; }
-        }
-        __syncthreads();
-        if (!kh) {
-#pragma unroll
-            for (int r = 0; r < 4; ++r) {
-                const int lr = mq * 64 + r * 16 + fr, m = MP + lr;
-                const f32x4 g = c[r][0] + xch[((F.wave >> 1) * 8 + 2 * r) * 64 + F.lane], up = c[r][1] + xch[((F.wave >> 1) * 8 + 2 * r + 1) * 64 + F.lane];
-                const float rs = sg_rstd(ssqs, lr, fq);
-                float o[4];
-#pragma unroll
-                for (int j = 0; j < 4; ++j) o[j] = siluf_(g[j] * rs) * (up[j] * rs);
-                v2u w; w.x = pk2(o[0], o[1]); w.y = pk2(o[2], o[3]);
-                *(v2u*)(ACT + (size_t)m * FF + g0 + 4 * fq) = w;
-            }
-        }
-    }
-}
-__device__ __forceinline__ void sg_resid(const Args& a, Frame& F, const bf16* A, int lda, const bf16* Wt, int K, const float* res_f32, float alpha, float* ssqs_out) {
-    const int fr = F.lane & 15, fq = F.lane >> 4;
+    SG_UNITS(u, 2 * (FF / 32)) {
+        const int rh = u & 1, cg = u >> 1;
+        const unsigned t0 = sg_touch(Wt + (size_t)sg_gate_row(cg, F.tid >> 4) * D + (F.tid & 15) * 64), t1 = sg_touch(Wt + (size_t)sg_gate_row(cg, 32 + (F.tid >> 4)) * D + (F.tid & 15) * 64);
+        const bf16* p0[3]; const bf16* p1[3];
+#pragma unroll
+        for (int i = 0; i < 3; ++i) { const int R = SG_ROW(i), ko = SG_KOFF(R);
+            p0[i] = R < 128 ? XB + (size_t)(MP + rh * 128 + R) * D + ko : Wt + (size_t)sg_gate_row(cg, R - 128) * D + ko; p1[i] = p0[i]; }
+        SgSsq q[2]; float rsv[2] = {0.f, 0.f};
+#pragma unroll
+        for (int r = 0; r < 2; ++r) sg_ssq_ld(q[r], ssqs, rh * 128 + wr4 * 32 + r * 16 + fr, fq);
+        f32x4 c[2][2], cs[2][2];
+#pragma unroll
+        for (int r = 0; r < 2; ++r) { c[r][0] = (f32x4){0.f, 0.f, 0.f, 0.f}; c[r][1] = (f32x4){0.f, 0.f, 0.f, 0.f}; }
+        sgemm<2, 2>(c, cs, F.lds, F.wave, F.lane, p0, p1, D / 64, 1 << 30, [&] { rsv[0] = sg_ssq_rstd(q[0]); rsv[1] = sg_ssq_rstd(q[1]); });
+        SG_SINK1(t0); SG_SINK1(t1);
+#pragma unroll
+        for (int r = 0; r < 2; ++r) {
+            const int m = MP + rh * 128 + wr4 * 32 + r * 16 + fr; const float rs = rsv[r];
+            float o[4];
+#pragma unroll
+            for (int j = 0; j < 4; ++j) o[j] = siluf_(c[r][0][j] * rs) * (c[r][1][j] * rs);
+            v2u w; w.x = pk2(o[0], o[1]); w.y = pk2(o[2], o[3]);
+            *(v2u*)(ACT + (size_t)m * FF + 16 * (2 * cg + wc2) + 4 * fq) = w;
+        }
+    }
+}
+__device__ __forceinline__ void sg_resid(const Args& a, Frame& F, const bf16* A, int lda, const bf16* Wt, int K, const float* res_f32, float alpha, float* ssqs_out, int part) {
+    const int fr = F.lane & 15, fq = F.lane >> 4, wr4 = F.wave >> 1, wc2 = F.wave & 1;
     bf16* XB = (bf16*)(a.ws + WS_XB);
-    LAS f32x4* xch = (LAS f32x4*)F.lds;
-    const int Ks = K >> 3, ks = F.wave * Ks;
-    for (int u = F.vcu; u < 8 * (D / 32); u += F.G) {
-        const int mp = u & 7, np = u >> 3;
-        const bf16* bp[2] = {Wt + (size_t)(32 * np + fr) * K + ks + 8 * fq, Wt + (size_t)(32 * np + 16 + fr) * K + ks + 8 * fq};
-        f32x4 c[2][2] = {{{0.f, 0.f, 0.f, 0.f}, {0.f, 0.f, 0.f, 0.f}}, {{0.f, 0.f, 0.f, 0.f}, {0.f, 0.f, 0.f, 0.f}}};
-        sg_kloop2<2, 2>(c, A + (size_t)(MP + mp * 32 + fr) * lda + ks + 8 * fq, 16 * lda, bp, Ks);
-        __syncthreads();
-#pragma unroll
-        for (int r = 0; r < 2; ++r) { xch[(F.wave * 4 + 2 * r) * 64 + F.lane] = c[r][0]; xch[(F.wave * 4 + 2 * r + 1) * 64 + F.lane] = c[r][1]; }
-        __syncthreads();
-        if (F.wave < 4) {
-            f32x4 s = xch[F.wave * 64 + F.lane];
-#pragma unroll
-            for (int q = 1; q < 8; ++q) s += xch[(q * 4 + F.wave) * 64 + F.lane];
-            const int r = F.wave >> 1, nb = 2 * np + (F.wave & 1), lr = mp * 32 + r * 16 + fr, m = MP + lr, n0 = 16 * nb + 4 * fq;
-            f32x4 rr;
-            if (res_f32) rr = *(const f32x4*)(res_f32 + (size_t)lr * D + n0);
-            else { const v2u rb = *(const v2u*)(XB + (size_t)m * D + n0); rr = (f32x4){bflo(rb.x), bfhi(rb.x), bflo(rb.y), bfhi(rb.y)}; }
-            const f32x4 v = rr + s * alpha;
-            { v2u w; w.x = pk2(v[0], v[1]); w.y = pk2(v[2], v[3]); *(v2u*)(XB + (size_t)m * D + n0) = w; }
-            if (ssqs_out) { float ss = (v[0] * v[0] + v[1] * v[1]) + (v[2] * v[2] + v[3] * v[3]); ss += __shfl_xor(ss, 16); ss += __shfl_xor(ss, 32); if (fq == 0) ssqs_out[(size_t)lr * 64 + nb] = ss; }
-        }
-    }
-}
-__device__ __forceinline__ void sg_proj(const Args& a, Frame& F) {
-    const int gw = F.vcu * NWAVES + F.wave, NGW = F.G * NWAVES, fr = F.lane & 15, fq = F.lane >> 4;
+    const int NC = K >> 6;
+    SG_UNITS(u, 4 * (D / 32)) {
+        const int rq = u & 3, cg = u >> 2;
+        unsigned t0 = 0u, t1 = 0u, t2 = 0u;
+        if (F.tid < 32 * NC) t0 = sg_touch(Wt + (size_t)(32 * cg + (F.tid & 31)) * K + (F.tid >> 5) * 64);
+        if (F.tid + 512 < 32 * NC) t1 = sg_touch(Wt + (size_t)(32 * cg + (F.tid & 31)) * K + ((F.tid + 512) >> 5) * 64);
+        if (F.tid + 1024 < 32 * NC) t2 = sg_touch(Wt + (size_t)(32 * cg + (F.tid & 31)) * K + ((F.tid + 1024) >> 5) * 64);
+        const bf16* p0[2]; const bf16* p1[2];
+        { const int R = SG_ROW(0), ko = SG_KOFF(R); p0[0] = A + (size_t)(MP + rq * 64 + R) * lda + ko; p1[0] = p0[0]; }
+        { const int R = SG_ROW(1), ko = SG_KOFF(R); p0[1] = Wt + (size_t)(32 * cg + ((R - 64) & 31)) * K + ko; p1[1] = p0[1]; }
+        f32x4 c[1][1] = {{{0.f, 0.f, 0.f, 0.f}}}, cs[1][1];
+        sgemm<1, 1>(c, cs, F.lds, F.wave, F.lane, p0, p1, NC, 1 << 30, [] {});
+        SG_SINK1(t0); SG_SINK1(t1); SG_SINK1(t2);
+        const int nb = 2 * cg + wc2, lr = rq * 64 + wr4 * 16 + fr, m = MP + lr, n0 = 16 * nb + 4 * fq;
+        f32x4 rr;
+        if (res_f32) rr = *(const f32x4*)(res_f32 + (size_t)lr * D + n0);
+        else { const v2u rb = *(const v2u*)(XB + (size_t)m * D + n0); rr = (f32x4){bflo(rb.x), bfhi(rb.x), bflo(rb.y), bfhi(rb.y)}; }
+        const f32x4 v = rr + c[0][0] * alpha;
+        { v2u w; w.x = pk2(v[0], v[1]); w.y = pk2(v[2], v[3]); *(v2u*)(XB + (size_t)m * D + n0) = w; }
+        if (ssqs_out) { float ss = (v[0] * v[0] + v[1] * v[1]) + (v[2] * v[2] + v[3] * v[3]); ss += __shfl_xor(ss, 16); ss += __shfl_xor(ss, 32); if (fq == 0) ssqs_out[(size_t)lr * 64 + nb] = ss; }
+    }
+}
+__device__ __forceinline__ void sg_proj(const Args& a, Frame& F, int part) {
+    const int fr = F.lane & 15, fq = F.lane >> 4, wr4 = F.wave >> 1, wc2 = F.wave & 1;
     unsigned char* ws = a.ws;
     const bf16* XB = (const bf16*)(ws + WS_XB); const bf16* Wt = (const bf16*)(ws + WS_WAT); const float* ssqs = (const float*)(ws + WS_SSQAS);
-    constexpr int NBLK = (NA - 240) / 16, NPAIR = (NBLK + 1) / 2;
-    LAS f32x4* xch = (LAS f32x4*)F.lds;
-    for (int it = gw; it < 2 * 4 * NPAIR; it += NGW) {
-        const int id = it >> 1, kh = it & 1, mq = id & 3, jp = id >> 2;
-        const bf16* bp[2] = {Wt + (size_t)(32 * jp + fr) * D + kh * (D / 2) + 8 * fq, Wt + (size_t)(32 * jp + 16 + fr) * D + kh * (D / 2) + 8 * fq};
-        f32x4 c[4][2];
-#pragma unroll
-        for (int r = 0; r < 4; ++r) { c[r][0] = (f32x4){0.f, 0.f, 0.f, 0.f}; c[r][1] = (f32x4){0.f, 0.f, 0.f, 0.f}; }
-        sg_kloop2<4, 2>(c, XB + (size_t)(MP + mq * 64 + fr) * D + kh * (D / 2) + 8 * fq, 16 * D, bp, D / 2);
-        __syncthreads();
-        if (kh) {
-#pragma unroll
-            for (int r = 0; r < 4; ++r) { xch[((F.wave >> 1) * 8 + 2 * r) * 64 + F.lane] = c[r][0]; xch[((F.wave >> 1) * 8 + 2 * r + 1) * 64 + F.lane] = c[r][1]; }
-        }
-        __syncthreads();
-        if (kh) continue;
-#pragma unroll
-        for (int r = 0; r < 4; ++r) {
-            const int lr = mq * 64 + r * 16 + fr, m = MP + lr;
-            const float rs = sg_rstd(ssqs, lr, fq);
+    constexpr int NBLK = (NA - 240) / 16, NCG = (NBLK + 3) / 4;
+    static_assert(NCG * 64 <= NA, "the padded weight copy covers the last column group");
+    SG_UNITS(u, 2 * NCG) {
+        const int rh = u & 1, cg = u >> 1;
+        const unsigned t0 = sg_touch(Wt + (size_t)(64 * cg + (F.tid >> 4)) * D + (F.tid & 15) * 64), t1 = sg_touch(Wt + (size_t)(64 * cg + 32 + (F.tid >> 4)) * D + (F.tid & 15) * 64);
+        const bf16* p0[3]; const bf16* p1[3];
+#pragma unroll
+        for (int i = 0; i < 3; ++i) { const int R = SG_ROW(i), ko = SG_KOFF(R);
+            p0[i] = R < 128 ? XB + (size_t)(MP + rh * 128 + R) * D + ko : Wt + (size_t)(64 * cg + (R - 128)) * D + ko; p1[i] = p0[i]; }
+        SgSsq q[2]; float rsv[2] = {0.f, 0.f};
+#pragma unroll
+        for (int r = 0; r < 2; ++r) sg_ssq_ld(q[r], ssqs, rh * 128 + wr4 * 32 + r * 16 + fr, fq);
+        f32x4 c[2][2], cs[2][2];
+#pragma unroll
+        for (int r = 0; r < 2; ++r) { c[r][0] = (f32x4){0.f, 0.f, 0.f, 0.f}; c[r][1] = (f32x4){0.f, 0.f, 0.f, 0.f}; }
+        sgemm<2, 2>(c, cs, F.lds, F.wave, F.lane, p0, p1, D / 64, 1 << 30, [&] { rsv[0] = sg_ssq_rstd(q[0]); rsv[1] = sg_ssq_rstd(q[1]); });
+        SG_SINK1(t0); SG_SINK1(t1);
+#pragma unroll
+        for (int r = 0; r < 2; ++r) {
+            const int lr = rh * 128 + wr4 * 32 + r * 16 + fr, m = MP + lr;
+            const float rs = rsv[r];
 #pragma unroll
             for (int n = 0; n < 2; ++n) {
-                const int n0 = 32 * jp + 16 * n, nq = n0 + 4 * fq;
-                if (n0 >= 16 * NBLK) continue;
-                f32x4 v = (c[r][n] + xch[((F.wave >> 1) * 8 + 2 * r + n) * 64 + F.lane]) * rs;
+                const int nb = 4 * cg + 2 * wc2 + n, n0 = 16 * nb, nq = n0 + 4 * fq;
+                if (nb >= NBLK) continue;
+                f32x4 v = c[r][n] * rs;
                 if (n0 >= 4352) {
                     *(f32x4*)((float*)(ws + WS_GLR) + (size_t)m * 16 + 4 * fq) = v;
                 } else if (n0 >= 4096) {
@@ -1141,68 +1224,61 @@
         }
     }
 }
-__device__ __forceinline__ void sg_gates(const Args& a, Frame& F) {
-    const int fr = F.lane & 15, fq = F.lane >> 4;
+__device__ __forceinline__ void sg_gates(const Args& a, Frame& F, int part) {
+    const int fr = F.lane & 15, fq = F.lane >> 4, wr4 = F.wave >> 1, wc2 = F.wave & 1;
     unsigned char* ws = a.ws;
     const bf16* XB = (const bf16*)(ws + WS_XB); const bf16* Wt = (const bf16*)(ws + WS_WBT); const float* ssqs = (const float*)(ws + WS_SSQAS);
     bf16* R = (bf16*)(ws + WS_T0); bf16* SS = (bf16*)(ws + WS_T7);
     LAS f32x4* xch = (LAS f32x4*)F.lds;
-    const int ks = F.wave * (D / 8);
-    for (int u = F.vcu; u < 4 * (D / 16); u += F.G) {
-        const int mq = u & 3, nb = u >> 2, n0 = 16 * nb;
-        const int grow = 256 * (n0 >> 7) + (n0 & 127);
-        const bf16* bp[2] = {Wt + (size_t)(grow + fr) * D + ks + 8 * fq, Wt + (size_t)(grow + 128 + fr) * D + ks + 8 * fq};
-        f32x4 c[4][2];
-#pragma unroll
-        for (int r = 0; r < 4; ++r) { c[r][0] = (f32x4){0.f, 0.f, 0.f, 0.f}; c[r][1] = (f32x4){0.f, 0.f, 0.f, 0.f}; }
-        sg_kloop2<4, 2>(c, XB + (size_t)(MP + mq * 64 + fr) * D + ks + 8 * fq, 16 * D, bp, D / 8);
+    SG_UNITS(u, 4 * (D / 16)) {
+        const int rq = u & 3, nb = u >> 2, n0 = 16 * nb, grow = 256 * (n0 >> 7) + (n0 & 127);
+        const unsigned t0 = sg_touch(Wt + (size_t)(grow + ((F.tid >> 4) & 15) + (F.tid >> 8) * 128) * D + (F.tid & 15) * 64);
+        const bf16* p0[2]; const bf16* p1[2];
+        { const int Rr = SG_ROW(0), ko = SG_KOFF(Rr); p0[0] = XB + (size_t)(MP + rq * 64 + Rr) * D + ko; p1[0] = p0[0]; }
+        { const int Rr = SG_ROW(1), ko = SG_KOFF(Rr), b = (Rr - 64) & 31; p0[1] = Wt + (size_t)(grow + (b >> 4) * 128 + (b & 15)) * D + ko; p1[1] = p0[1]; }
+        SgSsq q; float rs = 0.f;
+        if (wc2 == 0) sg_ssq_ld(q, ssqs, rq * 64 + wr4 * 16 + fr, fq);
+        f32x4 c[1][1] = {{{0.f, 0.f, 0.f, 0.f}}}, cs[1][1];
+        sgemm<1, 1>(c, cs, F.lds, F.wave, F.lane, p0, p1, D / 64, 1 << 30, [&] { if (wc2 == 0) rs = sg_ssq_rstd(q); });
+        SG_SINK1(t0);
+        if (wc2) xch[wr4 * 64 + F.lane] = c[0][0];
         __syncthreads();
-#pragma unroll
-        for (int r = 0; r < 4; ++r) { xch[(F.wave * 8 + 2 * r) * 64 + F.lane] = c[r][0]; xch[(F.wave * 8 + 2 * r + 1) * 64 + F.lane] = c[r][1]; }
+        if (wc2 == 0) {
+            const f32x4 cg = c[0][0], cs_ = xch[wr4 * 64 + F.lane];
+            const int m = MP + rq * 64 + wr4 * 16 + fr;
+            float rr[4], ss[4];
+#pragma unroll
+            for (int j = 0; j < 4; ++j) { const float eg = fast_exp(-cg[j] * rs), es = fast_exp(-cs_[j] * rs); ss[j] = fast_rcp(1.0f + es); rr[j] = (1.0f + es) * fast_rcp(1.0f + eg); }
+            v2u w; w.x = pk2(rr[0], rr[1]); w.y = pk2(rr[2], rr[3]); *(v2u*)(R + (size_t)m * D + n0 + 4 * fq) = w;
+            w.x = pk2(ss[0], ss[1]); w.y = pk2(ss[2], ss[3]); *(v2u*)(SS + (size_t)m * D + n0 + 4 * fq) = w;
+        }
         __syncthreads();
-        if (F.wave < 4) {
-            f32x4 cg = xch[(2 * F.wave) * 64 + F.lane], cs = xch[(2 * F.wave + 1) * 64 + F.lane];
-#pragma unroll
-            for (int q = 1; q < 8; ++q) { cg += xch[(q * 8 + 2 * F.wave) * 64 + F.lane]; cs += xch[(q * 8 + 2 * F.wave + 1) * 64 + F.lane]; }
-            const int lr = mq * 64 + F.wave * 16 + fr, m = MP + lr;
-            const float rs = sg_rstd(ssqs, lr, fq);
-            float r[4], ss[4];
-#pragma unroll
-            for (int j = 0; j < 4; ++j) { const float eg = fast_exp(-cg[j] * rs), es = fast_exp(-cs[j] * rs); ss[j] = fast_rcp(1.0f + es); r[j] = (1.0f + es) * fast_rcp(1.0f + eg); }
-            v2u w; w.x = pk2(r[0], r[1]); w.y = pk2(r[2], r[3]); *(v2u*)(R + (size_t)m * D + n0 + 4 * fq) = w;
-            w.x = pk2(ss[0], ss[1]); w.y = pk2(ss[2], ss[3]); *(v2u*)(SS + (size_t)m * D + n0 + 4 * fq) = w;
-        }
-    }
-}
-__device__ __forceinline__ void sg_branch(const Args& a, Frame& F) {
-    const int fr = F.lane & 15, fq = F.lane >> 4;
+    }
+}
+__device__ __forceinline__ void sg_branch(const Args& a, Frame& F, int part) {
+    const int fr = F.lane & 15, fq = F.lane >> 4, wr4 = F.wave >> 1, wc2 = F.wave & 1;
     unsigned char* ws = a.ws;
     const bf16* Wt = (const bf16*)(ws + WS_WBRT);
     const bf16* GG = (const bf16*)(ws + WS_T0); const bf16* GS = (const bf16*)(ws + WS_T7); bf16* O = (bf16*)(ws + WS_T8);
-    LAS f32x4* xch = (LAS f32x4*)F.lds;
-    const int half = F.wave >> 2, kq = (F.wave & 3) * (D / 4);
-    const bf16* Asrc = (const bf16*)(ws + (half ? WS_T2 : WS_T1));
-    for (int u = F.vcu; u < 8 * (D / 32); u += F.G) {
-        const int mp = u & 7, np = u >> 3;
-        const bf16* bp[2] = {Wt + (size_t)(32 * np + fr) * (2 * D) + half * D + kq + 8 * fq, Wt + (size_t)(32 * np + 16 + fr) * (2 * D) + half * D + kq + 8 * fq};
-        f32x4 c[2][2] = {{{0.f, 0.f, 0.f, 0.f}, {0.f, 0.f, 0.f, 0.f}}, {{0.f, 0.f, 0.f, 0.f}, {0.f, 0.f, 0.f, 0.f}}};
-        sg_kloop2<2, 2>(c, Asrc + (size_t)(MP + mp * 32 + fr) * D + kq + 8 * fq, 16 * D, bp, D / 4);
-        __syncthreads();
-#pragma unroll
-        for (int r = 0; r < 2; ++r) { xch[(F.wave * 4 + 2 * r) * 64 + F.lane] = c[r][0]; xch[(F.wave * 4 + 2 * r + 1) * 64 + F.lane] = c[r][1]; }
-        __syncthreads();
-        if (F.wave < 4) {
-            f32x4 ca = xch[F.wave * 64 + F.lane], cb = xch[(16 + F.wave) * 64 + F.lane];
-#pragma unroll
-            for (int q = 1; q < 4; ++q) { ca += xch[(q * 4 + F.wave) * 64 + F.lane]; cb += xch[((4 + q) * 4 + F.wave) * 64 + F.lane]; }
-            const int r = F.wave >> 1, m = MP + mp * 32 + r * 16 + fr, n0 = 16 * (2 * np + (F.wave & 1)) + 4 * fq;
-            const v2u g = *(const v2u*)(GG + (size_t)m * D + n0), sv = *(const v2u*)(GS + (size_t)m * D + n0);
-            const float rr[4] = {bflo(g.x), bfhi(g.x), bflo(g.y), bfhi(g.y)}, ss[4] = {bflo(sv.x), bfhi(sv.x), bflo(sv.y), bfhi(sv.y)};
-            v2u w; w.x = pk2((ca[0] * rr[0] + cb[0]) * ss[0], (ca[1] * rr[1] + cb[1]) * ss[1]); w.y = pk2((ca[2] * rr[2] + cb[2]) * ss[2], (ca[3] * rr[3] + cb[3]) * ss[3]);
-            *(v2u*)(O + (size_t)m * D + n0) = w;
-        }
-    }
-}
+    SG_UNITS(u, 4 * (D / 32)) {
+        const int rq = u & 3, cg = u >> 2;
+        const unsigned t0 = sg_touch(Wt + (size_t)(32 * cg + (F.tid & 31)) * (2 * D) + (F.tid >> 5) * 64), t1 = sg_touch(Wt + (size_t)(32 * cg + (F.tid & 31)) * (2 * D) + ((F.tid >> 5) + 16) * 64);
+        const bf16* p0[2]; const bf16* p1[2];
+        { const int R = SG_ROW(0), ko = SG_KOFF(R); p0[0] = (const bf16*)(ws + WS_T1) + (size_t)(MP + rq * 64 + R) * D + ko; p1[0] = (const bf16*)(ws + WS_T2) + (size_t)(MP + rq * 64 + R) * D + ko; }
+        { const int R = SG_ROW(1), ko = SG_KOFF(R); p0[1] = Wt + (size_t)(32 * cg + ((R - 64) & 31)) * (2 * D) + ko; p1[1] = p0[1] + D; }
+        f32x4 c[1][1] = {{{0.f, 0.f, 0.f, 0.f}}}, cs[1][1] = {{{0.f, 0.f, 0.f, 0.f}}};
+        sgemm<1, 1>(c, cs, F.lds, F.wave, F.lane, p0, p1, 2 * D / 64, D / 64, [] {});
+        SG_SINK1(t0); SG_SINK1(t1);
+        const int m = MP + rq * 64 + wr4 * 16 + fr, n0 = 16 * (2 * cg + wc2) + 4 * fq;
+        const f32x4 ca = cs[0][0], cb = c[0][0];
+        const v2u g = *(const v2u*)(GG + (size_t)m * D + n0), sv = *(const v2u*)(GS + (size_t)m * D + n0);
+        const float rr[4] = {bflo(g.x), bfhi(g.x), bflo(g.y), bfhi(g.y)}, ss[4] = {bflo(sv.x), bfhi(sv.x), bflo(sv.y), bfhi(sv.y)};
+        v2u w; w.x = pk2((ca[0] * rr[0] + cb[0]) * ss[0], (ca[1] * rr[1] + cb[1]) * ss[1]); w.y = pk2((ca[2] * rr[2] + cb[2]) * ss[2], (ca[3] * rr[3] + cb[3]) * ss[3]);
+        *(v2u*)(O + (size_t)m * D + n0) = w;
+    }
+}
+#undef SG_ROW
+#undef SG_KOFF
 
 template <int K> __device__ __forceinline__ void run_phase(const Args& args, LAS unsigned char* ldsp) {
     Frame F;
@@ -1217,24 +1293,28 @@
     (void)gw; (void)NGW; (void)XB; (void)ACT; (void)X;
     if constexpr (K == 0) { p0_prologue(args, F); }
     if constexpr (K == 1) {
+        sg_swiglu(args, F, (const bf16*)(ws + WS_W1T), (const float*)(ws + WS_SSQ0S), 0);
         pg8::Gemm g{XB, XB, (const bf16*)(ws + WS_W1T), D, D, D, 1}; pg8::StaticOrder S; S.init(MP / 256, 2 * FF / 256, 1, F.G, (int)blockIdx.x);
         pg8::EpiSwiglu E{ACT, (const float*)(ws + WS_SSQ0)};
-        pg8::gemm_phase<pg8::EpiSwiglu, true>(F.lds, g, S, E);
-        sg_swiglu(args, F, (const bf16*)(ws + WS_W1T), (const float*)(ws + WS_SSQ0S));
+        pg8::gemm_phase<pg8::EpiSwiglu, true, true>(F.lds, g, S, E);
+        sg_swiglu(args, F, (const bf16*)(ws + WS_W1T), (const float*)(ws + WS_SSQ0S), 1);
     }
     if constexpr (K == 2) {
+        sg_resid(args, F, ACT, FF, (const bf16*)(ws + WS_W1OT), FF, nullptr, 0.5f, (float*)(ws + WS_SSQAS), 0);
         pg8::Gemm g{ACT, ACT, (const bf16*)(ws + WS_W1OT), FF, FF, FF, 1}; pg8::StaticOrder S; S.init(MP / 256, D / 256, 1, F.G, (int)blockIdx.x);
         pg8::EpiResid<true> E{nullptr, XB, (float*)(ws + WS_SSQA), 0.5f};
-        pg8::gemm_phase<pg8::EpiResid<true>, true>(F.lds, g, S, E);
-        sg_resid(args, F, ACT, FF, (const bf16*)(ws + WS_W1OT), FF, nullptr, 0.5f, (float*)(ws + WS_SSQAS));
+        pg8::gemm_phase<pg8::EpiResid<true>, true, true>(F.lds, g, S, E);
+        sg_resid(args, F, ACT, FF, (const bf16*)(ws + WS_W1OT), FF, nullptr, 0.5f, (float*)(ws + WS_SSQAS), 1);
     }
     if constexpr (K == 3) {
+        sg_proj(args, F, 0);
         pg8::Gemm g{XB, XB, (const bf16*)(ws + WS_WAT), D, D, D, 1}; pg8::StaticOrder S; S.init(MP / 256, NA / 256, 1, F.G, (int)blockIdx.x);
         pg8::EpiProjA E{(bf16*)(ws + WS_T0), (bf16*)(ws + WS_T1), (bf16*)(ws + WS_T2), (bf16*)(ws + WS_T8), (bf16*)(ws + WS_SKV), (float*)(ws + WS_GLR), args.out, (const float*)(ws + WS_SSQA)};
-        pg8::gemm_phase<pg8::EpiProjA, true>(F.lds, g, S, E);
-        sg_proj(args, F);
+        pg8::gemm_phase<pg8::EpiProjA, true, true>(F.lds, g, S, E);
+        sg_proj(args, F, 1);
     }
     if constexpr (K == 4) {
+        constexpr int NUNIT_GP = NB * 64 * GH;
 #define G1_SEQ(u) ((u) < NB * 64 * GH ? (u) >> 8 : NB + (((u) - NB * 64 * GH) >> 2))
 #define G1_CHK(u) ((u) < NB * 64 * GH ? ((u) >> 2) & 63 : 0)
         const int hh = F.vcu & 3, dcol = F.tid & 127;
@@ -1244,12 +1324,12 @@
         const float bias = args.in[11][hh * 128 + dcol];
         G1Regs RA, RB;
         int u = F.vcu;
-        if (u < NUNIT_G) g1_load(RA, args, G1_SEQ(u), G1_CHK(u), hh, F.tid);
-        while (u < NUNIT_G) {
-            const int u1 = u + F.G; if (u1 < NUNIT_G) g1_load(RB, args, G1_SEQ(u1), G1_CHK(u1), hh, F.tid);
+        if (u < NUNIT_GP) g1_load(RA, args, G1_SEQ(u), G1_CHK(u), hh, F.tid);
+        while (u < NUNIT_GP) {
+            const int u1 = u + F.G; if (u1 < NUNIT_GP) g1_load(RB, args, G1_SEQ(u1), G1_CHK(u1), hh, F.tid);
             g1_compute(RA, w, bias, args, F, G1_SEQ(u), G1_CHK(u), hh);
-            if (u1 >= NUNIT_G) break;
-            const int u2 = u1 + F.G; if (u2 < NUNIT_G) g1_load(RA, args, G1_SEQ(u2), G1_CHK(u2), hh, F.tid);
+            if (u1 >= NUNIT_GP) break;
+            const int u2 = u1 + F.G; if (u2 < NUNIT_GP) g1_load(RA, args, G1_SEQ(u2), G1_CHK(u2), hh, F.tid);
             g1_compute(RB, w, bias, args, F, G1_SEQ(u1), G1_CHK(u1), hh);
             u = u2;
         }
@@ -1259,9 +1339,30 @@
     if constexpr (K == 5) {
         const int nh = F.G >> 1;
         constexpr int NSWA_P = NB * 64 * SKV, NSWA_S = NB * SKV;
+        unsigned* g1cnt = (unsigned*)(ws + WS_CTL) + CW_G1S;
         if ((F.vcu & 1) == 0) {
-            for (int it = F.vcu >> 1; it < NB * GH * 4; it += nh) { g2_item<false>(args, F, it >> 2, it & 3); g2_item<true>(args, F, it >> 2, it & 3); }
+            for (int it = F.vcu >> 1; it < NB * GH * 4; it += nh) {
+                g2_item<false>(args, F, it >> 2, it & 3);
+                if (F.tid == 0) { unsigned spins = 0; while (__hip_atomic_load(g1cnt, __ATOMIC_RELAXED, __HIP_MEMORY_SCOPE_AGENT) < (unsigned)(NB * GH)) { __builtin_amdgcn_s_sleep(4); if (++spins > (1u << 22)) break; }
+                                  __builtin_amdgcn_fence(__ATOMIC_ACQUIRE, "agent"); asm volatile("s_waitcnt vmcnt(0)" ::: "memory"); }
+                __syncthreads();
+                g2_item<true>(args, F, it >> 2, it & 3);
+            }
         } else {
+            for (int v = F.vcu >> 1; v < NB * GH; v += nh) {
+                const int hh = v & 3, dcol = F.tid & 127;
+                float w[16];
+#pragma unroll
+                for (int r = 0; r < 16; ++r) w[r] = args.in[10][r * 512 + hh * 128 + dcol];
+                const float bias = args.in[11][hh * 128 + dcol];
+                G1Regs RA;
+                g1_load(RA, args, NB + (v >> 2), 0, hh, F.tid);
+                g1_compute(RA, w, bias, args, F, NB + (v >> 2), 0, hh);
+                asm volatile("s_waitcnt vmcnt(0)" ::: "memory");
+                __syncthreads();
+                if (F.tid == 0) { __builtin_amdgcn_fence(__ATOMIC_RELEASE, "agent"); asm volatile("s_waitcnt vmcnt(0)" ::: "memory"); __hip_atomic_fetch_add(g1cnt, 1u, __ATOMIC_RELAXED, __HIP_MEMORY_SCOPE_AGENT); }
+            }
+            __syncthreads();
             for (int us = F.vcu >> 1; us < NSWA_S; us += nh) swa_unit(args, F, NB + (us >> 1), 0, us & 1);
         }
     }
@@ -1299,58 +1400,68 @@
     }
     if constexpr (K == 6) {
         bf16* OG = (bf16*)(ws + WS_T1); const bf16* GR = (const bf16*)(ws + WS_T8);
-        for (int m0 = gw; m0 < M; m0 += 4 * NGW) {
+#define G3_LOAD(O0, O1, G0, G1_, m) do { O0 = *(const v4u*)(OG + (size_t)(m) * D + 16 * F.lane); O1 = *(const v4u*)(OG + (size_t)(m) * D + 16 * F.lane + 8); \
+            G0 = *(const v4u*)(GR + (size_t)(m) * D + 16 * F.lane); G1_ = *(const v4u*)(GR + (size_t)(m) * D + 16 * F.lane + 8); } while (0)
+#define G3_DONE(o0, o1, g0, g1, m) do { \
+            float ovf[16] = {bflo(o0.x), bfhi(o0.x), bflo(o0.y), bfhi(o0.y), bflo(o0.z), bfhi(o0.z), bflo(o0.w), bfhi(o0.w), bflo(o1.x), bfhi(o1.x), bflo(o1.y), bfhi(o1.y), bflo(o1.z), bfhi(o1.z), bflo(o1.w), bfhi(o1.w)}; \
+            const float gvf[16] = {bflo(g0.x), bfhi(g0.x), bflo(g0.y), bfhi(g0.y), bflo(g0.z), bfhi(g0.z), bflo(g0.w), bfhi(g0.w), bflo(g1.x), bfhi(g1.x), bflo(g1.y), bfhi(g1.y), bflo(g1.z), bfhi(g1.z), bflo(g1.w), bfhi(g1.w)}; \
+            float ss = 0.f; \
+            _Pragma("unroll") for (int j = 0; j < 16; ++j) ss += ovf[j] * ovf[j]; \
+            ss += __shfl_xor(ss, 1); ss += __shfl_xor(ss, 2); ss += __shfl_xor(ss, 4); ss += __shfl_xor(ss, 8); \
+            const float rs = __builtin_amdgcn_rsqf(ss * (1.0f / GDV) + EPS); \
+            _Pragma("unroll") for (int j = 0; j < 16; ++j) ovf[j] = ovf[j] * rs * gvf[j]; \
+            v4u w0, w1; \
+            w0.x = pk2(ovf[0], ovf[1]); w0.y = pk2(ovf[2], ovf[3]); w0.z = pk2(ovf[4], ovf[5]); w0.w = pk2(ovf[6], ovf[7]); \
+            w1.x = pk2(ovf[8], ovf[9]); w1.y = pk2(ovf[10], ovf[11]); w1.z = pk2(ovf[12], ovf[13]); w1.w = pk2(ovf[14], ovf[15]); \
+            *(v4u*)(OG + (size_t)(m) * D + 16 * F.lane) = w0; *(v4u*)(OG + (size_t)(m) * D + 16 * F.lane + 8) = w1; } while (0)
+        const int ms = MP + gw; const bool hasS = ms < M;
+        v4u so0, so1, sg0, sg1;
+        if (hasS) G3_LOAD(so0, so1, sg0, sg1, ms);
+        for (int m0 = 4 * gw; m0 < MP; m0 += 4 * NGW) {
             v4u ov[4][2], gv4[4][2];
 #pragma unroll
-            for (int r = 0; r < 4; ++r) { const int m = m0 + r * NGW; if (m < M) {
-                ov[r][0] = *(const v4u*)(OG + (size_t)m * D + 16 * F.lane); ov[r][1] = *(const v4u*)(OG + (size_t)m * D + 16 * F.lane + 8);
-                gv4[r][0] = *(const v4u*)(GR + (size_t)m * D + 16 * F.lane); gv4[r][1] = *(const v4u*)(GR + (size_t)m * D + 16 * F.lane + 8); } }
-#pragma unroll
-            for (int r = 0; r < 4; ++r) { const int m = m0 + r * NGW; if (m < M) {
-                const v4u o0 = ov[r][0], o1 = ov[r][1], g0 = gv4[r][0], g1 = gv4[r][1];
-                float ovf[16] = {bflo(o0.x), bfhi(o0.x), bflo(o0.y), bfhi(o0.y), bflo(o0.z), bfhi(o0.z), bflo(o0.w), bfhi(o0.w), bflo(o1.x), bfhi(o1.x), bflo(o1.y), bfhi(o1.y), bflo(o1.z), bfhi(o1.z), bflo(o1.w), bfhi(o1.w)};
-                const float gvf[16] = {bflo(g0.x), bfhi(g0.x), bflo(g0.y), bfhi(g0.y), bflo(g0.z), bfhi(g0.z), bflo(g0.w), bfhi(g0.w), bflo(g1.x), bfhi(g1.x), bflo(g1.y), bfhi(g1.y), bflo(g1.z), bfhi(g1.z), bflo(g1.w), bfhi(g1.w)};
-                float ss = 0.f;
-#pragma unroll
-                for (int j = 0; j < 16; ++j) ss += ovf[j] * ovf[j];
-                ss += __shfl_xor(ss, 1); ss += __shfl_xor(ss, 2); ss += __shfl_xor(ss, 4); ss += __shfl_xor(ss, 8);
-                const float rs = __builtin_amdgcn_rsqf(ss * (1.0f / GDV) + EPS);
-#pragma unroll
-                for (int j = 0; j < 16; ++j) ovf[j] = ovf[j] * rs * gvf[j];
-                v4u w0, w1;
-                w0.x = pk2(ovf[0], ovf[1]); w0.y = pk2(ovf[2], ovf[3]); w0.z = pk2(ovf[4], ovf[5]); w0.w = pk2(ovf[6], ovf[7]);
-                w1.x = pk2(ovf[8], ovf[9]); w1.y = pk2(ovf[10], ovf[11]); w1.z = pk2(ovf[12], ovf[13]); w1.w = pk2(ovf[14], ovf[15]);
-                *(v4u*)(OG + (size_t)m * D + 16 * F.lane) = w0; *(v4u*)(OG + (size_t)m * D + 16 * F.lane + 8) = w1; } }
-        }
+            for (int r = 0; r < 4; ++r) G3_LOAD(ov[r][0], ov[r][1], gv4[r][0], gv4[r][1], m0 + r);
+#pragma unroll
+            for (int r = 0; r < 4; ++r) G3_DONE(ov[r][0], ov[r][1], gv4[r][0], gv4[r][1], m0 + r);
+        }
+        if (hasS) G3_DONE(so0, so1, sg0, sg1, ms);
+        for (int m = ms + NGW; m < M; m += NGW) { v4u a0, a1, b0, b1; G3_LOAD(a0, a1, b0, b1, m); G3_DONE(a0, a1, b0, b1, m); }
+#undef G3_LOAD
+#undef G3_DONE
         __syncthreads();
+        sg_gates(args, F, 0);
         pg8::Gemm g{XB, XB, (const bf16*)(ws + WS_WBT), D, D, D, 1}; pg8::StaticOrder S; S.init(MP / 256, NBP / 256, 1, F.G, (int)blockIdx.x);
         pg8::EpiProjB E{(bf16*)(ws + WS_T0), (bf16*)(ws + WS_T7), (const float*)(ws + WS_SSQA)};
-        pg8::gemm_phase<pg8::EpiProjB, true>(F.lds, g, S, E);
-        sg_gates(args, F);
+        pg8::gemm_phase<pg8::EpiProjB, true, true>(F.lds, g, S, E);
+        sg_gates(args, F, 1);
     }
     if constexpr (K == 7) {
+        sg_branch(args, F, 0);
         pg8::Gemm g{(const bf16*)(ws + WS_T1), (const bf16*)(ws + WS_T2), (const bf16*)(ws + WS_WBRT), D, 2 * D, D, 2}; pg8::StaticOrder S; S.init(MP / 256, D / 256, 2, F.G, (int)blockIdx.x);
         pg8::EpiBranch E{(const bf16*)(ws + WS_T0), (const bf16*)(ws + WS_T7), (bf16*)(ws + WS_T8)};
         pg8::gemm_phase<pg8::EpiBranch, true>(F.lds, g, S, E);
-        sg_branch(args, F);
+        sg_branch(args, F, 1);
     }
     if constexpr (K == 8) {
+        sg_resid(args, F, (const bf16*)(ws + WS_T8), D, (const bf16*)(ws + WS_WOUTT), D, nullptr, 1.0f, (float*)(ws + WS_SSQBS), 0);
         pg8::Gemm g{(const bf16*)(ws + WS_T8), (const bf16*)(ws + WS_T8), (const bf16*)(ws + WS_WOUTT), D, D, D, 1}; pg8::StaticOrder S; S.init(MP / 256, D / 256, 1, F.G, (int)blockIdx.x);
         pg8::EpiResid<true> E{nullptr, XB, (float*)(ws + WS_SSQB), 1.0f};
-        pg8::gemm_phase<pg8::EpiResid<true>, true>(F.lds, g, S, E);
-        sg_resid(args, F, (const bf16*)(ws + WS_T8), D, (const bf16*)(ws + WS_WOUTT), D, nullptr, 1.0f, (float*)(ws + WS_SSQBS));
+        pg8::gemm_phase<pg8::EpiResid<true>, true, true>(F.lds, g, S, E);
+        sg_resid(args, F, (const bf16*)(ws + WS_T8), D, (const bf16*)(ws + WS_WOUTT), D, nullptr, 1.0f, (float*)(ws + WS_SSQBS), 1);
     }
     if constexpr (K == 9) {
+        sg_swiglu(args, F, (const bf16*)(ws + WS_W2T), (const float*)(ws + WS_SSQBS), 0);
         pg8::Gemm g{XB, XB, (const bf16*)(ws + WS_W2T), D, D, D, 1}; pg8::StaticOrder S; S.init(MP / 256, 2 * FF / 256, 1, F.G, (int)blockIdx.x);
         pg8::EpiSwiglu E{ACT, (const float*)(ws + WS_SSQB)};
-        pg8::gemm_phase<pg8::EpiSwiglu, true>(F.lds, g, S, E);
-        sg_swiglu(args, F, (const bf16*)(ws + WS_W2T), (const float*)(ws + WS_SSQBS));
+        pg8::gemm_phase<pg8::EpiSwiglu, true, true>(F.lds, g, S, E);
+        sg_swiglu(args, F, (const bf16*)(ws + WS_W2T), (const float*)(ws + WS_SSQBS), 1);
     }
     if constexpr (K == 10) {
+        sg_resid(args, F, ACT, FF, (const bf16*)(ws + WS_W2OT), FF, nullptr, 0.5f, nullptr, 0);
         pg8::Gemm g{ACT, ACT, (const bf16*)(ws + WS_W2OT), FF, FF, FF, 1}; pg8::StaticOrder S; S.init(MP / 256, D / 256, 1, F.G, (int)blockIdx.x);
         pg8::EpiFinal E{XB, X, args.in[20], (unsigned*)(ws + WS_XSLOT), (unsigned*)(ws + WS_CTL) + CW_PAN, 0.5f};
-        pg8::gemm_phase<pg8::EpiFinal, true>(F.lds, g, S, E);
-        sg_resid(args, F, ACT, FF, (const bf16*)(ws + WS_W2OT), FF, nullptr, 0.5f, nullptr);
+        pg8::gemm_phase<pg8::EpiFinal, true, true>(F.lds, g, S, E);
+        sg_resid(args, F, ACT, FF, (const bf16*)(ws + WS_W2OT), FF, nullptr, 0.5f, nullptr, 1);
     }
     if constexpr (K == 11) {
         const f32x4* gf = (const f32x4*)args.in[20];
```

Result: faster. 1.836 ms (-5.9%).
